# Kernel tuning notes

Hardware: AMD Instinct MI355X
Metric: run time of the kernel (lower is better)

Reference implementation:

```python
"""One inference step (prompt group + sample group, shared weights) of a hybrid decoder layer.

Layer: x -> x + W_out( sig(g_A) * P_A(NSA(h)) + sig(g_B) * P_B(HGRN2(h)) ),  h = RMSNorm(x)
       x -> x + ConvFFN(RMSNorm(x))   (gated MLP with causal depthwise conv, width 3)
Mixer A: native sparse attention (compressed blocks / top-k gathered blocks / sliding window).
Mixer B: HGRN2 gated linear recurrence with state expansion, chunkwise with per-token causality.

Inputs:
  x_prompt (BATCH, SEQ, D_MODEL), x_sample (DEC_BATCH, DEC_SEQ, D_MODEL)
  cache_cmp_kv, cache_slc_kv (DEPTH, N_POOL, PAGE_SIZE, 2, A_KV_GROUPS, A_HEAD_DIM)  paged K/V rows
  page_table (DEC_BATCH, PAST_LEN // PAGE_SIZE) int32
  state_win_kv (DEPTH, DEC_BATCH, min(WINDOW, PAST_LEN), 2, A_KV_GROUPS, A_HEAD_DIM)
  state_hgrn (DEPTH, DEC_BATCH, B_HEADS, B_KEY_DIM, B_VAL_DIM)
  state_ffn_conv (DEPTH, DEC_BATCH, FFN_CONV - 1, D_FF)
  + weights (leading DEPTH axis).
Output tuple:
  y_prompt (BATCH, SEQ, D_MODEL), y_sample (DEC_BATCH, DEC_SEQ, D_MODEL),
  cmp_kv_prompt (DEPTH, BATCH, SEQ, 2, G, HD), cmp_kv_sample (DEPTH, DEC_BATCH, DEC_SEQ, 2, G, HD),
  slc_kv_prompt (DEPTH, BATCH, SEQ, 2, G, HD), slc_kv_sample (DEPTH, DEC_BATCH, DEC_SEQ, 2, G, HD),
  win_kv_prompt (DEPTH, BATCH, min(WINDOW, SEQ), 2, G, HD), win_kv_sample (DEPTH, DEC_BATCH, min(WINDOW, PAST_LEN), 2, G, HD),
  hgrn_prompt (DEPTH, BATCH, B_HEADS, B_KEY_DIM, B_VAL_DIM), hgrn_sample (DEPTH, DEC_BATCH, B_HEADS, B_KEY_DIM, B_VAL_DIM),
  ffn_conv_prompt (DEPTH, BATCH, FFN_CONV - 1, D_FF), ffn_conv_sample (DEPTH, DEC_BATCH, FFN_CONV - 1, D_FF)
"""
import math
import jax, jax.numpy as jnp
from jax import lax
import numpy as np

D_MODEL = 1024
BATCH = 4
SEQ = 4096
DEPTH = 1
DEC_BATCH = 32
DEC_SEQ = 8
PAST_LEN = 16384
PAGE_SIZE = 128

A_HEADS = 8
A_KV_GROUPS = 2
A_HPG = A_HEADS // A_KV_GROUPS
A_HEAD_DIM = 64
A_WIDTH = A_HEADS * A_HEAD_DIM
A_KV_WIDTH = A_KV_GROUPS * A_HEAD_DIM
CMP_BLOCK = 32
CMP_STRIDE = 16
SLC_BLOCK = 64
N_SELECT = 16
WINDOW = 512
Q_BLOCK = 128
ROPE_THETA = 10000.0
FORCE_SCORE = 1e4
NEG_INF = -1e30
B_HEADS = 4
B_KEY_DIM = 128
B_VAL_DIM = 128
B_KWIDTH = B_HEADS * B_KEY_DIM
B_WIDTH = B_HEADS * B_VAL_DIM
HGRN_CHUNK = 64
D_FF = 2816
FFN_CONV = 3
EPS = 1e-6
IN_WIDTHS = (A_WIDTH, 2 * A_KV_WIDTH, 2 * A_KV_WIDTH, 2 * A_KV_WIDTH, 3 * A_HEADS,
             B_KWIDTH, B_KWIDTH, B_WIDTH, B_WIDTH, 2 * D_MODEL)
D_IN = sum(IN_WIDTHS)


def rms_norm(x, g):
    xf = x.astype(jnp.float32)
    y = xf * lax.rsqrt(jnp.mean(xf * xf, axis=-1, keepdims=True) + EPS)
    return (y * g.astype(jnp.float32)).astype(x.dtype)


def rope(x, pos):
    half = x.shape[-1] // 2
    inv = ROPE_THETA ** (-jnp.arange(half, dtype=jnp.float32) / half)
    ang = pos.astype(jnp.float32)[:, None] * inv[None, :]
    cos = jnp.cos(ang)[None, :, None, :]
    sin = jnp.sin(ang)[None, :, None, :]
    xf = x.astype(jnp.float32)
    x1, x2 = xf[..., :half], xf[..., half:]
    return jnp.concatenate([x1 * cos - x2 * sin, x2 * cos + x1 * sin], axis=-1).astype(x.dtype)


def masked_softmax(s, mask):
    s = jnp.where(mask, s.astype(jnp.float32), NEG_INF)
    p = jnp.exp(s - jnp.max(s, axis=-1, keepdims=True)) * mask
    return p / jnp.maximum(jnp.sum(p, axis=-1, keepdims=True), 1e-30)


def pad_time(rows):
    T = rows.shape[1]
    tp = -(-T // SLC_BLOCK) * SLC_BLOCK
    return jnp.pad(rows, ((0, 0), (0, tp - T), (0, 0), (0, 0), (0, 0)))


def mixer_features(h, pos, lb, w_in, q_norm_g, k_norm_g):
    B, T, _ = h.shape
    z = h @ w_in
    offs = np.cumsum(IN_WIDTHS)[:-1].tolist()
    q_a, kv_c, kv_s, kv_w, gate_a, q_b, f_b, i_b, g_b, mg = jnp.split(z, offs, axis=-1)
    q = rope(rms_norm(q_a.reshape(B, T, A_HEADS, A_HEAD_DIM), q_norm_g), pos)

    def kv_rows(kv, i):
        kv = kv.reshape(B, T, 2, A_KV_GROUPS, A_HEAD_DIM)
        k = rope(rms_norm(kv[:, :, 0], k_norm_g[i]), pos)
        return jnp.stack([k, kv[:, :, 1]], axis=2)

    gates = jax.nn.sigmoid(gate_a).reshape(B, T, A_HEADS, 3)
    fz = f_b.astype(jnp.float32)
    lb = lb.astype(jnp.float32)
    logf = jnp.log(lb + (1.0 - lb) * jax.nn.sigmoid(fz)).reshape(B, T, B_HEADS, B_KEY_DIM)
    kb = ((1.0 - lb) * jax.nn.sigmoid(-fz)).reshape(B, T, B_HEADS, B_KEY_DIM)
    qb = jax.nn.silu(q_b.astype(jnp.float32)).reshape(B, T, B_HEADS, B_KEY_DIM)
    vb = i_b.astype(jnp.float32).reshape(B, T, B_HEADS, B_VAL_DIM)
    gb = jax.nn.silu(g_b)
    ma, mb = jnp.split(jax.nn.sigmoid(mg), 2, axis=-1)
    return (q, kv_rows(kv_c, 0), kv_rows(kv_s, 1), kv_rows(kv_w, 2), gates, qb, kb, vb, logf, gb, ma, mb)


def compress(rows, pos_emb, w1, w2):
    B, T = rows.shape[:2]
    R = CMP_BLOCK // CMP_STRIDE
    n_chunk = T // CMP_STRIDE
    n_cmp = n_chunk - R + 1
    ch = rows.reshape(B, n_chunk, CMP_STRIDE, 2, A_KV_GROUPS, A_HEAD_DIM)
    ch = ch.transpose(0, 1, 3, 4, 2, 5).reshape(B, n_chunk, 2, A_KV_GROUPS, CMP_STRIDE * A_HEAD_DIM)
    w1r = w1.reshape(2, R, CMP_STRIDE * A_HEAD_DIM, A_HEAD_DIM)
    pre = jnp.einsum('jf,jfe->je', pos_emb.reshape(2, CMP_BLOCK * A_HEAD_DIM), w1)[None, None, :, None, :]
    for r in range(R):
        pre = pre + jnp.einsum('bcjgf,jfe->bcjge', ch, w1r[:, r])[:, r:r + n_cmp]
    out = jnp.einsum('bcjge,jed->bcjgd', jax.nn.silu(pre), w2)
    c_end = jnp.arange(n_cmp, dtype=jnp.int32) * CMP_STRIDE + (CMP_BLOCK - 1)
    return out[:, :, 0], out[:, :, 1], c_end


def select_blocks(rows):
    B, T = rows.shape[:2]
    blk = rows.reshape(B, T // SLC_BLOCK, SLC_BLOCK, 2, A_KV_GROUPS, A_HEAD_DIM)
    return blk.transpose(0, 4, 1, 2, 3, 5)


def nsa_core(q, q_pos, gates, kc, vc, c_end, kv_blk, kv_win, w_pos):
    B, Tq = q.shape[:2]
    NC = kc.shape[1]
    NS = kv_blk.shape[2]
    qg = q.reshape(B, Tq, A_KV_GROUPS, A_HPG, A_HEAD_DIM) * (A_HEAD_DIM ** -0.5)
    m_c = (c_end[None, :] <= q_pos[:, None])[None, :, None, None, :]
    p_c = masked_softmax(jnp.einsum('btghd,bcgd->btghc', qg, kc), m_c)
    o_c = jnp.einsum('btghc,bcgd->btghd', p_c.astype(vc.dtype), vc)
    c_start = jnp.arange(NC, dtype=jnp.int32) * CMP_STRIDE
    s_start = jnp.arange(NS, dtype=jnp.int32) * SLC_BLOCK
    cover = ((c_start[:, None] < s_start[None, :] + SLC_BLOCK)
             & (c_start[:, None] + CMP_BLOCK > s_start[None, :])).astype(jnp.float32)
    imp = jnp.einsum('btghc,cs->btgs', p_c, cover)
    blk = jnp.arange(NS, dtype=jnp.int32)[None, :]
    cur = (q_pos // SLC_BLOCK)[:, None]
    forced = (blk == 0) | (blk == cur) | (blk == cur - 1)
    valid = s_start[None, :] <= q_pos[:, None]
    score = jnp.where(forced[None, :, None, :], FORCE_SCORE,
                      jnp.where(valid[None, :, None, :], imp, -1.0))
    _, idx = lax.top_k(score, min(N_SELECT, NS))
    n = idx.shape[-1]
    bi = jnp.arange(B)[:, None, None, None]
    gi = jnp.arange(A_KV_GROUPS)[None, None, :, None]
    sel = kv_blk[bi, gi, idx]
    sel = sel.reshape(B, Tq, A_KV_GROUPS, n * SLC_BLOCK, 2, A_HEAD_DIM)
    sel_pos = (idx[..., None] * SLC_BLOCK + jnp.arange(SLC_BLOCK, dtype=jnp.int32)).reshape(B, Tq, A_KV_GROUPS, n * SLC_BLOCK)
    m_s = (sel_pos <= q_pos[None, :, None, None])[:, :, :, None, :]
    p_s = masked_softmax(jnp.einsum('btghd,btgkd->btghk', qg, sel[..., 0, :]), m_s)
    o_s = jnp.einsum('btghk,btgkd->btghd', p_s.astype(sel.dtype), sel[..., 1, :])
    dpos = q_pos[:, None] - w_pos[None, :]
    m_w = ((dpos >= 0) & (dpos < WINDOW) & (w_pos[None, :] >= 0))[None, :, None, None, :]
    p_w = masked_softmax(jnp.einsum('btghd,bkgd->btghk', qg, kv_win[:, :, 0]), m_w)
    o_w = jnp.einsum('btghk,bkgd->btghd', p_w.astype(kv_win.dtype), kv_win[:, :, 1])
    g = gates.reshape(B, Tq, A_KV_GROUPS, A_HPG, 3)
    o = g[..., 0:1] * o_c + g[..., 1:2] * o_s + g[..., 2:3] * o_w
    return o.reshape(B, Tq, A_WIDTH)


def hgrn2_recurrence(q, k, v, logf, s0):
    B, T, H, DK = q.shape
    C = math.gcd(T, HGRN_CHUNK)
    n = T // C

    def to_chunks(a):
        return jnp.swapaxes(a.reshape(B, n, C, *a.shape[2:]), 0, 1)

    tri = jnp.tril(jnp.ones((C, C), dtype=bool))[None, :, :, None, None]

    def step(S, inp):
        qc, kc, vc, lf = inp
        b = jnp.cumsum(lf, axis=1)
        o_inter = jnp.einsum('bthk,bhkv->bthv', qc * jnp.exp(b), S)
        d = b[:, :, None] - b[:, None, :]
        decay = jnp.where(tri, jnp.exp(jnp.where(tri, d, 0.0)), 0.0)
        A = jnp.einsum('bthk,btshk,bshk->btsh', qc, decay, kc)
        o_intra = jnp.einsum('btsh,bshv->bthv', A, vc)
        b_last = b[:, -1]
        S_new = jnp.exp(b_last)[..., None] * S + jnp.einsum('bshk,bshv->bhkv', kc * jnp.exp(b_last[:, None] - b), vc)
        return S_new, o_inter + o_intra

    S, o = lax.scan(step, s0, (to_chunks(q), to_chunks(k), to_chunks(v), to_chunks(logf)))
    return jnp.swapaxes(o, 0, 1).reshape(B, T, H, v.shape[-1]), S


def hgrn_readout(o, gb, g_norm):
    B, T = o.shape[:2]
    return rms_norm(o, g_norm).reshape(B, T, B_WIDTH).astype(gb.dtype) * gb


def merge_and_ffn(x, o_a, o_b, ma, mb, w_branch, w_out, ffn_norm_g, ffn_w_in, ffn_conv_w, ffn_conv_b, ffn_w_out, conv_buf):
    m = ma * (o_a.astype(x.dtype) @ w_branch[:A_WIDTH]) + mb * (o_b @ w_branch[A_WIDTH:])
    x = x + m @ w_out
    h = rms_norm(x, ffn_norm_g)
    a, b = jnp.split(h @ ffn_w_in, 2, axis=-1)
    T = a.shape[1]
    a_ext = jnp.concatenate([conv_buf.astype(a.dtype), a], axis=1)
    a_conv = ffn_conv_b + sum(a_ext[:, j:j + T] * ffn_conv_w[j] for j in range(FFN_CONV))
    y = x + (jax.nn.silu(a_conv) * b) @ ffn_w_out
    return y, a_ext[:, -(FFN_CONV - 1):]


def trunk_layer(xp, xs, cmp_pool, slc_pool, page_table, win_buf, hgrn_state, conv_buf, lb,
                attn_norm_g, w_in, q_norm_g, k_norm_g, cmp_pos_emb, cmp_w1, cmp_w2, hgrn_norm_g,
                w_branch, w_out, ffn_norm_g, ffn_w_in, ffn_conv_w, ffn_conv_b, ffn_w_out):
    B, T = xp.shape[:2]
    DB, TS = xs.shape[:2]
    pos_p = jnp.arange(T, dtype=jnp.int32)
    pos_s = PAST_LEN + jnp.arange(TS, dtype=jnp.int32)
    (q_p, kvc_p, kvs_p, kvw_p, gt_p, qb_p, kb_p, vb_p, lf_p, gb_p, ma_p, mb_p) = mixer_features(
        rms_norm(xp, attn_norm_g), pos_p, lb, w_in, q_norm_g, k_norm_g)
    (q_s, kvc_s, kvs_s, kvw_s, gt_s, qb_s, kb_s, vb_s, lf_s, gb_s, ma_s, mb_s) = mixer_features(
        rms_norm(xs, attn_norm_g), pos_s, lb, w_in, q_norm_g, k_norm_g)

    kc_p, vc_p, cend_p = compress(pad_time(kvc_p), cmp_pos_emb, cmp_w1, cmp_w2)
    blk_p = select_blocks(pad_time(kvs_p))
    kvw_pad = jnp.pad(kvw_p, ((0, 0), (WINDOW, 0), (0, 0), (0, 0), (0, 0)))

    def prompt_block(i):
        s0 = i * Q_BLOCK
        return nsa_core(
            lax.dynamic_slice_in_dim(q_p, s0, Q_BLOCK, axis=1),
            s0 + jnp.arange(Q_BLOCK, dtype=jnp.int32),
            lax.dynamic_slice_in_dim(gt_p, s0, Q_BLOCK, axis=1),
            kc_p, vc_p, cend_p, blk_p,
            lax.dynamic_slice_in_dim(kvw_pad, s0, WINDOW + Q_BLOCK, axis=1),
            s0 - WINDOW + jnp.arange(WINDOW + Q_BLOCK, dtype=jnp.int32))

    oa_p = lax.map(prompt_block, jnp.arange(T // Q_BLOCK, dtype=jnp.int32))
    oa_p = jnp.swapaxes(oa_p, 0, 1).reshape(B, T, A_WIDTH)

    past_c = cmp_pool[page_table].reshape(DB, -1, 2, A_KV_GROUPS, A_HEAD_DIM)
    past_s = slc_pool[page_table].reshape(DB, -1, 2, A_KV_GROUPS, A_HEAD_DIM)
    kc_s, vc_s, cend_s = compress(pad_time(jnp.concatenate([past_c, kvc_s.astype(past_c.dtype)], axis=1)),
                                  cmp_pos_emb, cmp_w1, cmp_w2)
    blk_s = select_blocks(pad_time(jnp.concatenate([past_s, kvs_s.astype(past_s.dtype)], axis=1)))
    wb = win_buf.shape[1]
    win_s = jnp.concatenate([win_buf, kvw_s.astype(win_buf.dtype)], axis=1)
    oa_s = nsa_core(q_s, pos_s, gt_s, kc_s, vc_s, cend_s, blk_s, win_s,
                    PAST_LEN - wb + jnp.arange(wb + TS, dtype=jnp.int32))

    o_p, S_p = hgrn2_recurrence(qb_p, kb_p, vb_p, lf_p, jnp.zeros((B, B_HEADS, B_KEY_DIM, B_VAL_DIM), jnp.float32))
    o_s, S_s = hgrn2_recurrence(qb_s, kb_s, vb_s, lf_s, hgrn_state.astype(jnp.float32))
    ob_p = hgrn_readout(o_p, gb_p, hgrn_norm_g)
    ob_s = hgrn_readout(o_s, gb_s, hgrn_norm_g)

    yp, conv_p = merge_and_ffn(xp, oa_p, ob_p, ma_p, mb_p, w_branch, w_out, ffn_norm_g, ffn_w_in,
                               ffn_conv_w, ffn_conv_b, ffn_w_out, jnp.zeros((B, FFN_CONV - 1, D_FF), xp.dtype))
    ys, conv_s = merge_and_ffn(xs, oa_s, ob_s, ma_s, mb_s, w_branch, w_out, ffn_norm_g, ffn_w_in,
                               ffn_conv_w, ffn_conv_b, ffn_w_out, conv_buf)
    return (yp, ys, kvc_p, kvc_s, kvs_p, kvs_s, kvw_p[:, -min(WINDOW, T):], win_s[:, -wb:],
            S_p, S_s, conv_p, conv_s)


def setup_inputs(seed: int = 0) -> dict:
    key = jax.random.key(seed)
    ks = jax.random.split(key, 24)
    f32 = jnp.float32
    n_pages = PAST_LEN // PAGE_SIZE
    n_pool = (DEC_BATCH * n_pages * 5) // 4
    win_buf = min(WINDOW, PAST_LEN)

    def nrm(k, shape, s):
        return s * jax.random.normal(k, shape, f32)

    page_table = jax.random.permutation(ks[4], n_pool)[:DEC_BATCH * n_pages].reshape(DEC_BATCH, n_pages).astype(jnp.int32)
    return {
        'x_prompt': nrm(ks[0], (BATCH, SEQ, D_MODEL), 1.0),
        'x_sample': nrm(ks[1], (DEC_BATCH, DEC_SEQ, D_MODEL), 1.0),
        'cache_cmp_kv': nrm(ks[2], (DEPTH, n_pool, PAGE_SIZE, 2, A_KV_GROUPS, A_HEAD_DIM), 1.0),
        'cache_slc_kv': nrm(ks[3], (DEPTH, n_pool, PAGE_SIZE, 2, A_KV_GROUPS, A_HEAD_DIM), 1.0),
        'page_table': page_table,
        'state_win_kv': nrm(ks[5], (DEPTH, DEC_BATCH, win_buf, 2, A_KV_GROUPS, A_HEAD_DIM), 1.0),
        'state_hgrn': nrm(ks[6], (DEPTH, DEC_BATCH, B_HEADS, B_KEY_DIM, B_VAL_DIM), 0.5),
        'state_ffn_conv': nrm(ks[7], (DEPTH, DEC_BATCH, FFN_CONV - 1, D_FF), 1.0),
        'attn_norm_g': 1.0 + nrm(ks[8], (DEPTH, D_MODEL), 0.02),
        'w_in': nrm(ks[9], (DEPTH, D_MODEL, D_IN), D_MODEL ** -0.5),
        'q_norm_g': 1.0 + nrm(ks[10], (DEPTH, A_HEAD_DIM), 0.02),
        'k_norm_g': 1.0 + nrm(ks[11], (DEPTH, 3, A_HEAD_DIM), 0.02),
        'cmp_pos_emb': nrm(ks[12], (DEPTH, 2, CMP_BLOCK, A_HEAD_DIM), 0.1),
        'cmp_w1': nrm(ks[13], (DEPTH, 2, CMP_BLOCK * A_HEAD_DIM, A_HEAD_DIM), (CMP_BLOCK * A_HEAD_DIM) ** -0.5),
        'cmp_w2': nrm(ks[14], (DEPTH, 2, A_HEAD_DIM, A_HEAD_DIM), A_HEAD_DIM ** -0.5),
        'hgrn_lb_logits': nrm(ks[15], (DEPTH + 1, B_KWIDTH), 0.5),
        'hgrn_norm_g': 1.0 + nrm(ks[16], (DEPTH, B_VAL_DIM), 0.02),
        'w_branch': nrm(ks[17], (DEPTH, A_WIDTH + B_WIDTH, D_MODEL), A_WIDTH ** -0.5),
        'w_out': nrm(ks[18], (DEPTH, D_MODEL, D_MODEL), D_MODEL ** -0.5),
        'ffn_norm_g': 1.0 + nrm(ks[19], (DEPTH, D_MODEL), 0.02),
        'ffn_w_in': nrm(ks[20], (DEPTH, D_MODEL, 2 * D_FF), D_MODEL ** -0.5),
        'ffn_conv_w': nrm(ks[21], (DEPTH, FFN_CONV, D_FF), FFN_CONV ** -0.5),
        'ffn_conv_b': nrm(ks[22], (DEPTH, D_FF), 0.01),
        'ffn_w_out': nrm(ks[23], (DEPTH, D_FF, D_MODEL), D_FF ** -0.5),
    }


def reference(x_prompt, x_sample, cache_cmp_kv, cache_slc_kv, page_table, state_win_kv, state_hgrn,
              state_ffn_conv, attn_norm_g, w_in, q_norm_g, k_norm_g, cmp_pos_emb, cmp_w1, cmp_w2,
              hgrn_lb_logits, hgrn_norm_g, w_branch, w_out, ffn_norm_g, ffn_w_in, ffn_conv_w,
              ffn_conv_b, ffn_w_out):
    lbs = jnp.cumsum(jax.nn.softmax(hgrn_lb_logits.astype(jnp.float32), axis=0), axis=0)
    yp, ys = x_prompt, x_sample
    cols = [[] for _ in range(10)]
    for l in range(DEPTH):
        yp, ys, *st = trunk_layer(
            yp, ys, cache_cmp_kv[l], cache_slc_kv[l], page_table, state_win_kv[l], state_hgrn[l],
            state_ffn_conv[l], lbs[l], attn_norm_g[l], w_in[l], q_norm_g[l], k_norm_g[l],
            cmp_pos_emb[l], cmp_w1[l], cmp_w2[l], hgrn_norm_g[l], w_branch[l], w_out[l],
            ffn_norm_g[l], ffn_w_in[l], ffn_conv_w[l], ffn_conv_b[l], ffn_w_out[l])
        for c, s in zip(cols, st):
            c.append(s)
    (cmp_kv_prompt, cmp_kv_sample, slc_kv_prompt, slc_kv_sample, win_kv_prompt, win_kv_sample,
     hgrn_prompt, hgrn_sample, ffn_conv_prompt, ffn_conv_sample) = [jnp.stack(c) for c in cols]
    return (yp, ys, cmp_kv_prompt, cmp_kv_sample, slc_kv_prompt, slc_kv_sample, win_kv_prompt,
            win_kv_sample, hgrn_prompt, hgrn_sample, ffn_conv_prompt, ffn_conv_sample)
```

## Files before the change

kernel.hip:

```cpp
#include <hip/hip_runtime.h>
#include <cstdio>
#include <cstdint>
#define MK_ONE_LAUNCH 1
namespace pg8 {
#define PG8_LAS __attribute__((address_space(3)))
typedef unsigned short bf16_t;
typedef short bf16x8 __attribute__((ext_vector_type(8)));
typedef float f32x4 __attribute__((ext_vector_type(4)));
typedef unsigned u32x4 __attribute__((ext_vector_type(4)));
constexpr int BM = 256, BK = 64, HALF = 128, HTB = HALF * BK * 2  , STAGE_BYTES = 8 * HTB, NXCD = 8, WGM = 8;

__host__ __device__ __forceinline__ int lds_byte(int r, int c) { const int st = (r >> 4) * 2 + (c >> 5), rr = r & 15, cc = c & 31, ob = rr * 64 + cc * 2; return st * 1024 + (ob ^ (((ob >> 9) & 1) << 5)); }
__host__ __device__ __forceinline__ void stage_rc(int b, int& R, int& C) { const int st = b / 1024, sb = b % 1024, swz = sb ^ (((sb >> 9) & 1) << 5); R = (st >> 1) * 16 + swz / 64; C = (st & 1) * 32 + (swz % 64) / 2; }
__host__ __device__ __forceinline__ int perm32(int rho) { const int n = rho >> 4, i = rho & 15; return 8 * (i >> 2) + 4 * n + (i & 3); }

struct Unit { int pm, pn; };
struct Gemm { const bf16_t* A; const bf16_t* Bt; int M, N, K; };

struct StaticOrder {
    int nM, nN, nwg, G, c;
    __host__ __device__ void init(int M, int N, int G_, int c_) { nM = M / BM; nN = N / BM; nwg = nM * nN; G = G_; c = c_; }
    __host__ __device__ bool next(int i, Unit& u) const {
        const long L = (long)i * G + c; if (L >= nwg) return false;
        int wgid = (int)L; { const int q = nwg / NXCD, r = nwg % NXCD, xcd = wgid % NXCD, off = wgid / NXCD; wgid = (xcd < r ? xcd * (q + 1) : r * (q + 1) + (xcd - r) * q) + off; }
        const int nig = WGM * nN, gid = wgid / nig, fm = gid * WGM, gsz = (nM - fm) < WGM ? (nM - fm) : WGM;
        u.pm = fm + ((wgid % nig) % gsz); u.pn = (wgid % nig) / gsz; return true;
    }
    __device__ __forceinline__ void a_ready(const Unit&) const {}
    __device__ __forceinline__ void done(const Unit&) const {}
};

__device__ __forceinline__ unsigned cvt_pk_bf16(float lo, float hi) { unsigned r; asm volatile("v_cvt_pk_bf16_f32 %0, %1, %2" : "=v"(r) : "v"(lo), "v"(hi)); return r; }
typedef float f32x2 __attribute__((ext_vector_type(2)));
__device__ __forceinline__ f32x2 gelu_pk(f32x2 v) {
    const f32x2 av = __builtin_elementwise_abs(v), d = av * 0.2316418882f + 1.0f;
    f32x2 t; t.x = __builtin_amdgcn_rcpf(d.x); t.y = __builtin_amdgcn_rcpf(d.y);
    f32x2 q = t * 0.5307027145f + (-0.7265760135f); q = q * t + 0.7107068705f; q = q * t + (-0.142248368f); q = q * t + 0.127414796f; q = q * t;
    const f32x2 s = (v * v) * (-0.72134752044f);
    f32x2 e; e.x = __builtin_amdgcn_exp2f(s.x); e.y = __builtin_amdgcn_exp2f(s.y);
    const f32x2 m = v * (q * e), r = v - m;
    f32x2 o; o.x = v.x < 0.f ? m.x : r.x; o.y = v.y < 0.f ? m.y : r.y; return o;
}

template <int ACT  > struct EpiBf16 {
    static constexpr bool PERM = true, AFTER_DRAIN = false; static_assert(ACT == 0 || ACT == 1, "EpiBf16: ACT is 0 (none) or 1 (gelu_pk)");
    bf16_t* O; int ldc; const float* bias; int split_cols; size_t split_stride; float scale0;
    __device__ __forceinline__ void operator()(const f32x4 (&acc)[2][2][4][2], const Unit& u, int wr, int wc, int fr, int fq) const {
        const int row0 = u.pm * BM + wr * 64 + fr; int colt = u.pn * BM; bf16_t* base = O;
        float sc = 1.f; if (split_cols) { const int t = colt / split_cols; base += (size_t)t * split_stride; colt -= t * split_cols; if (t == 0) sc = scale0; }
        const int col0 = colt + wc * 32 + 8 * fq, bcol0 = u.pn * BM + wc * 32 + 8 * fq;
        f32x4 bv[2][2];
#pragma unroll
        for (int bj = 0; bj < 2; ++bj)
#pragma unroll
            for (int n = 0; n < 2; ++n) bv[bj][n] = bias ? *(const f32x4*)(bias + bcol0 + bj * HALF + 4 * n) : (f32x4){0.f, 0.f, 0.f, 0.f};
#pragma unroll
        for (int ai = 0; ai < 2; ++ai)
#pragma unroll
            for (int m = 0; m < 4; ++m) { bf16_t* rowp = base + (size_t)(row0 + ai * HALF + m * 16) * ldc + col0;
#pragma unroll
                for (int bj = 0; bj < 2; ++bj) { f32x4 v0 = acc[ai][bj][m][0] + bv[bj][0], v1 = acc[ai][bj][m][1] + bv[bj][1];
                    if (ACT == 1) { f32x2 a = gelu_pk((f32x2){v0[0], v0[1]}), b = gelu_pk((f32x2){v0[2], v0[3]}), c = gelu_pk((f32x2){v1[0], v1[1]}), d = gelu_pk((f32x2){v1[2], v1[3]});
                        v0 = (f32x4){a.x, a.y, b.x, b.y}; v1 = (f32x4){c.x, c.y, d.x, d.y}; }
                    v0 = v0 * sc; v1 = v1 * sc; u32x4 w; w.x = cvt_pk_bf16(v0[0], v0[1]); w.y = cvt_pk_bf16(v0[2], v0[3]); w.z = cvt_pk_bf16(v1[0], v1[1]); w.w = cvt_pk_bf16(v1[2], v1[3]);
                    *(u32x4*)(rowp + bj * HALF) = w; } }
    }
};


__device__ __forceinline__ float bf_lo(unsigned w) { return __uint_as_float(w << 16); }
__device__ __forceinline__ float bf_hi(unsigned w) { return __uint_as_float(w & 0xffff0000u); }
__device__ __forceinline__ float sigm(float x) { return __builtin_amdgcn_rcpf(1.f + __expf(-x)); }
typedef unsigned u32x2 __attribute__((ext_vector_type(2)));
template <int MODE> struct EpiBranch {
    static constexpr bool PERM = true, AFTER_DRAIN = false;
    bf16_t* T; bf16_t* Mo; const bf16_t* Z; int zld; int zoff; int ldc;
    __device__ __forceinline__ void operator()(const f32x4 (&acc)[2][2][4][2], const Unit& u, int wr, int wc, int fr, int fq) const {
        const int row0 = u.pm * BM + wr * 64 + fr, col0 = u.pn * BM + wc * 32 + 8 * fq;
#pragma unroll
        for (int am = 0; am < 4; ++am) { const int ai = am >> 1, mb = (am & 1) * 2;
            u32x2 zz[4][2][2], tw[4][2][2];
#pragma unroll
            for (int m = mb; m < mb + 2; ++m) { const size_t row = (size_t)(row0 + ai * HALF + m * 16);
#pragma unroll
                for (int bj = 0; bj < 2; ++bj)
#pragma unroll
                    for (int n = 0; n < 2; ++n) { const int col = col0 + bj * HALF + n * 4; zz[m][bj][n] = *(const u32x2*)(Z + row * zld + zoff + col); if (MODE == 1) tw[m][bj][n] = *(const u32x2*)(T + row * ldc + col); } }
#pragma unroll
            for (int m = mb; m < mb + 2; ++m) { const size_t row = (size_t)(row0 + ai * HALF + m * 16);
#pragma unroll
                for (int bj = 0; bj < 2; ++bj)
#pragma unroll
                    for (int n = 0; n < 2; ++n) { const int col = col0 + bj * HALF + n * 4; const u32x2 z2 = zz[m][bj][n];
                        f32x4 gt; gt[0] = sigm(bf_lo(z2.x)); gt[1] = sigm(bf_hi(z2.x)); gt[2] = sigm(bf_lo(z2.y)); gt[3] = sigm(bf_hi(z2.y));
                        f32x4 v = acc[ai][bj][m][n] * gt;
                        if (MODE == 1) { const u32x2 t2 = tw[m][bj][n]; f32x4 t; t[0] = bf_lo(t2.x); t[1] = bf_hi(t2.x); t[2] = bf_lo(t2.y); t[3] = bf_hi(t2.y); v = v + t; }
                        u32x2 w; w.x = cvt_pk_bf16(v[0], v[1]); w.y = cvt_pk_bf16(v[2], v[3]); *(u32x2*)((MODE == 0 ? T : Mo) + row * ldc + col) = w; } } }
    }
};
struct EpiRes {
    static constexpr bool PERM = false, AFTER_DRAIN = false;
    const float* baseP; const float* baseS; float* out; int ldc; int split;
    __device__ __forceinline__ void operator()(const f32x4 (&acc)[2][2][4][2], const Unit& u, int wr, int wc, int fr, int fq) const {
        const int row0 = u.pm * BM + wr * 64 + fr, col0 = u.pn * BM + wc * 32 + 4 * fq;
#pragma unroll
        for (int am = 0; am < 4; ++am) { const int ai = am >> 1, mb = (am & 1) * 2; f32x4 bv[4][2][2];
#pragma unroll
            for (int m = mb; m < mb + 2; ++m) { const int row = row0 + ai * HALF + m * 16;
                const float* bp = (row < split ? baseP + (size_t)row * ldc : baseS + (size_t)(row - split) * ldc) + col0;
#pragma unroll
                for (int bj = 0; bj < 2; ++bj)
#pragma unroll
                    for (int n = 0; n < 2; ++n) bv[m][bj][n] = *(const f32x4*)(bp + bj * HALF + n * 16); }
#pragma unroll
            for (int m = mb; m < mb + 2; ++m) { const int row = row0 + ai * HALF + m * 16; float* op = out + (size_t)row * ldc + col0;
#pragma unroll
                for (int bj = 0; bj < 2; ++bj)
#pragma unroll
                    for (int n = 0; n < 2; ++n) *(f32x4*)(op + bj * HALF + n * 16) = acc[ai][bj][m][n] + bv[m][bj][n]; } }
    }
};

__device__ __forceinline__ float dpp_shr1(float x) { return __int_as_float(__builtin_amdgcn_update_dpp(0, __float_as_int(x), 0x111, 0xf, 0xf, false)); }
__device__ __forceinline__ float dpp_shr2(float x) { return __int_as_float(__builtin_amdgcn_update_dpp(0, __float_as_int(x), 0x112, 0xf, 0xf, false)); }
__device__ __forceinline__ float dpp_ror1(float x) { return __int_as_float(__builtin_amdgcn_update_dpp(0, __float_as_int(x), 0x121, 0xf, 0xf, false)); }
__device__ __forceinline__ float dpp_ror2(float x) { return __int_as_float(__builtin_amdgcn_update_dpp(0, __float_as_int(x), 0x122, 0xf, 0xf, false)); }
struct EpiResNorm {
    static constexpr bool PERM = true, AFTER_DRAIN = false;
    const float* base; float* out; bf16_t* Hn; const float* gain; float* SSP; int ldc;
    __device__ __forceinline__ void operator()(const f32x4 (&acc)[2][2][4][2], const Unit& u, int wr, int wc, int fr, int fq) const {
        const int row0 = u.pm * BM + wr * 64 + fr, col0 = u.pn * BM + wc * 32 + 8 * fq;
        f32x4 gv[2][2];
#pragma unroll
        for (int bj = 0; bj < 2; ++bj)
#pragma unroll
            for (int n = 0; n < 2; ++n) gv[bj][n] = *(const f32x4*)(gain + col0 + bj * HALF + n * 4);
#pragma unroll
        for (int am = 0; am < 4; ++am) { const int ai = am >> 1, mb = (am & 1) * 2; f32x4 bv[4][2][2];
#pragma unroll
            for (int m = mb; m < mb + 2; ++m) { const size_t o = (size_t)(row0 + ai * HALF + m * 16) * ldc + col0;
#pragma unroll
                for (int bj = 0; bj < 2; ++bj)
#pragma unroll
                    for (int n = 0; n < 2; ++n) bv[m][bj][n] = *(const f32x4*)(base + o + bj * HALF + n * 4); }
#pragma unroll
            for (int m = mb; m < mb + 2; ++m) { const size_t row = (size_t)(row0 + ai * HALF + m * 16); const size_t o = row * ldc + col0; float ss = 0.f;
#pragma unroll
                for (int bj = 0; bj < 2; ++bj)
#pragma unroll
                    for (int n = 0; n < 2; ++n) { const f32x4 x = bv[m][bj][n] + acc[ai][bj][m][n]; *(f32x4*)(out + o + bj * HALF + n * 4) = x;
                        ss += (x[0] * x[0] + x[1] * x[1]) + (x[2] * x[2] + x[3] * x[3]); const f32x4 h = x * gv[bj][n];
                        u32x2 w; w.x = cvt_pk_bf16(h[0], h[1]); w.y = cvt_pk_bf16(h[2], h[3]); *(u32x2*)(Hn + o + bj * HALF + n * 4) = w; }
                ss += __shfl_xor(ss, 16); ss += __shfl_xor(ss, 32);
                if (fq == 0) SSP[row * 16 + u.pn * 4 + wc] = ss; } }
    }
};
struct EpiFfn {
    static constexpr bool PERM = true, AFTER_DRAIN = false;
    bf16_t* G; const PG8_LAS float* rsl; const PG8_LAS int* slots; const PG8_LAS float* cwl; float* RAW; float* HALO; int mp, dff;
    __device__ __forceinline__ void operator()(const f32x4 (&acc)[2][2][4][2], const Unit& u, int wr, int wc, int fr, int fq) const {
        const int ca = u.pn * 128 + wc * 32 + 8 * fq;
        f32x4 cb[2], w0[2], w1[2], w2[2];
        const bool smp = u.pm * BM >= mp;
        const int slot = slots[u.pm], ct = slots[128 + u.pn] * 512 + wc * 32 + 8 * fq;
#pragma unroll
        for (int n = 0; n < 2; ++n) { cb[n] = *(const PG8_LAS f32x4*)(cwl + ct + 4 * n); w0[n] = *(const PG8_LAS f32x4*)(cwl + ct + 128 + 4 * n); w1[n] = *(const PG8_LAS f32x4*)(cwl + ct + 256 + 4 * n); w2[n] = *(const PG8_LAS f32x4*)(cwl + ct + 384 + 4 * n); }
#pragma unroll
        for (int ai = 0; ai < 2; ++ai) { f32x4 ap[2] = {(f32x4){0.f, 0.f, 0.f, 0.f}, (f32x4){0.f, 0.f, 0.f, 0.f}};
#pragma unroll
            for (int m = 0; m < 4; ++m) { const int rl = ai * HALF + wr * 64 + m * 16 + fr, row = u.pm * BM + rl;
                const float rs = rsl[slot * 256 + rl];
                const bool rawrow = smp ? ((fr & 7) < 2) : (m == 0 && fr < 2), halorow = smp ? ((fr & 7) >= 6) : (m == 3 && fr >= 14);
                int ridx, hidx;
                if (!smp) { const int blk = row >> 6; ridx = blk * 2 + fr; hidx = blk * 2 + (fr - 14); } else { const int rr = row - mp; ridx = 512 + (rr >> 3) * 2 + (fr & 7); hidx = 512 + (rr >> 3) * 2 + (fr & 7) - 6; }
#pragma unroll
                for (int n = 0; n < 2; ++n) { const f32x4 a0 = acc[ai][0][m][n] * rs, bb = acc[ai][1][m][n] * rs; f32x4 g;
#pragma unroll
                    for (int j = 0; j < 4; ++j) { const float s1 = dpp_shr1(a0[j]), s2 = dpp_shr2(a0[j]), r1 = dpp_ror1(ap[n][j]), r2 = dpp_ror2(ap[n][j]);
                        const float a1 = fr >= 1 ? s1 : r1, a2 = fr >= 2 ? s2 : r2;
                        const float cv = cb[n][j] + w0[n][j] * a2 + w1[n][j] * a1 + w2[n][j] * a0[j]; g[j] = cv * sigm(cv) * bb[j]; }
                    if (rawrow) { *(f32x4*)(RAW + (size_t)ridx * 2 * dff + ca + 4 * n) = a0; *(f32x4*)(RAW + ((size_t)ridx * 2 + 1) * dff + ca + 4 * n) = bb; }
                    else { u32x2 w; w.x = cvt_pk_bf16(g[0], g[1]); w.y = cvt_pk_bf16(g[2], g[3]); *(u32x2*)(G + (size_t)row * dff + ca + 4 * n) = w; }
                    if (halorow) *(f32x4*)(HALO + (size_t)hidx * dff + ca + 4 * n) = a0;
                    ap[n] = a0; } } }
    }
};

__device__ __forceinline__ bool static_unit(int nM, int nN, int G, int c, int i, int& pm, int& pn) {
    const int nwg = nM * nN; const long L = (long)i * G + c; if (L >= nwg) return false;
    int wgid = (int)L; { const int q = nwg / NXCD, r = nwg % NXCD, xcd = wgid % NXCD, off = wgid / NXCD; wgid = (xcd < r ? xcd * (q + 1) : r * (q + 1) + (xcd - r) * q) + off; }
    const int nig = WGM * nN, gid = wgid / nig, fm = gid * WGM, gsz = (nM - fm) < WGM ? (nM - fm) : WGM;
    pm = fm + ((wgid % nig) % gsz); pn = (wgid % nig) / gsz; return true;
}
template <class Epi, class Sched, bool ALIGN_EPI = false, bool SP2 = false>
__device__ __forceinline__ void gemm_phase(PG8_LAS unsigned char* lds, const Gemm g, const Sched& S, const Epi& E, const int tid_in) {
    const int tid = tid_in, wid = __builtin_amdgcn_readfirstlane(tid >> 6), lane = tid & 63, wr = wid >> 2, wc = wid & 3, fr = lane & 15, fq = lane >> 4;
    const int K = g.K, nt = K / BK;
    unsigned voffA[2], voffB[2];
#pragma unroll
    for (int i = 0; i < 2; ++i) { int R, C; stage_rc(tid * 16 + i * 8192, R, C); const int Rb = Epi::PERM ? ((R & ~31) + perm32(R & 31)) : R;
        voffA[i] = (unsigned)(R * K + C) * 2u; voffB[i] = (unsigned)(Rb * K + C) * 2u; }
    const size_t kstep = (size_t)(BK * 2);
    const size_t hstep = (size_t)HALF * K * 2;
    const size_t tstep = 2 * hstep;
    const unsigned ldsw = (unsigned)wid * 1024u;
    const int aoff = lds_byte(wr * 64 + fr, fq * 8), boff = lds_byte(wc * 32 + fr, fq * 8);
#define PG8_SA(b, h) (((b) * 2 + (h)) * HTB)
#define PG8_SB(b, h) ((4 + (b) * 2 + (h)) * HTB)
#define PG8_STAGE(bufoff, gbase, voff) do { _Pragma("unroll") for (int _i = 0; _i < 2; ++_i) \
        __builtin_amdgcn_global_load_lds((const unsigned*)((const char*)(gbase) + (voff)[_i]), (PG8_LAS unsigned*)(lds + (bufoff) + ldsw + _i * 8192), 16, 0, 0); } while (0)
#define PG8_LDA(dst, b, h) do { _Pragma("unroll") for (int m = 0; m < 4; ++m) _Pragma("unroll") for (int k = 0; k < 2; ++k) dst[m][k] = *(const PG8_LAS bf16x8*)(lds + PG8_SA(b, h) + aoff + m * 2048 + k * 1024); } while (0)
#define PG8_LDB(dst, b, h) do { _Pragma("unroll") for (int n = 0; n < 2; ++n) _Pragma("unroll") for (int k = 0; k < 2; ++k) dst[n][k] = *(const PG8_LAS bf16x8*)(lds + PG8_SB(b, h) + boff + n * 2048 + k * 1024); } while (0)
#define PG8_MMA(ai, bj, At, Bt) do { __builtin_amdgcn_s_setprio(1); _Pragma("unroll") for (int m = 0; m < 4; ++m) _Pragma("unroll") for (int n = 0; n < 2; ++n) _Pragma("unroll") for (int k = 0; k < 2; ++k) \
        acc[ai][bj][m][n] = __builtin_amdgcn_mfma_f32_16x16x32_bf16(Bt[n][k], At[m][k], acc[ai][bj][m][n], 0, 0, 0); __builtin_amdgcn_s_setprio(0); } while (0)
#define PG8_WAIT_V(n) asm volatile("s_waitcnt vmcnt(" #n ")" ::: "memory")
#define PG8_WAIT_L(n) asm volatile("s_waitcnt lgkmcnt(" #n ")" ::: "memory")
#define PG8_BAR __builtin_amdgcn_s_barrier()
#define PG8_SCHED __builtin_amdgcn_sched_barrier(0)
    Unit cur, nxt; int ui = 0;
    if (!S.next(0, cur)) return;
    f32x4 acc[2][2][4][2];
#pragma unroll
    for (int a = 0; a < 2; ++a)
#pragma unroll
        for (int b = 0; b < 2; ++b)
#pragma unroll
            for (int m = 0; m < 4; ++m)
#pragma unroll
                for (int n = 0; n < 2; ++n) acc[a][b][m][n] = (f32x4){0.f, 0.f, 0.f, 0.f};
    bf16x8 At[4][2], B0[2][2], B1[2][2];
    const char* cA = (const char*)g.A + (size_t)cur.pm * tstep; const char* cB = (const char*)g.Bt + (size_t)cur.pn * tstep;
    S.a_ready(cur);
    if constexpr (SP2) {
        PG8_STAGE(PG8_SB(0, 0), cB, voffB); PG8_STAGE(PG8_SB(0, 1), cB + hstep, voffB); PG8_STAGE(PG8_SA(0, 0), cA, voffA); PG8_STAGE(PG8_SA(0, 1), cA + hstep, voffA);
        if (wr == 1) PG8_BAR;
        PG8_WAIT_V(2); PG8_BAR;
        PG8_STAGE(PG8_SB(1, 0), cB + kstep, voffB); PG8_STAGE(PG8_SA(1, 0), cA + kstep, voffA); PG8_STAGE(PG8_SB(1, 1), cB + hstep + kstep, voffB);
        PG8_WAIT_V(6); PG8_BAR;
    } else {
        PG8_STAGE(PG8_SB(0, 0), cB, voffB); PG8_STAGE(PG8_SA(0, 0), cA, voffA); PG8_STAGE(PG8_SB(0, 1), cB + hstep, voffB); PG8_STAGE(PG8_SA(0, 1), cA + hstep, voffA);
        if (wr == 1) PG8_BAR;
        PG8_WAIT_V(4); PG8_BAR;
        PG8_STAGE(PG8_SB(1, 0), cB + kstep, voffB); PG8_STAGE(PG8_SA(1, 0), cA + kstep, voffA); PG8_STAGE(PG8_SB(1, 1), cB + hstep + kstep, voffB);
        PG8_WAIT_V(6); PG8_BAR;
    }
    for (;;) {
        const bool has_next = S.next(ui + 1, nxt);
        const char* nA = has_next ? (const char*)g.A + (size_t)nxt.pm * tstep : cA; const char* nB = has_next ? (const char*)g.Bt + (size_t)nxt.pn * tstep : cB;
        for (int t = 0; t < nt; t += 2) {
            const bool last = (t == nt - 2);
            const char* a1 = cA + (size_t)(t + 1) * kstep;
            const char* a2 = last ? nA : cA + (size_t)(t + 2) * kstep; const char* b2 = last ? nB : cB + (size_t)(t + 2) * kstep;
            const char* a3 = a2 + kstep; const char* b3 = b2 + kstep;
            if (last && has_next) S.a_ready(nxt);
            if constexpr (SP2) {
            PG8_LDB(B0, 0, 0); PG8_LDB(B1, 0, 1); PG8_SCHED; PG8_LDA(At, 0, 0); PG8_STAGE(PG8_SA(1, 1), a1 + hstep, voffA);
            PG8_WAIT_V(8); PG8_WAIT_L(0); PG8_BAR; PG8_MMA(0, 0, At, B0); PG8_MMA(0, 1, At, B1); PG8_BAR; PG8_SCHED;
            PG8_LDA(At, 0, 1); PG8_STAGE(PG8_SB(0, 0), b2, voffB); PG8_STAGE(PG8_SB(0, 1), b2 + hstep, voffB); PG8_STAGE(PG8_SA(0, 0), a2, voffA);
            PG8_WAIT_V(8); PG8_WAIT_L(0); PG8_BAR; PG8_MMA(1, 0, At, B0); PG8_MMA(1, 1, At, B1); PG8_BAR; PG8_SCHED;
            PG8_LDB(B0, 1, 0); PG8_LDB(B1, 1, 1); PG8_SCHED; PG8_LDA(At, 1, 0); PG8_STAGE(PG8_SA(0, 1), a2 + hstep, voffA);
            PG8_WAIT_V(8); PG8_WAIT_L(0); PG8_BAR; PG8_MMA(0, 0, At, B0); PG8_MMA(0, 1, At, B1); PG8_BAR; PG8_SCHED;
            PG8_LDA(At, 1, 1); PG8_STAGE(PG8_SB(1, 0), b3, voffB); PG8_STAGE(PG8_SB(1, 1), b3 + hstep, voffB); PG8_STAGE(PG8_SA(1, 0), a3, voffA);
            PG8_WAIT_V(8); PG8_WAIT_L(0); PG8_BAR; PG8_MMA(1, 0, At, B0); PG8_MMA(1, 1, At, B1); PG8_BAR; PG8_SCHED;
            } else {
            PG8_LDB(B0, 0, 0); PG8_SCHED; PG8_LDA(At, 0, 0); PG8_STAGE(PG8_SA(1, 1), a1 + hstep, voffA);
            PG8_WAIT_L(8); PG8_BAR; PG8_WAIT_L(0); PG8_MMA(0, 0, At, B0); PG8_BAR; PG8_SCHED;
            PG8_LDB(B1, 0, 1); PG8_STAGE(PG8_SB(0, 0), b2, voffB);
            PG8_BAR; PG8_WAIT_L(0); PG8_MMA(0, 1, At, B1); PG8_BAR;
            PG8_LDA(At, 0, 1); PG8_STAGE(PG8_SA(0, 0), a2, voffA);
            PG8_BAR; PG8_WAIT_L(0); PG8_MMA(1, 0, At, B0); PG8_BAR; PG8_SCHED;
            PG8_STAGE(PG8_SB(0, 1), b2 + hstep, voffB);
            PG8_WAIT_V(6); PG8_BAR; PG8_MMA(1, 1, At, B1); PG8_BAR;
            PG8_LDB(B0, 1, 0); PG8_SCHED; PG8_LDA(At, 1, 0); PG8_STAGE(PG8_SA(0, 1), a2 + hstep, voffA);
            PG8_WAIT_L(8); PG8_BAR; PG8_WAIT_L(0); PG8_MMA(0, 0, At, B0); PG8_BAR; PG8_SCHED;
            PG8_LDB(B1, 1, 1); PG8_STAGE(PG8_SB(1, 0), b3, voffB);
            PG8_BAR; PG8_WAIT_L(0); PG8_MMA(0, 1, At, B1); PG8_BAR;
            PG8_LDA(At, 1, 1); PG8_STAGE(PG8_SA(1, 0), a3, voffA);
            PG8_BAR; PG8_WAIT_L(0); PG8_MMA(1, 0, At, B0); PG8_BAR; PG8_SCHED;
            PG8_STAGE(PG8_SB(1, 1), b3 + hstep, voffB);
            PG8_WAIT_V(6); PG8_BAR; PG8_MMA(1, 1, At, B1); PG8_BAR;
            }
        }
        if constexpr (ALIGN_EPI) { if (wr == 0) PG8_BAR; }
        if constexpr (!Epi::AFTER_DRAIN) { E(acc, cur, wr, wc, fr, fq); S.done(cur); }
        if (!has_next) break;
#pragma unroll
        for (int a = 0; a < 2; ++a)
#pragma unroll
            for (int b = 0; b < 2; ++b)
#pragma unroll
                for (int m = 0; m < 4; ++m)
#pragma unroll
                    for (int n = 0; n < 2; ++n) acc[a][b][m][n] = (f32x4){0.f, 0.f, 0.f, 0.f};
        cur = nxt; cA = nA; cB = nB; ++ui;
        if constexpr (ALIGN_EPI) { if (wr == 1) PG8_BAR; }
    }
    PG8_WAIT_V(0);
    if constexpr (!ALIGN_EPI) { if (wr == 0) PG8_BAR; }
    PG8_BAR;
    if constexpr (Epi::AFTER_DRAIN) { E.fused(acc, cur, wr, wc, fr, fq, lds, wid, lane); S.done(cur); }
#undef PG8_SA
#undef PG8_SB
#undef PG8_STAGE
#undef PG8_LDA
#undef PG8_LDB
#undef PG8_MMA
#undef PG8_WAIT_V
#undef PG8_WAIT_L
#undef PG8_BAR
#undef PG8_SCHED
}
}

constexpr int DM = 1024, NBAT = 4, SEQ = 4096, MP = NBAT * SEQ, DECB = 32, TS = 8, MS = DECB * TS, MT = MP + MS;
constexpr int PAST = 16384, PAGE = 128, NPG = PAST / PAGE;
constexpr int DIN = 5400, DINP = 5632, DFF = 2816, DFF2 = 5632;
constexpr int ZQ = 0, ZKC = 512, ZGA = 1280, ZQB = 1304, ZFB = 1816, ZIB = 2328, ZGB = 2840, ZMG = 3352;
constexpr int NCH_P = 256, NCH_S = 1024;
constexpr int CROWS = NBAT * NCH_P + DECB * NCH_S;
constexpr float EPS = 1e-6f;
constexpr size_t O_YP = 0, O_YS = 16777216, O_CKP = 17039360, O_CKS = 21233664, O_SKP = 21299200, O_SKS = 25493504, O_WKP = 25559040, O_WKS = 26083328,
                 O_HP = 30277632, O_HS = 30539776, O_FCP = 32636928, O_FCS = 32659456, O_END = 32839680;
constexpr size_t MiB = 1u << 20;
constexpr size_t WS_CTL = 0, CTL_ZERO_BYTES = 1 * MiB;
constexpr size_t WS_WIN = 2 * MiB, WS_WBA = 14 * MiB, WS_WBB = 15 * MiB, WS_WOUT = 16 * MiB, WS_WFIN = 18 * MiB, WS_WFOUT = 29 * MiB, WS_W1T = 35 * MiB, WS_ROPE = 36 * MiB, WS_LB = 38 * MiB, WS_CBIAS = 38 * MiB + 4096, WS_M0 = 38 * MiB + 8192;
constexpr size_t WS_H = 40 * MiB, WS_Z = 80 * MiB, WS_QR = 260 * MiB, WS_KVC = 280 * MiB, WS_KVS = 290 * MiB, WS_KVW = 300 * MiB, WS_GATES = 310 * MiB, WS_PBUF = 312 * MiB, WS_KC = 380 * MiB, WS_VC = 390 * MiB;
constexpr size_t WS_U = 400 * MiB, WS_SP = 464 * MiB, WS_OI = 496 * MiB, WS_DEC = 528 * MiB, WS_QI = 530 * MiB, WS_OCS = 546 * MiB, WS_IMPS = 547 * MiB, WS_OWS = 548 * MiB, WS_OA = 550 * MiB, WS_OB = 570 * MiB, WS_RAW = 587 * MiB, WS_VTS = 600 * MiB, WS_VTW = 606 * MiB, WS_VCT = 612 * MiB, WS_HALO = 621 * MiB, WS_T1 = 630 * MiB, WS_SSP = 696 * MiB, WS_MB = 700 * MiB, WS_X1 = 740 * MiB, WS_G = 810 * MiB, WS_END = 900 * MiB;
constexpr int CW_TMO = 0, CW_BAR = 4096, CW_XDONE = 16384;
constexpr int RING_OFF = 0, RING_BYTES = 131072;
constexpr int LDSCTL_OFF = RING_BYTES, MISC_OFF = LDSCTL_OFF + 320;
constexpr int LDS_BYTES = 163840;
constexpr int NWAVES = 8;

#define LAS __attribute__((address_space(3)))
typedef unsigned short bf16;
typedef unsigned v4u __attribute__((ext_vector_type(4)));
typedef unsigned v2u __attribute__((ext_vector_type(2)));
// ... 47 lines not shown
__device__ __forceinline__ XcdBarrier xcd_barrier_post(unsigned* bar, volatile LAS unsigned* st) {
    XcdBarrier b; b.bar = bar; b.x = xb_xcc_id(); b.st = st;
    if (threadIdx.x == 0) (void)xb_add(&bar[XB_XCNT(b.x)], 1u);
    return b;
}
__device__ __forceinline__ void xcd_barrier_complete(unsigned* bar, unsigned x, unsigned& nloc, unsigned& nx) {
    const unsigned G = gridDim.x * gridDim.y * gridDim.z;
    unsigned sum, cnt, mine, sp = 0u;
    for (;;) {
        sum = 0u; cnt = 0u; mine = 0u;
#pragma unroll
        for (unsigned j = 0; j < 16; ++j) { const unsigned c = xb_ld(&bar[XB_XCNT(j)]); sum += c; cnt += (c > 0u) ? 1u : 0u; mine = (j == x) ? c : mine; }
        if (sum == G) break;
        __builtin_amdgcn_s_sleep(1);
        if ((++sp & 255u) == 0u) { if (xb_ld(&bar[XB_TMO])) break; if (sp > XB_SPIN_CAP) { atomicAdd(&bar[XB_TMO], 1u); break; } }
    }
    nloc = mine > 0u ? mine : 1u; nx = cnt > 0u ? cnt : 1u;
}

__device__ __forceinline__ void xcd_barrier(const XcdBarrier& b, const int tid_now) {
    asm volatile("s_waitcnt vmcnt(0)" ::: "memory");
    __syncthreads();
    if (tid_now == 0) {
        unsigned* bar = b.bar;
        __builtin_amdgcn_s_waitcnt(0);
        unsigned nloc = b.st[0], nx = b.st[1];
        if (nloc == 0u) { xcd_barrier_complete(bar, b.x, nloc, nx); b.st[0] = nloc; b.st[1] = nx; }
        const unsigned old = xb_add(&bar[XB_XSUB(b.x)], 1u);
        const unsigned gen = old / nloc;
        if (old + 1u == (gen + 1u) * nloc) {
            __builtin_amdgcn_fence(__ATOMIC_RELEASE, "agent");
            asm volatile("s_waitcnt vmcnt(0)" ::: "memory");
            const unsigned og = xb_add(&bar[XB_TOP], 1u);
            const unsigned tg = og / nx;
            if (og + 1u == (tg + 1u) * nx) xb_add(&bar[XB_TOPGEN], 1u);
            else XB_SPIN(xb_ld(&bar[XB_TOPGEN]) == tg, bar);
            __builtin_amdgcn_fence(__ATOMIC_ACQUIRE, "agent");
            xb_add(&bar[XB_XGEN(b.x)], 1u);
            asm volatile("s_waitcnt vmcnt(0)" ::: "memory");
        } else {
            XB_SPIN(xb_ld(&bar[XB_XGEN(b.x)]) == gen, bar);
            __builtin_amdgcn_fence(__ATOMIC_ACQUIRE, "agent");
            asm volatile("s_waitcnt vmcnt(0)" ::: "memory");
        }
    }
    __syncthreads();
}

struct Frame {
    LAS unsigned char* lds;
    int tid, lane, wave, vcu, G;
    const float *xp, *xs, *cache_cmp, *cache_slc, *st_win, *st_hgrn, *st_conv, *attn_g, *w_in, *q_g, *k_g, *pos_emb, *cmp_w1, *cmp_w2, *lb_logits, *hgrn_g, *w_branch, *w_out, *ffn_g, *ffn_w_in, *conv_w, *conv_b, *ffn_w_out;
    const int* ptab;
    float* out;
    bf16 *WIN, *WBA, *WBB, *WOUT, *WFIN, *WFOUT, *W1T, *H, *Z, *QR, *KVC, *KVS, *KVW, *KC, *VC, *VCT, *VTS, *VTW, *SP, *QI, *OA, *OB, *MB, *GB;
    float *ROPE, *LB, *CBIAS, *M0, *RAW, *HALO, *SSP, *OCS, *IMPS, *OWS, *GATES, *PBUF, *U, *OI, *DEC, *T1, *X1;
};

__device__ __forceinline__ int ffn_perm(int n) { return n < DFF ? (n >> 7) * 256 + (n & 127) : ((n - DFF) >> 7) * 256 + 128 + ((n - DFF) & 127); }
__device__ __forceinline__ void transpose_load(float (&tv)[32], const float* W, int ld, int N, int Nvalid, int item, int lane) {
    const int nblk = N / 32, kb = item / nblk, nb = item % nblk, k0 = 64 * kb, nn = 32 * nb + (lane & 31);
#pragma unroll
    for (int i = 0; i < 32; ++i) { const int kk = 2 * i + (lane >> 5); tv[i] = nn < Nvalid ? W[(size_t)(k0 + kk) * ld + nn] : 0.f; }
}
__device__ __forceinline__ void transpose_item(const float* W, int ld, int K, int N, int Nvalid, bf16* WT, int row_off, LAS float* scr, int item, int lane, bool perm = false) {
    const int nblk = N / 32, kb = item / nblk, nb = item % nblk, k0 = 64 * kb, n0 = 32 * nb;
    const int nn = n0 + (lane & 31);
    float tv[32];
#pragma unroll
    for (int i = 0; i < 32; ++i) { const int kk = 2 * i + (lane >> 5); tv[i] = nn < Nvalid ? W[(size_t)(k0 + kk) * ld + nn] : 0.f; }
#pragma unroll
    for (int i = 0; i < 32; ++i) { const int kk = 2 * i + (lane >> 5); scr[kk * 33 + (lane & 31)] = tv[i]; }
    LDS_WAIT();
    const int c = lane & 7;
#pragma unroll
    for (int j = 0; j < 4; ++j) { const int n = (lane >> 3) + 8 * j; const LAS float* s = scr + (8 * c) * 33 + n;
        v4u o; o.x = pk2(s[0 * 33], s[1 * 33]); o.y = pk2(s[2 * 33], s[3 * 33]); o.z = pk2(s[4 * 33], s[5 * 33]); o.w = pk2(s[6 * 33], s[7 * 33]);
        *(v4u*)(WT + (size_t)(row_off + (perm ? ffn_perm(n0 + n) : n0 + n)) * K + k0 + 8 * c) = o; }
    LDS_WAIT();
}
__device__ __forceinline__ void rms_row_bf16(const float* xrow, const float* g, bf16* orow, int lane) {
    const f32x4* xr = (const f32x4*)xrow + lane; const f32x4* gr = (const f32x4*)g + lane;
    f32x4 v[4]; float s = 0.f;
#pragma unroll
    for (int j = 0; j < 4; ++j) { v[j] = xr[64 * j]; s += (v[j].x * v[j].x + v[j].y * v[j].y) + (v[j].z * v[j].z + v[j].w * v[j].w); }
    const float rs = rsqrtf(wave_sum(s) * (1.f / DM) + EPS);
    unsigned long long* o8 = (unsigned long long*)orow + lane;
#pragma unroll
    for (int j = 0; j < 4; ++j) { const f32x4 gg = gr[64 * j]; o8[64 * j] = (unsigned long long)pk2(v[j].x * rs * gg.x, v[j].y * rs * gg.y) | ((unsigned long long)pk2(v[j].z * rs * gg.z, v[j].w * rs * gg.w) << 32); }
}
__device__ __forceinline__ void p0_prologue(const Frame& F) {
    LAS float* scr = (LAS float*)(F.lds + RING_OFF + F.wave * 16384);
    const int gw = F.vcu * NWAVES + F.wave, NGW = F.G * NWAVES, lane = F.lane;
    constexpr int I_IN = 16 * (DINP / 32), I_BR = 8 * 32, I_OUT = 16 * 32, I_FIN = 16 * (DFF2 / 32), I_FOUT = (DFF / 64) * 32, I_W1 = 16 * 2;
    constexpr int NITEMS = I_IN + 2 * I_BR + I_OUT + I_FIN + I_FOUT + 4 * I_W1;
    for (int it = gw; it < NITEMS; it += NGW) {
        int r = it;
        if (r < I_IN) { transpose_item(F.w_in, DIN, DM, DINP, DIN, F.WIN, 0, scr, r, lane); continue; } r -= I_IN;
        if (r < I_BR) { transpose_item(F.w_branch, DM, 512, DM, DM, F.WBA, 0, scr, r, lane); continue; } r -= I_BR;
        if (r < I_BR) { transpose_item(F.w_branch + (size_t)512 * DM, DM, 512, DM, DM, F.WBB, 0, scr, r, lane); continue; } r -= I_BR;
        if (r < I_OUT) { transpose_item(F.w_out, DM, DM, DM, DM, F.WOUT, 0, scr, r, lane); continue; } r -= I_OUT;
        if (r < I_FIN) { transpose_item(F.ffn_w_in, DFF2, DM, DFF2, DFF2, F.WFIN, 0, scr, r, lane, true); continue; } r -= I_FIN;
        if (r < I_FOUT) { transpose_item(F.ffn_w_out, DM, DFF, DM, DM, F.WFOUT, 0, scr, r, lane); continue; } r -= I_FOUT;
        { const int jr = r / I_W1, rr = r % I_W1;
          transpose_item(F.cmp_w1 + (size_t)jr * 1024 * 64, 64, 1024, 64, 64, F.W1T, jr * 64, scr, rr, lane); }
    }
    for (int m = gw; m < MT; m += 2 * NGW) {
        const int m2 = m + NGW; const bool has2 = m2 < MT;
        const f32x4* x0 = (const f32x4*)(m < MP ? F.xp + (size_t)m * DM : F.xs + (size_t)(m - MP) * DM) + lane;
        const f32x4* x1 = (const f32x4*)(!has2 ? (const float*)x0 - lane * 4 : (m2 < MP ? F.xp + (size_t)m2 * DM : F.xs + (size_t)(m2 - MP) * DM)) + lane;
        const f32x4* gr = (const f32x4*)F.attn_g + lane;
        f32x4 v0[4], v1[4]; float s0 = 0.f, s1 = 0.f;
#pragma unroll
        for (int j = 0; j < 4; ++j) { v0[j] = x0[64 * j]; v1[j] = x1[64 * j]; }
#pragma unroll
        for (int j = 0; j < 4; ++j) { s0 += (v0[j].x * v0[j].x + v0[j].y * v0[j].y) + (v0[j].z * v0[j].z + v0[j].w * v0[j].w); s1 += (v1[j].x * v1[j].x + v1[j].y * v1[j].y) + (v1[j].z * v1[j].z + v1[j].w * v1[j].w); }
        const float r0 = rsqrtf(wave_sum(s0) * (1.f / DM) + EPS), r1 = rsqrtf(wave_sum(s1) * (1.f / DM) + EPS);
        unsigned long long* o0 = (unsigned long long*)(F.H + (size_t)m * DM) + lane; unsigned long long* o1 = (unsigned long long*)(F.H + (size_t)(has2 ? m2 : m) * DM) + lane;
#pragma unroll
        for (int j = 0; j < 4; ++j) { const f32x4 gg = gr[64 * j];
            o0[64 * j] = (unsigned long long)pk2(v0[j].x * r0 * gg.x, v0[j].y * r0 * gg.y) | ((unsigned long long)pk2(v0[j].z * r0 * gg.z, v0[j].w * r0 * gg.w) << 32);
            if (has2) o1[64 * j] = (unsigned long long)pk2(v1[j].x * r1 * gg.x, v1[j].y * r1 * gg.y) | ((unsigned long long)pk2(v1[j].z * r1 * gg.z, v1[j].w * r1 * gg.w) << 32); }
    }
    const int gt = (F.vcu * NWAVES * 64) + F.tid, NGT = F.G * NWAVES * 64;
    for (int e = gt; e < (SEQ + TS) * 32; e += NGT) {
        const int p = e >> 5, i = e & 31; const double pos = (double)(p < SEQ ? p : PAST + (p - SEQ));
        const double inv = exp(-(double)i * (9.210340371976184 / 32.0));
        double a = pos * inv; const double k = rint(a * 0.15915494309189535); a = fma(-k, 6.283185307179586, a); a = fma(-k, 2.4492935982947064e-16, a);
        const float af = (float)a; F.ROPE[2 * e] = cosf(af); F.ROPE[2 * e + 1] = sinf(af);
    }
    for (int e = gt; e < 512; e += NGT) { const float l0 = F.lb_logits[e], l1 = F.lb_logits[512 + e]; F.LB[e] = 1.f / (1.f + expf(l1 - l0)); }
    for (int o = gw; o < 128; o += NGW) { const int j = o >> 6, e = o & 63; float s = 0.f;
        float pe[32], ww[32];
#pragma unroll
        for (int i = 0; i < 32; ++i) { const int f = lane + 64 * i; pe[i] = F.pos_emb[j * 2048 + f]; ww[i] = F.cmp_w1[((size_t)j * 2048 + f) * 64 + e]; }
#pragma unroll
        for (int i = 0; i < 32; ++i) s += pe[i] * ww[i];
        s = wave_sum(s); if (lane == 0) F.CBIAS[o] = s; }
    if (gw == 0) { float mq = fabsf(F.q_g[lane]), mk = fmaxf(fmaxf(fabsf(F.k_g[lane]), fabsf(F.k_g[64 + lane])), fabsf(F.k_g[128 + lane])); mq = wave_max(mq); mk = wave_max(mk);
        if (lane == 0) F.M0[0] = fminf(QSCALE * 64.f * mq * mk, 60.f); }
    for (int e0 = gt; e0 < DECB * 504 * 64; e0 += 8 * NGT) {
        f32x4 cv[8];
#pragma unroll
        for (int i = 0; i < 8; ++i) { const int e = e0 + i * NGT; if (e < DECB * 504 * 64) { const int b = e / (504 * 64), w = e % (504 * 64); cv[i] = ((const f32x4*)F.st_win)[(size_t)b * 512 * 64 + 8 * 64 + w]; } }
#pragma unroll
        for (int i = 0; i < 8; ++i) { const int e = e0 + i * NGT; if (e < DECB * 504 * 64) { const int b = e / (504 * 64), w = e % (504 * 64); ((f32x4*)(F.out + O_WKS))[(size_t)b * 512 * 64 + w] = cv[i]; } }
    }
}

template <int NR> __device__ __forceinline__ void p2_block(const Frame& F, const int rfirst, const int lane, const float qg, const float kg0, const float kg1, const float kg2) {
    {
        const bool smp = rfirst >= MP;
        float vt[4][NR];
        bf16 zv[2][21];
#define P2_LOAD(i_) do { const bf16* z__ = F.Z + (size_t)(rfirst + (i_)) * DINP; _Pragma("unroll") for (int q__ = 0; q__ < 20; ++q__) zv[(i_) & 1][q__] = z__[q__ * 64 + lane]; zv[(i_) & 1][20] = z__[ZGA + (lane < 24 ? lane : 0)]; } while (0)
        P2_LOAD(0);
#pragma unroll
        for (int i = 0; i < NR; ++i) {
            if (i + 1 < NR) P2_LOAD(i + 1);
            const int r = rfirst + i, rr = r - MP;
            const bf16* zrow = zv[i & 1];
            const int p = smp ? SEQ + (rr % TS) : (r % SEQ);
            const f32x2 cs = ((const f32x2*)F.ROPE)[p * 32 + (lane & 31)];
            const float c = cs.x, s = cs.y;
#pragma unroll
            for (int hd = 0; hd < 8; ++hd) {
                const float x = bf2f(zrow[hd]); const float ss = wave_sum(x * x);
                const float y = x * rsqrtf(ss * (1.f / 64.f) + EPS) * qg; const float pr = __shfl_xor(y, 32);
                const float o = lane < 32 ? y * c - pr * s : y * c + pr * s;
                F.QR[(size_t)r * 512 + hd * 64 + lane] = (bf16)f2bf(o * QSCALE);
            }
#pragma unroll
            for (int br = 0; br < 3; ++br) {
                const float kg = br == 0 ? kg0 : (br == 1 ? kg1 : kg2);
                bf16* kvb = (br == 0 ? F.KVC : (br == 1 ? F.KVS : F.KVW)) + (size_t)r * 256;
                float* od;
                if (!smp) { const int b = r / SEQ, t = r % SEQ;
                    if (br == 0) od = F.out + O_CKP + (size_t)r * 256; else if (br == 1) od = F.out + O_SKP + (size_t)r * 256;
                    else od = t >= SEQ - 512 ? F.out + O_WKP + ((size_t)b * 512 + (t - (SEQ - 512))) * 256 : nullptr;
                } else { const int b = rr / TS, t = rr % TS;
                    if (br == 0) od = F.out + O_CKS + (size_t)rr * 256; else if (br == 1) od = F.out + O_SKS + (size_t)rr * 256;
                    else od = F.out + O_WKS + ((size_t)b * 512 + 504 + t) * 256;
                }
#pragma unroll
                for (int part = 0; part < 4; ++part) {
                    const float x = bf2f(zrow[8 + br * 4 + part]); float o = x;
                    if (part < 2) { const float ss = wave_sum(x * x); const float y = x * rsqrtf(ss * (1.f / 64.f) + EPS) * kg; const float pr = __shfl_xor(y, 32);
                        o = lane < 32 ? y * c - pr * s : y * c + pr * s; }
                    kvb[part * 64 + lane] = (bf16)f2bf(o);
                    if (od) od[part * 64 + lane] = o;
                    if (part >= 2 && br >= 1) vt[(br - 1) * 2 + (part - 2)][i % NR] = o;
                }
            }
            if (lane < 24) F.GATES[(size_t)r * 24 + lane] = sigm(bf2f(zrow[20]));
        }
#undef P2_LOAD
        if (NR == 8) { const int r0 = rfirst, b = r0 / SEQ, t0 = r0 % SEQ;
#pragma unroll
            for (int q = 0; q < 4; ++q) { v4u w; w.x = pkbf(vt[q][0], vt[q][1]); w.y = pkbf(vt[q][2 % NR], vt[q][3 % NR]); w.z = pkbf(vt[q][4 % NR], vt[q][5 % NR]); w.w = pkbf(vt[q][6 % NR], vt[q][7 % NR]);
                *(v4u*)((q < 2 ? F.VTS : F.VTW) + ((size_t)(b * 2 + (q & 1)) * 64 + lane) * SEQ + t0) = w; } }
    }
}
__device__ __forceinline__ void p2_features(const Frame& F) {
    const int gw = F.vcu * NWAVES + F.wave, NGW = F.G * NWAVES, lane = F.lane;
    const float qg = F.q_g[lane]; const float kg0 = F.k_g[lane], kg1 = F.k_g[64 + lane], kg2 = F.k_g[128 + lane];
    for (int rb = gw; rb < MP / 8; rb += NGW) p2_block<8>(F, rb * 8, lane, qg, kg0, kg1, kg2);
    for (int r = MP + gw; r < MT; r += NGW) p2_block<1>(F, r, lane, qg, kg0, kg1, kg2);
}

__device__ __forceinline__ void cmp_gemm_task(const Frame& F, int task, int lane) {
    const int nt = task & 7, t8 = task >> 3, seq = t8 >> 6, jg = (t8 >> 4) & 3, tile = t8 & 15;
    const int j = jg >> 1, c0 = tile * 16, Q = lane >> 4, fr = lane & 15;
    f32x4 acc[2] = {(f32x4){0.f, 0.f, 0.f, 0.f}, (f32x4){0.f, 0.f, 0.f, 0.f}};
    const bf16* ab = F.KVC + ((size_t)seq * SEQ + 16 * (c0 + fr)) * 256 + jg * 64 + 8 * Q;
    const bf16* wb = F.W1T + (size_t)(j * 128 + nt * 16 + fr) * 1024 + 8 * Q;
#pragma unroll 16
    for (int ks = 0; ks < 32; ++ks) {
        const bf16x8 B = *(const bf16x8*)(wb + ks * 32), A = *(const bf16x8*)(ab + (ks >> 1) * 256 + (ks & 1) * 32);
        acc[ks & 1] = __builtin_amdgcn_mfma_f32_16x16x32_bf16(A, B, acc[ks & 1], 0, 0, 0);
    }
    const f32x4 r = acc[0] + acc[1];
    float* pb = F.PBUF + ((size_t)jg * CROWS + crow_base(seq) + c0) * 128;
#pragma unroll
    for (int rg = 0; rg < 4; ++rg) pb[(size_t)(4 * Q + rg) * 128 + nt * 16 + fr] = r[rg];
}
__device__ __forceinline__ void cmp_tail_run(const Frame& F, int run, int lane) {
    int seq, jg, c0, nblk;
    if (run < 128) { seq = run >> 5; jg = (run >> 3) & 3; c0 = (run & 7) * 32; nblk = 255; } else { const int u = run - 128; seq = NBAT + (u >> 7); jg = (u >> 5) & 3; c0 = (u & 31) * 32; nblk = 1023; }
    const int j = jg >> 1, g = jg & 1;
    float w2r[64];
#pragma unroll
    for (int e = 0; e < 64; ++e) w2r[e] = F.cmp_w2[(size_t)j * 4096 + e * 64 + lane];
    const float cb = F.CBIAS[j * 64 + lane];
    const float* pb = F.PBUF + ((size_t)jg * CROWS + crow_base(seq)) * 128;
    bf16* dst = (j == 0 ? F.KC : F.VC) + ((size_t)g * CROWS + crow_base(seq)) * 64;
    bf16* dstT = F.VCT + ((size_t)g * 64 + lane) * CROWS + crow_base(seq);
    float pa[2][4], pc[2][4];
#define CT_LOAD(s_, cc_) do { _Pragma("unroll") for (int u = 0; u < 4; ++u) { const int c__ = (cc_) + u; pa[s_][u] = pb[(size_t)c__ * 128 + lane]; pc[s_][u] = pb[(size_t)(c__ + 1 < NCH_S ? c__ + 1 : c__) * 128 + 64 + lane]; } } while (0)
#define CT_STEP(s_, cc_) do { float o4[4]; _Pragma("unroll") for (int u = 0; u < 4; ++u) { const int c = (cc_) + u; const float sv = silu(cb + pa[s_][u] + pc[s_][u]); float o = 0.f; \
        _Pragma("unroll") for (int e = 0; e < 64; ++e) o += __int_as_float(__builtin_amdgcn_readlane(__float_as_int(sv), e)) * w2r[e]; \
        o = c < nblk ? o : 0.f; o4[u] = o; dst[(size_t)c * 64 + lane] = (bf16)f2bf(o); } \
        if (j == 1) { v2u w__; w__.x = pkbf(o4[0], o4[1]); w__.y = pkbf(o4[2], o4[3]); *(v2u*)(dstT + (cc_)) = w__; } } while (0)
    CT_LOAD(0, c0);
#pragma unroll 1
    for (int cc = c0; cc < c0 + 32; cc += 8) {
        CT_LOAD(1, cc + 4);
        CT_STEP(0, cc);
        if (cc + 8 < c0 + 32) CT_LOAD(0, cc + 8);
        CT_STEP(1, cc + 4);
    }
#undef CT_LOAD
#undef CT_STEP
}

__device__ __forceinline__ void cmp_tail_flat(const Frame& F, int w, int lane) {
    const int jg = w >> 9, wl = w & 511, j = jg >> 1, g = jg & 1;
    const int start = wl < 256 ? 68 * wl : 17408 + 64 * (wl - 256), nrows = wl < 256 ? 68 : 64;
    float w2r[64];
#pragma unroll
    for (int e = 0; e < 64; ++e) w2r[e] = F.cmp_w2[(size_t)j * 4096 + e * 64 + lane];
    const float cb = F.CBIAS[j * 64 + lane];
    const float* pb = F.PBUF + (size_t)jg * CROWS * 128;
    bf16* dst = (j == 0 ? F.KC : F.VC) + (size_t)g * CROWS * 64;
    bf16* dstT = F.VCT + ((size_t)g * 64 + lane) * CROWS;
    float pa[2][4], pc[2][4];
#define CT_LOAD(s_, cc_) do { _Pragma("unroll") for (int u = 0; u < 4; ++u) { const int c__ = (cc_) + u; pa[s_][u] = pb[(size_t)c__ * 128 + lane]; pc[s_][u] = pb[(size_t)(c__ + 1 < CROWS ? c__ + 1 : c__) * 128 + 64 + lane]; } } while (0)
#define CT_STEP(s_, cc_) do { float o4[4]; _Pragma("unroll") for (int u = 0; u < 4; ++u) { const int cr = (cc_) + u; const float sv = silu(cb + pa[s_][u] + pc[s_][u]); float o = 0.f; \
        _Pragma("unroll") for (int e = 0; e < 64; ++e) o += __int_as_float(__builtin_amdgcn_readlane(__float_as_int(sv), e)) * w2r[e]; \
        const bool keep = cr < NBAT * NCH_P ? ((cr & (NCH_P - 1)) < NCH_P - 1) : (((cr - NBAT * NCH_P) & (NCH_S - 1)) < NCH_S - 1);     \
        o = keep ? o : 0.f; o4[u] = o; dst[(size_t)cr * 64 + lane] = (bf16)f2bf(o); } \
        if (j == 1) { v2u w__; w__.x = pkbf(o4[0], o4[1]); w__.y = pkbf(o4[2], o4[3]); *(v2u*)(dstT + (cc_)) = w__; } } while (0)
    CT_LOAD(0, start);
#pragma unroll 1
    for (int cc = start; cc < start + nrows; cc += 8) {
        const bool two = cc + 4 < start + nrows;
        if (two) CT_LOAD(1, cc + 4);
        CT_STEP(0, cc);
        if (cc + 8 < start + nrows) CT_LOAD(0, cc + 8);
        if (two) CT_STEP(1, cc + 4);
    }
#undef CT_LOAD
#undef CT_STEP
}

__device__ __forceinline__ void cmp_tail_mfma(const Frame& F, int w, int lane) {
    const int jg = w >> 9, wl = w & 511, j = jg >> 1, g = jg & 1, fr = lane & 15, Q = lane >> 4;
    bf16x8 Bw[4][2];
#pragma unroll
    for (int nt = 0; nt < 4; ++nt)
#pragma unroll
        for (int ks = 0; ks < 2; ++ks) { float t[8];
#pragma unroll
            for (int i = 0; i < 8; ++i) t[i] = F.cmp_w2[(size_t)j * 4096 + (32 * ks + 8 * Q + i) * 64 + 16 * nt + fr];
            v4u u; u.x = pkbf(t[0], t[1]); u.y = pkbf(t[2], t[3]); u.z = pkbf(t[4], t[5]); u.w = pkbf(t[6], t[7]); Bw[nt][ks] = __builtin_bit_cast(bf16x8, u); }
    f32x4 cbv[4];
#pragma unroll
    for (int q = 0; q < 4; ++q) cbv[q] = *(const f32x4*)(F.CBIAS + j * 64 + 32 * (q >> 1) + 8 * Q + 4 * (q & 1));
    const float* pb = F.PBUF + (size_t)jg * CROWS * 128;
    bf16* dst = (j == 0 ? F.KC : F.VC) + (size_t)g * CROWS * 64;
    bf16* dstT = F.VCT + (size_t)g * 64 * CROWS;
    const bool five = wl < 64;
    f32x4 la[2][4], lc[2][4];
#define CM_TILE(i_) ((i_) < 4 ? 4 * wl + (i_) : 2048 + wl)
#define CM_LOAD(s_, tile_) do { const int r__ = (tile_) * 16 + fr, r1__ = r__ + 1 < CROWS ? r__ + 1 : r__; const float* pa__ = pb + (size_t)r__ * 128 + 8 * Q; const float* pc__ = pb + (size_t)r1__ * 128 + 64 + 8 * Q; \
        _Pragma("unroll") for (int q = 0; q < 4; ++q) { la[s_][q] = *(const f32x4*)(pa__ + 32 * (q >> 1) + 4 * (q & 1)); lc[s_][q] = *(const f32x4*)(pc__ + 32 * (q >> 1) + 4 * (q & 1)); } } while (0)
#define CM_STEP(s_, tile_) do { bf16x8 Af[2]; \
        _Pragma("unroll") for (int ks = 0; ks < 2; ++ks) { float sv[8]; \
            _Pragma("unroll") for (int i = 0; i < 8; ++i) { const int q = 2 * ks + (i >> 2); sv[i] = silu(cbv[q][i & 3] + la[s_][q][i & 3] + lc[s_][q][i & 3]); } \
            v4u u; u.x = pkbf(sv[0], sv[1]); u.y = pkbf(sv[2], sv[3]); u.z = pkbf(sv[4], sv[5]); u.w = pkbf(sv[6], sv[7]); Af[ks] = __builtin_bit_cast(bf16x8, u); } \
        const int cr0 = (tile_) * 16 + 4 * Q; bool keep[4]; \
        _Pragma("unroll") for (int rg = 0; rg < 4; ++rg) { const int cr = cr0 + rg; keep[rg] = cr < NBAT * NCH_P ? ((cr & (NCH_P - 1)) < NCH_P - 1) : (((cr - NBAT * NCH_P) & (NCH_S - 1)) < NCH_S - 1); }     \
        _Pragma("unroll") for (int nt = 0; nt < 4; ++nt) { f32x4 acc = (f32x4){0.f, 0.f, 0.f, 0.f}; \
            acc = __builtin_amdgcn_mfma_f32_16x16x32_bf16(Af[0], Bw[nt][0], acc, 0, 0, 0); acc = __builtin_amdgcn_mfma_f32_16x16x32_bf16(Af[1], Bw[nt][1], acc, 0, 0, 0); \
            _Pragma("unroll") for (int rg = 0; rg < 4; ++rg) { acc[rg] = keep[rg] ? acc[rg] : 0.f; dst[(size_t)(cr0 + rg) * 64 + 16 * nt + fr] = (bf16)f2bf(acc[rg]); } \
            if (j == 1) { v2u w__; w__.x = pkbf(acc[0], acc[1]); w__.y = pkbf(acc[2], acc[3]); *(v2u*)(dstT + (size_t)(16 * nt + fr) * CROWS + cr0) = w__; } } } while (0)
    CM_LOAD(0, CM_TILE(0));
    CM_LOAD(1, CM_TILE(1)); CM_STEP(0, CM_TILE(0));
    CM_LOAD(0, CM_TILE(2)); CM_STEP(1, CM_TILE(1));
    CM_LOAD(1, CM_TILE(3)); CM_STEP(0, CM_TILE(2));
    if (five) CM_LOAD(0, CM_TILE(4));
    CM_STEP(1, CM_TILE(3));
    if (five) CM_STEP(0, CM_TILE(4));
#undef CM_TILE
#undef CM_LOAD
#undef CM_STEP
}

constexpr int HG_QT = 0, HG_KT = 17408, HG_KHT = 34816, HG_VT = 53248, HG_AB = 71680, HG_TOT = 80896;
constexpr int HP = 136, HPT = 72;
__device__ __forceinline__ void hgrn_a_task(const Frame& F, int task) {
    const int tid = F.tid, lane = F.lane, wave = F.wave;
    const int h = task & 3, bn = task >> 2, r0 = bn * 64;
    LAS bf16* QT = (LAS bf16*)(F.lds + HG_QT); LAS bf16* KT = (LAS bf16*)(F.lds + HG_KT); LAS bf16* KHT = (LAS bf16*)(F.lds + HG_KHT);
    LAS bf16* VT = (LAS bf16*)(F.lds + HG_VT); LAS bf16* AB = (LAS bf16*)(F.lds + HG_AB); LAS float* TOT = (LAS float*)(F.lds + HG_TOT);
    const int k = tid & 127, tq = tid >> 7;
    const float lbk = F.LB[h * 128 + k];
    float lf[16], kb[16], qs[16];
    float run = 0.f;
#pragma unroll
    for (int i = 0; i < 16; ++i) { const int t = tq * 16 + i; const bf16* z = F.Z + (size_t)(r0 + t) * DINP + h * 128 + k;
        const float fz = bf2f(z[ZFB]); const float sg = sigm(fz); const float f = lbk + (1.f - lbk) * sg;
        run += __logf(f); lf[i] = run; kb[i] = (1.f - lbk) * (1.f - sg); qs[i] = silu(bf2f(z[ZQB]));
        VT[k * HPT + t] = z[ZIB]; }
    TOT[tq * 128 + k] = run;
    __syncthreads();
    const float t0 = TOT[k], t1 = TOT[128 + k], t2 = TOT[256 + k], t3 = TOT[384 + k];
    const float off = tq == 0 ? 0.f : (tq == 1 ? t0 : (tq == 2 ? t0 + t1 : t0 + t1 + t2));
    const float bref = t0 + t1, blast = (t0 + t1) + (t2 + t3);
#pragma unroll
    for (int i = 0; i < 16; ++i) { const int t = tq * 16 + i; const float b = off + lf[i];
        QT[t * HP + k] = (bf16)f2bf(qs[i] * __expf(b - bref));
        KT[t * HP + k] = (bf16)f2bf(kb[i] * __expf(bref - b));
        KHT[k * HPT + t] = (bf16)f2bf(kb[i] * __expf(blast - b));
        F.QI[(size_t)(r0 + t) * 512 + h * 128 + k] = (bf16)f2bf(qs[i] * __expf(b)); }
    if (tq == 0) F.DEC[(size_t)task * 128 + k] = __expf(blast);
    __syncthreads();
    const int fr = lane & 15, Q = lane >> 4;
    { const int mt = wave >> 1;
#pragma unroll
      for (int q = 0; q < 2; ++q) { const int nt = 2 * (wave & 1) + q; f32x4 acc = (f32x4){0.f, 0.f, 0.f, 0.f};
        if (nt <= mt) {
#pragma unroll
            for (int ks = 0; ks < 4; ++ks) { const bf16x8 a = *(const LAS bf16x8*)(QT + (16 * mt + fr) * HP + 32 * ks + 8 * Q); const bf16x8 b = *(const LAS bf16x8*)(KT + (16 * nt + fr) * HP + 32 * ks + 8 * Q);
                acc = __builtin_amdgcn_mfma_f32_16x16x32_bf16(a, b, acc, 0, 0, 0); } }
#pragma unroll
        for (int rg = 0; rg < 4; ++rg) { const int t = 16 * mt + 4 * Q + rg, s = 16 * nt + fr; AB[t * HPT + s] = (bf16)f2bf(s <= t ? acc[rg] : 0.f); } } }
    __syncthreads();
    { const int mt = wave >> 1;
#pragma unroll
      for (int q = 0; q < 4; ++q) { const int nt = 4 * (wave & 1) + q; f32x4 acc = (f32x4){0.f, 0.f, 0.f, 0.f};
#pragma unroll
        for (int ks = 0; ks < 2; ++ks) { const bf16x8 a = *(const LAS bf16x8*)(AB + (16 * mt + fr) * HPT + 32 * ks + 8 * Q); const bf16x8 b = *(const LAS bf16x8*)(VT + (16 * nt + fr) * HPT + 32 * ks + 8 * Q);
            acc = __builtin_amdgcn_mfma_f32_16x16x32_bf16(a, b, acc, 0, 0, 0); }
#pragma unroll
        for (int rg = 0; rg < 4; ++rg) ((bf16*)F.OI)[(size_t)(r0 + 16 * mt + 4 * Q + rg) * 512 + h * 128 + 16 * nt + fr] = (bf16)f2bf(acc[rg]); } }
    { const int mt = wave;
#pragma unroll
      for (int nt = 0; nt < 8; ++nt) { f32x4 acc = (f32x4){0.f, 0.f, 0.f, 0.f};
#pragma unroll
        for (int ks = 0; ks < 2; ++ks) { const bf16x8 a = *(const LAS bf16x8*)(KHT + (16 * mt + fr) * HPT + 32 * ks + 8 * Q); const bf16x8 b = *(const LAS bf16x8*)(VT + (16 * nt + fr) * HPT + 32 * ks + 8 * Q);
            acc = __builtin_amdgcn_mfma_f32_16x16x32_bf16(a, b, acc, 0, 0, 0); }
#pragma unroll
        for (int rg = 0; rg < 4; ++rg) ((bf16*)F.U)[((size_t)task * 128 + 16 * mt + 4 * Q + rg) * 128 + 16 * nt + fr] = (bf16)f2bf(acc[rg]); } }
    __syncthreads();
}
__device__ __forceinline__ void hgrn_scan(const Frame& F) {
    const int gt = F.vcu * NWAVES * 64 + F.tid, NGT = F.G * NWAVES * 64;
    for (int it = gt; it < 16 * 8192; it += NGT) {
        const int bh = it >> 13, e = it & 8191, k = e >> 6, v = (e & 63) * 2, b = bh >> 2, h = bh & 3;
        float s0 = 0.f, s1 = 0.f;
        float d[2][8]; unsigned uw[2][8];
#define HS_LOAD(s_, n0_) do { _Pragma("unroll") for (int j = 0; j < 8; ++j) { const int task = (b * 64 + (n0_) + j) * 4 + h; d[s_][j] = F.DEC[(size_t)task * 128 + k]; uw[s_][j] = *(const unsigned*)((const bf16*)F.U + ((size_t)task * 128 + k) * 128 + v); } } while (0)
#define HS_STEP(s_, n0_) do { _Pragma("unroll") for (int j = 0; j < 8; ++j) { const int task = (b * 64 + (n0_) + j) * 4 + h; *(unsigned*)(F.SP + ((size_t)task * 128 + k) * 128 + v) = pkbf(s0, s1); \
        s0 = d[s_][j] * s0 + bflo(uw[s_][j]); s1 = d[s_][j] * s1 + bfhi(uw[s_][j]); } } while (0)
        HS_LOAD(0, 0);
#pragma unroll 1
        for (int n0 = 0; n0 < 64; n0 += 16) { HS_LOAD(1, n0 + 8); HS_STEP(0, n0); if (n0 + 16 < 64) HS_LOAD(0, n0 + 16); HS_STEP(1, n0 + 8); }
#undef HS_LOAD
#undef HS_STEP
        *(f32x2*)(F.out + O_HP + ((size_t)bh * 128 + k) * 128 + v) = (f32x2){s0, s1};
    }
}
constexpr int HC_ST = 0, HC_OL = 34816, OLP = 132;
__device__ __forceinline__ void hgrn_c_task(const Frame& F, int task) {
    const int tid = F.tid, lane = F.lane, wave = F.wave;
    const int h = task & 3, bn = task >> 2, r0 = bn * 64;
    LAS bf16* ST = (LAS bf16*)(F.lds + HC_ST); LAS float* OL = (LAS float*)(F.lds + HC_OL);
    { unsigned w[16];
#pragma unroll
      for (int i = 0; i < 16; ++i) { const int e = tid + 512 * i, k = e >> 6, v = (e & 63) * 2; w[i] = *(const unsigned*)(F.SP + ((size_t)task * 128 + k) * 128 + v); }
#pragma unroll
      for (int i = 0; i < 16; ++i) { const int e = tid + 512 * i, k = e >> 6, v = (e & 63) * 2; ST[v * HP + k] = (bf16)(w[i] & 0xffffu); ST[(v + 1) * HP + k] = (bf16)(w[i] >> 16); } }
    __syncthreads();
    const int fr = lane & 15, Q = lane >> 4, mt = wave >> 1;
#pragma unroll
    for (int q = 0; q < 4; ++q) { const int nt = 4 * (wave & 1) + q; f32x4 acc = (f32x4){0.f, 0.f, 0.f, 0.f};
#pragma unroll
        for (int ks = 0; ks < 4; ++ks) { const bf16x8 a = *(const bf16x8*)(F.QI + (size_t)(r0 + 16 * mt + fr) * 512 + h * 128 + 32 * ks + 8 * Q); const bf16x8 b = *(const LAS bf16x8*)(ST + (16 * nt + fr) * HP + 32 * ks + 8 * Q);
            acc = __builtin_amdgcn_mfma_f32_16x16x32_bf16(a, b, acc, 0, 0, 0); }
#pragma unroll
        for (int rg = 0; rg < 4; ++rg) { const int t = 16 * mt + 4 * Q + rg, v = 16 * nt + fr; OL[t * OLP + v] = acc[rg] + bf2f(((const bf16*)F.OI)[(size_t)(r0 + t) * 512 + h * 128 + v]); } }
    __syncthreads();
    { bf16 gz[8][2]; const float g0 = F.hgrn_g[lane], g1 = F.hgrn_g[64 + lane];
#pragma unroll
      for (int i = 0; i < 8; ++i) { const bf16* z = F.Z + (size_t)(r0 + wave * 8 + i) * DINP + ZGB + h * 128; gz[i][0] = z[lane]; gz[i][1] = z[64 + lane]; }
#pragma unroll
      for (int i = 0; i < 8; ++i) { const int t = wave * 8 + i; const float x0 = OL[t * OLP + lane], x1 = OL[t * OLP + 64 + lane];
        const float rs = rsqrtf(wave_sum(x0 * x0 + x1 * x1) * (1.f / 128.f) + EPS);
        bf16* ob = F.OB + (size_t)(r0 + t) * 512 + h * 128;
        ob[lane] = (bf16)f2bf(x0 * rs * g0 * silu(bf2f(gz[i][0])));
        ob[64 + lane] = (bf16)f2bf(x1 * rs * g1 * silu(bf2f(gz[i][1]))); } }
    __syncthreads();
}
__device__ __forceinline__ void hgrn_sample_task(const Frame& F, int task) {
    const int tid = F.tid, b = task >> 2, h = task & 3, v = tid & 127, kq = tid >> 7;
    LAS float* fL = (LAS float*)F.lds; LAS float* kL = fL + 128; LAS float* qL = fL + 256; LAS float* vL = fL + 384; LAS float* red = fL + 512;
    float S[32];
    const float* s0 = F.st_hgrn + ((size_t)(b * 4 + h) * 128 + kq * 32) * 128 + v;
#pragma unroll
    for (int i = 0; i < 32; ++i) S[i] = s0[(size_t)i * 128];
    bf16 zf[TS], zq[TS], zi[TS];
    if (tid < 128) {
#pragma unroll
        for (int t = 0; t < TS; ++t) { const bf16* z = F.Z + (size_t)(MP + b * TS + t) * DINP + h * 128; zf[t] = z[ZFB + tid]; zq[t] = z[ZQB + tid]; zi[t] = z[ZIB + tid]; } }
    const float lbk = F.LB[h * 128 + (tid & 127)];
#pragma unroll
    for (int t = 0; t < TS; ++t) {
        const int r = MP + b * TS + t; const bf16* z = F.Z + (size_t)r * DINP + h * 128;
        if (tid < 128) { const float fz = bf2f(zf[t]);
            fL[tid] = lbk + (1.f - lbk) * sigm(fz); kL[tid] = (1.f - lbk) * sigm(-fz); qL[tid] = silu(bf2f(zq[t])); vL[tid] = bf2f(zi[t]); }
        __syncthreads();
        const float vv = vL[v]; float part = 0.f;
#pragma unroll
        for (int i = 0; i < 32; ++i) { const int kk = kq * 32 + i; S[i] = fL[kk] * S[i] + kL[kk] * vv; part += qL[kk] * S[i]; }
        red[kq * 128 + v] = part;
        __syncthreads();
        if (tid < 64) { const float o0 = (red[tid] + red[128 + tid]) + (red[256 + tid] + red[384 + tid]); const float o1 = (red[64 + tid] + red[192 + tid]) + (red[320 + tid] + red[448 + tid]);
            const float rs = rsqrtf(wave_sum(o0 * o0 + o1 * o1) * (1.f / 128.f) + EPS);
            bf16* ob = F.OB + (size_t)r * 512 + h * 128;
            ob[tid] = (bf16)f2bf(o0 * rs * F.hgrn_g[tid] * silu(bf2f(z[ZGB + tid])));
            ob[64 + tid] = (bf16)f2bf(o1 * rs * F.hgrn_g[64 + tid] * silu(bf2f(z[ZGB + 64 + tid]))); }
        __syncthreads();
    }
    float* so = F.out + O_HS + ((size_t)(b * 4 + h) * 128 + kq * 32) * 128 + v;
#pragma unroll
    for (int i = 0; i < 32; ++i) so[(size_t)i * 128] = S[i];
}

__device__ __forceinline__ void p10_fix(const Frame& F) {
    const int gt = F.vcu * NWAVES * 64 + F.tid, NGT = F.G * NWAVES * 64;
    constexpr int CG4 = DFF / 4;
    const f32x4 z4 = (f32x4){0.f, 0.f, 0.f, 0.f};
    for (int it = gt; it < 576 * CG4; it += NGT) {
        const int idx = it / CG4, c = (it % CG4) * 4;
        const f32x4 a0 = *(const f32x4*)(F.RAW + (size_t)idx * 2 * DFF + c), bb = *(const f32x4*)(F.RAW + ((size_t)idx * 2 + 1) * DFF + c);
        f32x4 a1, a2; int r;
        if (idx < 512) { const int k = idx >> 1, i = idx & 1; r = 64 * k + i; const bool first = (k & 63) == 0;
            const f32x4 h0 = first ? z4 : *(const f32x4*)(F.HALO + (size_t)(2 * (k - 1)) * DFF + c), h1 = first ? z4 : *(const f32x4*)(F.HALO + (size_t)(2 * (k - 1) + 1) * DFF + c);
            if (i == 0) { a1 = h1; a2 = h0; } else { a1 = *(const f32x4*)(F.RAW + (size_t)(idx - 1) * 2 * DFF + c); a2 = h1; } }
        else { const int s = (idx - 512) >> 1, i = idx & 1; r = MP + TS * s + i;
            const f32x4 c0 = *(const f32x4*)(F.st_conv + ((size_t)s * 2) * DFF + c), c1 = *(const f32x4*)(F.st_conv + ((size_t)s * 2 + 1) * DFF + c);
            if (i == 0) { a1 = c1; a2 = c0; } else { a1 = *(const f32x4*)(F.RAW + (size_t)(idx - 1) * 2 * DFF + c); a2 = c1; } }
        const f32x4 cb = *(const f32x4*)(F.conv_b + c), w0 = *(const f32x4*)(F.conv_w + c), w1 = *(const f32x4*)(F.conv_w + DFF + c), w2 = *(const f32x4*)(F.conv_w + 2 * DFF + c);
        f32x4 g;
#pragma unroll
        for (int j = 0; j < 4; ++j) { const float cv = cb[j] + w0[j] * a2[j] + w1[j] * a1[j] + w2[j] * a0[j]; g[j] = silu(cv) * bb[j]; }
        v2u w; w.x = pkbf(g[0], g[1]); w.y = pkbf(g[2], g[3]); *(v2u*)(F.GB + (size_t)r * DFF + c) = w;
    }
    for (int it = gt; it < (NBAT * 2 + DECB * 2) * CG4; it += NGT) { const int q = it / CG4, c = (it % CG4) * 4;
        if (q < NBAT * 2) { const int bq = q >> 1, i = q & 1; *(f32x4*)(F.out + O_FCP + (size_t)q * DFF + c) = *(const f32x4*)(F.HALO + (size_t)(2 * (64 * bq + 63) + i) * DFF + c); }
        else { const int q2 = q - NBAT * 2; *(f32x4*)(F.out + O_FCS + (size_t)q2 * DFF + c) = *(const f32x4*)(F.HALO + (size_t)(512 + q2) * DFF + c); } }
}

__device__ __forceinline__ int cg2_addr(int row, int c) { return row * 2048 + ((c ^ (row & 15)) << 4); }
__device__ __forceinline__ void cmp_gemm_wg2(const Frame& F, int task, const int tid, const int lane, const int wave) {
    const int b = task >> 4, j = (task >> 3) & 1, eighth = task & 7, Q = lane >> 4, fr = lane & 15;
    LAS unsigned char* As = F.lds;
    bf16x8 Bf[32];
    { const bf16* wp = F.W1T + (size_t)(j * 128 + 16 * wave + fr) * 1024 + 8 * Q;
#pragma unroll
      for (int ks = 0; ks < 32; ++ks) Bf[ks] = *(const bf16x8*)(wp + 32 * ks); }
    const int p32 = tid & 31, rin = tid >> 5, gst = p32 >> 4;
    const unsigned loff = (unsigned)(j * 128 + 4 * p32 + rin * 256) * 4u;
    const char* cbase = (const char*)F.cache_cmp;
    const int ptv = F.ptab[b * NPG + eighth * 16 + (lane & 15)];
    const int wofs = rin * 8 + ((p32 & 15) >> 1), wsub = (p32 & 1) * 8;
    f32x4 st[2][8];
#define CG2_LOAD(g_, q_) do { const int pg = __builtin_amdgcn_readlane(ptv, (g_)); const char* ub__ = cbase + (size_t)pg * (PAGE * 1024); \
        _Pragma("unroll") for (int i = 0; i < 8; ++i) st[q_][i] = *(const f32x4*)(ub__ + i * 16384 + loff); } while (0)
#define CG2_WRITE(buf_, q_) do { _Pragma("unroll") for (int i = 0; i < 8; ++i) { v2u w; w.x = pkbf(st[q_][i].x, st[q_][i].y); w.y = pkbf(st[q_][i].z, st[q_][i].w); \
        *(LAS v2u*)(As + (buf_) * 32768 + cg2_addr(gst * 8 + i, wofs) + wsub) = w; } } while (0)
    CG2_LOAD(0, 0); CG2_LOAD(1, 1); CG2_WRITE(0, 0);
    asm volatile("s_waitcnt lgkmcnt(0)" ::: "memory"); __builtin_amdgcn_s_barrier(); asm volatile("" ::: "memory");
    CG2_LOAD(2, 0);
    float* pb = F.PBUF + ((size_t)(j * 2 + (Q >> 1)) * CROWS + crow_base(NBAT + b) + eighth * 128 + 4 * (Q & 1)) * 128 + 16 * wave + fr;
#define CG2_BODY(g, q_) do { \
        f32x4 acc = (f32x4){0.f, 0.f, 0.f, 0.f}; \
        const LAS unsigned char* ab = As + (q_) * 32768 + fr * 2048 + ((Q ^ (fr & 3)) << 4); \
        f32x4 acc1 = (f32x4){0.f, 0.f, 0.f, 0.f}; \
        _Pragma("unroll") \
        for (int ks = 0; ks < 32; ks += 2) { const bf16x8 A0 = *(const LAS bf16x8*)(ab + (((4 * ks) ^ (fr & 12)) << 4)), A1 = *(const LAS bf16x8*)(ab + (((4 * (ks + 1)) ^ (fr & 12)) << 4)); \
            acc = __builtin_amdgcn_mfma_f32_16x16x32_bf16(A0, Bf[ks], acc, 0, 0, 0); acc1 = __builtin_amdgcn_mfma_f32_16x16x32_bf16(A1, Bf[ks + 1], acc1, 0, 0, 0); } \
        acc = acc + acc1; \
        _Pragma("unroll") \
        for (int rg = 0; rg < 4; ++rg) pb[(size_t)((g) * 8 + rg) * 128] = acc[rg]; \
        if ((g) + 1 < 16) CG2_WRITE(1 - (q_), 1 - (q_)); \
        asm volatile("s_waitcnt lgkmcnt(0)" ::: "memory"); __builtin_amdgcn_s_barrier(); asm volatile("" ::: "memory"); \
        if ((g) + 3 < 16) CG2_LOAD((g) + 3, 1 - (q_)); } while (0)
#pragma unroll 1
    for (int g = 0; g < 16; g += 2) { CG2_BODY(g, 0); CG2_BODY(g + 1, 1); }
#undef CG2_BODY
#undef CG2_LOAD
#undef CG2_WRITE
}

constexpr float NEG_BIG = -1e30f, M_INIT = -1e20f;
__device__ __forceinline__ float qmax4(float v) { const auto a = __builtin_amdgcn_permlane16_swap(__float_as_uint(v), __float_as_uint(v), false, false); v = fmaxf(__uint_as_float(a[0]), __uint_as_float(a[1]));
    const auto b = __builtin_amdgcn_permlane32_swap(__float_as_uint(v), __float_as_uint(v), false, false); return fmaxf(__uint_as_float(b[0]), __uint_as_float(b[1])); }
__device__ __forceinline__ float qsum4(float v) { const auto a = __builtin_amdgcn_permlane16_swap(__float_as_uint(v), __float_as_uint(v), false, false); v = __uint_as_float(a[0]) + __uint_as_float(a[1]);
    const auto b = __builtin_amdgcn_permlane32_swap(__float_as_uint(v), __float_as_uint(v), false, false); return __uint_as_float(b[0]) + __uint_as_float(b[1]); }

__device__ __forceinline__ void nsa_batch(const char* kbase, const char* vbase, int stride, int koff, int voff, int f32src, int kidx, bool valid, const float (&q)[4], bool do_pv,
                                          float (&m)[4], float (&l)[4], float (&acc)[4], f32x4& pv, LAS f32x4* wl_p, LAS int* wl_idx, int lane) {
    float vv[64];
    if (do_pv) {
        if (!f32src) { const bf16* vb = (const bf16*)vbase + voff + lane;
#pragma unroll
            for (int jj = 0; jj < 64; ++jj) vv[jj] = bf2f(vb[(size_t)__builtin_amdgcn_readlane(kidx, jj) * stride]); }
        else { const float* vb = (const float*)vbase + voff + lane;
#pragma unroll
            for (int jj = 0; jj < 64; ++jj) vv[jj] = vb[(size_t)__builtin_amdgcn_readlane(kidx, jj) * stride]; }
    }
    float sc[4] = {0.f, 0.f, 0.f, 0.f};
    if (!f32src) { const v4u* kp = (const v4u*)(kbase + ((size_t)kidx * stride + koff) * 2);
#pragma unroll
        for (int c8 = 0; c8 < 8; ++c8) { const v4u w = kp[c8]; const float kv[8] = {bflo(w.x), bfhi(w.x), bflo(w.y), bfhi(w.y), bflo(w.z), bfhi(w.z), bflo(w.w), bfhi(w.w)};
#pragma unroll
            for (int e = 0; e < 8; ++e)
#pragma unroll
                for (int hh = 0; hh < 4; ++hh) sc[hh] += __int_as_float(__builtin_amdgcn_readlane(__float_as_int(q[hh]), c8 * 8 + e)) * kv[e]; } }
    else { const f32x4* kp = (const f32x4*)(kbase + ((size_t)kidx * stride + koff) * 4);
#pragma unroll
        for (int c4 = 0; c4 < 16; ++c4) { const f32x4 w = kp[c4];
#pragma unroll
            for (int e = 0; e < 4; ++e)
#pragma unroll
                for (int hh = 0; hh < 4; ++hh) sc[hh] += __int_as_float(__builtin_amdgcn_readlane(__float_as_int(q[hh]), c4 * 4 + e)) * w[e]; } }
#pragma unroll
    for (int hh = 0; hh < 4; ++hh) { const float sv = valid ? sc[hh] : -1e30f; const float mn = fmaxf(m[hh], wave_max(sv));
        const float p = valid ? ex2(sv - mn) : 0.f; const float al = ex2(m[hh] - mn);
        l[hh] = l[hh] * al + wave_sum(p); acc[hh] *= al; m[hh] = mn; pv[hh] = p; }
    if (do_pv) {
#pragma unroll
        for (int jj = 0; jj < 64; ++jj) {
#pragma unroll
            for (int hh = 0; hh < 4; ++hh) acc[hh] += __int_as_float(__builtin_amdgcn_readlane(__float_as_int(pv[hh]), jj)) * vv[jj]; }
    }
}
constexpr int SL_A = 0, SL_E = 272, SL_SC = 544, SL_SEL = 816, SL_WM = 832, SL_WL = 928, SL_WACC = 1024, SL_PW = 1024 + 6144, SL_END = SL_PW + 8 * 320;
constexpr int SW_MX = 832, SW_LS = 960, SW_OP = 1088, SW_PT = SW_OP + 8 * 256, SW_END = SW_PT + 128;
__device__ __forceinline__ void nsa_sample_wg(const Frame& F, const int tid, const int lane, const int wave, int r, int g, LAS float* L) {
    const int rr = r - MP, bsm = rr / TS, t = rr - bsm * TS;
    const int* pt = F.ptab + bsm * NPG;
    const int fr = lane & 15, Q = lane >> 4, hq = fr & 3;
    bf16x8 qf[2];
#pragma unroll
    for (int ks = 0; ks < 2; ++ks) qf[ks] = *(const bf16x8*)(F.QR + (size_t)r * 512 + (g * 4 + hq) * 64 + 32 * ks + 8 * Q);
    float g0 = 0.f, g1 = 0.f, g2 = 0.f, oc_ = 0.f, ow_ = 0.f;
    if (tid < 256) { const int hh = tid >> 6, d = tid & 63; const float* gp_ = F.GATES + (size_t)r * 24 + (g * 4 + hh) * 3; g0 = gp_[0]; g1 = gp_[1]; g2 = gp_[2];
        oc_ = F.OCS[(size_t)rr * 512 + (g * 4 + hh) * 64 + d]; ow_ = F.OWS[(size_t)rr * 512 + (g * 4 + hh) * 64 + d]; }
    if (tid >= 384) ((LAS int*)(L + SW_PT))[tid - 384] = pt[tid - 384];
    if (tid < 260) { const int s = tid; const float im = F.IMPS[((size_t)rr * 2 + g) * 272 + (s < 257 ? s : 256)];
        L[SL_SC + s] = s >= 257 ? -3e38f : (((s == 0) | (s >= 255)) ? 1e4f : im); }
    __syncthreads();
    if (tid < 257) { const int s = tid; const float my = L[SL_SC + s]; int cnt = 0;
        for (int s4 = 0; s4 < 65; ++s4) { const f32x4 o = *(LAS f32x4*)(L + SL_SC + 4 * s4);
#pragma unroll
            for (int e = 0; e < 4; ++e) cnt += ((o[e] > my) | ((o[e] == my) & (4 * s4 + e < s))) ? 1 : 0; }
        if (cnt < 16) ((LAS int*)(L + SL_SEL))[cnt] = s; }
    __syncthreads();
    const int s0 = __builtin_amdgcn_readfirstlane(((LAS int*)(L + SL_SEL))[2 * wave]), s1 = __builtin_amdgcn_readfirstlane(((LAS int*)(L + SL_SEL))[2 * wave + 1]);
    f32x4 S[2][2][2];
#pragma unroll
    for (int kb = 0; kb < 2; ++kb) { const int s = kb ? s1 : s0;
        if (s < 256) { const float* base = F.cache_slc + ((size_t)__builtin_amdgcn_readfirstlane(((LAS int*)(L + SW_PT))[s >> 1]) * PAGE + (s & 1) * 64) * 256 + g * 64 + 8 * Q;
#pragma unroll
            for (int hf = 0; hf < 2; ++hf)
#pragma unroll
                for (int sub = 0; sub < 2; ++sub) { const f32x4* kp = (const f32x4*)(base + (size_t)(32 * hf + 16 * sub + fr) * 256); const f32x4 a0 = kp[0], a1 = kp[1], b0 = kp[8], b1 = kp[9];
                    v4u w0, w1; w0.x = pkbf(a0.x, a0.y); w0.y = pkbf(a0.z, a0.w); w0.z = pkbf(a1.x, a1.y); w0.w = pkbf(a1.z, a1.w); w1.x = pkbf(b0.x, b0.y); w1.y = pkbf(b0.z, b0.w); w1.z = pkbf(b1.x, b1.y); w1.w = pkbf(b1.z, b1.w);
                    f32x4 a = (f32x4){0.f, 0.f, 0.f, 0.f}; a = __builtin_amdgcn_mfma_f32_16x16x32_bf16(__builtin_bit_cast(bf16x8, w0), qf[0], a, 0, 0, 0); a = __builtin_amdgcn_mfma_f32_16x16x32_bf16(__builtin_bit_cast(bf16x8, w1), qf[1], a, 0, 0, 0);
                    S[kb][hf][sub] = a; } }
        else {
#pragma unroll
            for (int hf = 0; hf < 2; ++hf)
#pragma unroll
                for (int sub = 0; sub < 2; ++sub) { const int jn = 32 * hf + 16 * sub + fr; const bf16* kp = F.KVS + (size_t)(MP + bsm * TS + (jn < TS ? jn : TS - 1)) * 256 + g * 64 + 8 * Q;
                    f32x4 a = (f32x4){0.f, 0.f, 0.f, 0.f}; a = __builtin_amdgcn_mfma_f32_16x16x32_bf16(*(const bf16x8*)kp, qf[0], a, 0, 0, 0); a = __builtin_amdgcn_mfma_f32_16x16x32_bf16(*(const bf16x8*)(kp + 32), qf[1], a, 0, 0, 0);
#pragma unroll
                    for (int rg = 0; rg < 4; ++rg) a[rg] = (32 * hf + 16 * sub + 4 * Q + rg <= t) ? a[rg] : NEG_BIG;
                    S[kb][hf][sub] = a; } } }
    float vr[2][2][4][8];
#pragma unroll
    for (int kb = 0; kb < 2; ++kb) { const int s = kb ? s1 : s0;
        if (s < 256) { const float* base = F.cache_slc + ((size_t)__builtin_amdgcn_readfirstlane(((LAS int*)(L + SW_PT))[s >> 1]) * PAGE + (s & 1) * 64) * 256 + 128 + g * 64 + fr;
#pragma unroll
            for (int hf = 0; hf < 2; ++hf)
#pragma unroll
                for (int dt = 0; dt < 4; ++dt)
#pragma unroll
                    for (int i = 0; i < 8; ++i) vr[kb][hf][dt][i] = base[(size_t)(32 * hf + (i >> 2) * 16 + 4 * Q + (i & 3)) * 256 + 16 * dt]; }
        else {
#pragma unroll
            for (int hf = 0; hf < 2; ++hf)
#pragma unroll
                for (int dt = 0; dt < 4; ++dt)
#pragma unroll
                    for (int i = 0; i < 8; ++i) { const int kk = 32 * hf + (i >> 2) * 16 + 4 * Q + (i & 3); vr[kb][hf][dt][i] = bf2f(F.KVS[(size_t)(MP + bsm * TS + (kk < TS ? kk : TS - 1)) * 256 + 128 + g * 64 + 16 * dt + fr]); } } }
    { float m_ = M_INIT;
#pragma unroll
        for (int kb = 0; kb < 2; ++kb)
#pragma unroll
            for (int hf = 0; hf < 2; ++hf)
#pragma unroll
                for (int sub = 0; sub < 2; ++sub)
#pragma unroll
                    for (int rg = 0; rg < 4; ++rg) m_ = fmaxf(m_, S[kb][hf][sub][rg]);
        m_ = qmax4(m_); float l_ = 0.f;
#pragma unroll
        for (int kb = 0; kb < 2; ++kb)
#pragma unroll
            for (int hf = 0; hf < 2; ++hf)
#pragma unroll
                for (int sub = 0; sub < 2; ++sub)
#pragma unroll
                    for (int rg = 0; rg < 4; ++rg) l_ += ex2(S[kb][hf][sub][rg] - m_);
        l_ = qsum4(l_);
        if (Q == 0) { L[SW_MX + wave * 16 + fr] = m_; L[SW_LS + wave * 16 + fr] = l_; } }
    __syncthreads();
    float Mx = M_INIT;
#pragma unroll
    for (int w = 0; w < 8; ++w) Mx = fmaxf(Mx, L[SW_MX + w * 16 + fr]);
    f32x4 O[4];
#pragma unroll
    for (int dt = 0; dt < 4; ++dt) O[dt] = (f32x4){0.f, 0.f, 0.f, 0.f};
#pragma unroll
    for (int kb = 0; kb < 2; ++kb)
#pragma unroll
        for (int hf = 0; hf < 2; ++hf) { float p[2][4];
#pragma unroll
            for (int sub = 0; sub < 2; ++sub)
#pragma unroll
                for (int rg = 0; rg < 4; ++rg) p[sub][rg] = ex2(S[kb][hf][sub][rg] - Mx);
            v4u w; w.x = pkbf(p[0][0], p[0][1]); w.y = pkbf(p[0][2], p[0][3]); w.z = pkbf(p[1][0], p[1][1]); w.w = pkbf(p[1][2], p[1][3]); const bf16x8 pf = __builtin_bit_cast(bf16x8, w);
#pragma unroll
            for (int dt = 0; dt < 4; ++dt) { const float (&v8)[8] = vr[kb][hf][dt];
                v4u u; u.x = pkbf(v8[0], v8[1]); u.y = pkbf(v8[2], v8[3]); u.z = pkbf(v8[4], v8[5]); u.w = pkbf(v8[6], v8[7]);
                O[dt] = __builtin_amdgcn_mfma_f32_16x16x32_bf16(__builtin_bit_cast(bf16x8, u), pf, O[dt], 0, 0, 0); } }
    if (fr < 4) {
#pragma unroll
        for (int dt = 0; dt < 4; ++dt)
#pragma unroll
            for (int rg = 0; rg < 4; ++rg) L[SW_OP + wave * 256 + (16 * dt + 4 * Q + rg) * 4 + fr] = O[dt][rg]; }
    __syncthreads();
    if (tid < 256) { const int hh = tid >> 6, d = tid & 63; float M = M_INIT;
#pragma unroll
        for (int w = 0; w < 8; ++w) M = fmaxf(M, L[SW_MX + w * 16 + hh]);
        float Ls = 0.f, ob = 0.f;
#pragma unroll
        for (int w = 0; w < 8; ++w) { Ls += L[SW_LS + w * 16 + hh] * ex2(L[SW_MX + w * 16 + hh] - M); ob += L[SW_OP + w * 256 + d * 4 + hh]; }
        const float o = g0 * oc_ + g1 * ob / fmaxf(Ls, 1e-30f) + g2 * ow_;
        F.OA[(size_t)r * 512 + (g * 4 + hh) * 64 + d] = (bf16)f2bf(o); }
    __syncthreads();
}

constexpr int SC_WMX = 0, SC_WLS = 256, SC_MT = 512, SC_LT = 544, SC_A = 576, SC_E = SC_A + 8 * 272, SC_OP = SC_E + 8 * 272, SC_END = SC_OP + 8 * 2048;
__device__ __forceinline__ void nsa_sample_cmp(const Frame& F, int b, int g, const int tid, const int lane, const int wave, LAS float* L) {
    const int fr = lane & 15, Q = lane >> 4, tok = fr & 7, hsel = fr >> 3, crb = crow_base(NBAT + b), kb0 = 128 * wave;
    bf16x8 qf[2][2];
#pragma unroll
    for (int j = 0; j < 2; ++j)
#pragma unroll
        for (int ks = 0; ks < 2; ++ks) qf[j][ks] = *(const bf16x8*)(F.QR + (size_t)(MP + b * TS + tok) * 512 + (g * 4 + 2 * j + hsel) * 64 + 32 * ks + 8 * Q);
    const bf16* kp = F.KC + ((size_t)g * CROWS + crb + kb0 + fr) * 64 + 8 * Q;
    f32x4 S[4][2][2];
#pragma unroll
    for (int st = 0; st < 4; ++st)
#pragma unroll
        for (int sub = 0; sub < 2; ++sub) { const bf16x8 k0 = *(const bf16x8*)(kp + (size_t)(st * 32 + sub * 16) * 64), k1 = *(const bf16x8*)(kp + (size_t)(st * 32 + sub * 16) * 64 + 32);
#pragma unroll
            for (int j = 0; j < 2; ++j) { f32x4 a = (f32x4){0.f, 0.f, 0.f, 0.f}; a = __builtin_amdgcn_mfma_f32_16x16x32_bf16(k0, qf[j][0], a, 0, 0, 0); a = __builtin_amdgcn_mfma_f32_16x16x32_bf16(k1, qf[j][1], a, 0, 0, 0);
#pragma unroll
                for (int rg = 0; rg < 4; ++rg) if (kb0 + st * 32 + sub * 16 + 4 * Q + rg > 1022) a[rg] = NEG_BIG;
                S[st][sub][j] = a; } }
    float mx[2], ls[2];
#pragma unroll
    for (int j = 0; j < 2; ++j) { float m_ = NEG_BIG;
#pragma unroll
        for (int st = 0; st < 4; ++st)
#pragma unroll
            for (int sub = 0; sub < 2; ++sub)
#pragma unroll
                for (int rg = 0; rg < 4; ++rg) m_ = fmaxf(m_, S[st][sub][j][rg]);
        m_ = qmax4(m_); float l_ = 0.f;
#pragma unroll
        for (int st = 0; st < 4; ++st)
#pragma unroll
            for (int sub = 0; sub < 2; ++sub)
#pragma unroll
                for (int rg = 0; rg < 4; ++rg) l_ += ex2(S[st][sub][j][rg] - m_);
        l_ = qsum4(l_); mx[j] = m_; ls[j] = l_;
        if (Q == 0) { L[SC_WMX + (wave * 2 + j) * 16 + fr] = m_; L[SC_WLS + (wave * 2 + j) * 16 + fr] = l_; } }
    __syncthreads();
    float M[2], invl[2];
#pragma unroll
    for (int j = 0; j < 2; ++j) { float m_ = NEG_BIG;
#pragma unroll
        for (int w = 0; w < 8; ++w) m_ = fmaxf(m_, L[SC_WMX + (w * 2 + j) * 16 + fr]);
        float l_ = 0.f;
#pragma unroll
        for (int w = 0; w < 8; ++w) l_ += L[SC_WLS + (w * 2 + j) * 16 + fr] * ex2(L[SC_WMX + (w * 2 + j) * 16 + fr] - m_);
        M[j] = m_; invl[j] = 1.f / fmaxf(l_, 1e-30f);
        if (wave == 0 && Q == 0) L[SC_LT + j * 16 + fr] = invl[j]; }
    f32x4 O[2][4];
#pragma unroll
    for (int j = 0; j < 2; ++j)
#pragma unroll
        for (int dt = 0; dt < 4; ++dt) O[j][dt] = (f32x4){0.f, 0.f, 0.f, 0.f};
    const bf16* vp = F.VCT + ((size_t)g * 64 + fr) * CROWS + crb + kb0 + 4 * Q;
#pragma unroll
    for (int st = 0; st < 4; ++st) { bf16x8 pf[2]; float p[2][2][4];
#pragma unroll
        for (int j = 0; j < 2; ++j) {
#pragma unroll
            for (int sub = 0; sub < 2; ++sub)
#pragma unroll
                for (int rg = 0; rg < 4; ++rg) p[j][sub][rg] = ex2(S[st][sub][j][rg] - M[j]);
            v4u w; w.x = pkbf(p[j][0][0], p[j][0][1]); w.y = pkbf(p[j][0][2], p[j][0][3]); w.z = pkbf(p[j][1][0], p[j][1][1]); w.w = pkbf(p[j][1][2], p[j][1][3]); pf[j] = __builtin_bit_cast(bf16x8, w); }
#pragma unroll
        for (int sub = 0; sub < 2; ++sub) { float a = 0.f, e = 0.f;
#pragma unroll
            for (int j = 0; j < 2; ++j) { a += ((p[j][sub][0] + p[j][sub][1]) + (p[j][sub][2] + p[j][sub][3])) * invl[j]; e += p[j][sub][3] * invl[j]; }
            a += __shfl_xor(a, 8); e += __shfl_xor(e, 8);
            const int s_ = (kb0 + 32 * st + 16 * sub) / 4 + Q;
            if (hsel == 0) { L[SC_A + tok * 272 + s_] = a; L[SC_E + tok * 272 + s_] = e; } }
#pragma unroll
        for (int dt = 0; dt < 4; ++dt) { const v2u lo = *(const v2u*)(vp + (size_t)dt * 16 * CROWS + st * 32), hi = *(const v2u*)(vp + (size_t)dt * 16 * CROWS + st * 32 + 16);
            v4u w; w.x = lo.x; w.y = lo.y; w.z = hi.x; w.w = hi.y; const bf16x8 vf = __builtin_bit_cast(bf16x8, w);
#pragma unroll
            for (int j = 0; j < 2; ++j) O[j][dt] = __builtin_amdgcn_mfma_f32_16x16x32_bf16(vf, pf[j], O[j][dt], 0, 0, 0); } }
#pragma unroll
    for (int j = 0; j < 2; ++j)
#pragma unroll
        for (int dt = 0; dt < 4; ++dt)
#pragma unroll
            for (int rg = 0; rg < 4; ++rg) L[SC_OP + wave * 2048 + (16 * dt + 4 * Q + rg) * 32 + 16 * j + fr] = O[j][dt][rg];
    __syncthreads();
#pragma unroll
    for (int i = 0; i < 4; ++i) { const int idx = tid + 512 * i, d = idx >> 5, col = idx & 31; float o = 0.f;
#pragma unroll
        for (int w = 0; w < 8; ++w) o += L[SC_OP + w * 2048 + idx];
        const int tk = col & 7, hd = 2 * (col >> 4) + ((col >> 3) & 1);
        F.OCS[(size_t)(b * TS + tk) * 512 + (g * 4 + hd) * 64 + d] = o * L[SC_LT + col]; }
    for (int i = tid; i < 8 * 257; i += NWAVES * 64) { const int tk = i / 257, s_ = i % 257;
        F.IMPS[((size_t)(b * TS + tk) * 2 + g) * 272 + s_] = (s_ < 256 ? L[SC_A + tk * 272 + s_] : 0.f) + (s_ > 0 ? L[SC_E + tk * 272 + s_ - 1] : 0.f); }
    __syncthreads();
}

__device__ __forceinline__ void nsa_sample_win(const Frame& F, int b, int g, const int tid, const int lane, const int wave, LAS float* L) {
    const int fr = lane & 15, Q = lane >> 4, tok = fr & 7, hsel = fr >> 3;
    bf16x8 qf[2][2];
#pragma unroll
    for (int j = 0; j < 2; ++j)
#pragma unroll
        for (int ks = 0; ks < 2; ++ks) qf[j][ks] = *(const bf16x8*)(F.QR + (size_t)(MP + b * TS + tok) * 512 + (g * 4 + 2 * j + hsel) * 64 + 32 * ks + 8 * Q);
    const float* swb = F.st_win + (size_t)b * 512 * 256;
    f32x4 S[3][2][2];
#pragma unroll
    for (int k = 0; k < 3; ++k) { const int st = wave + 8 * k;
#pragma unroll
        for (int sub = 0; sub < 2; ++sub)
#pragma unroll
            for (int j = 0; j < 2; ++j) S[k][sub][j] = (f32x4){NEG_BIG, NEG_BIG, NEG_BIG, NEG_BIG};
        if (st < 17) {
#pragma unroll
            for (int sub = 0; sub < 2; ++sub) { bf16x8 k0, k1;
                if (st < 16) { const f32x4* kp = (const f32x4*)(swb + (size_t)(32 * st + 16 * sub + fr) * 256 + g * 64 + 8 * Q); const f32x4 a0 = kp[0], a1 = kp[1], b0 = kp[8], b1 = kp[9];
                    v4u w0, w1; w0.x = pkbf(a0.x, a0.y); w0.y = pkbf(a0.z, a0.w); w0.z = pkbf(a1.x, a1.y); w0.w = pkbf(a1.z, a1.w); w1.x = pkbf(b0.x, b0.y); w1.y = pkbf(b0.z, b0.w); w1.z = pkbf(b1.x, b1.y); w1.w = pkbf(b1.z, b1.w);
                    k0 = __builtin_bit_cast(bf16x8, w0); k1 = __builtin_bit_cast(bf16x8, w1); }
                else { const int jn = 16 * sub + fr; const bf16* kp = F.KVW + (size_t)(MP + b * TS + (jn < TS ? jn : TS - 1)) * 256 + g * 64 + 8 * Q; k0 = *(const bf16x8*)kp; k1 = *(const bf16x8*)(kp + 32); }
#pragma unroll
                for (int j = 0; j < 2; ++j) { f32x4 a = (f32x4){0.f, 0.f, 0.f, 0.f}; a = __builtin_amdgcn_mfma_f32_16x16x32_bf16(k0, qf[j][0], a, 0, 0, 0); a = __builtin_amdgcn_mfma_f32_16x16x32_bf16(k1, qf[j][1], a, 0, 0, 0);
#pragma unroll
                    for (int rg = 0; rg < 4; ++rg) { const int kk = 16 * sub + 4 * Q + rg; const bool ok = st < 16 ? (32 * st + kk >= tok + 1) : (kk <= tok); a[rg] = ok ? a[rg] : NEG_BIG; }
                    S[k][sub][j] = a; } } } }
    float Mx[2], invl[2];
#pragma unroll
    for (int j = 0; j < 2; ++j) { float m_ = NEG_BIG;
#pragma unroll
        for (int k = 0; k < 3; ++k)
#pragma unroll
            for (int sub = 0; sub < 2; ++sub)
#pragma unroll
                for (int rg = 0; rg < 4; ++rg) m_ = fmaxf(m_, S[k][sub][j][rg]);
        m_ = fmaxf(qmax4(m_), M_INIT); float l_ = 0.f;
#pragma unroll
        for (int k = 0; k < 3; ++k)
#pragma unroll
            for (int sub = 0; sub < 2; ++sub)
#pragma unroll
                for (int rg = 0; rg < 4; ++rg) l_ += ex2(S[k][sub][j][rg] - m_);
        l_ = qsum4(l_);
        if (Q == 0) { L[SC_WMX + (wave * 2 + j) * 16 + fr] = m_; L[SC_WLS + (wave * 2 + j) * 16 + fr] = l_; } }
    __syncthreads();
#pragma unroll
    for (int j = 0; j < 2; ++j) { float m_ = M_INIT;
#pragma unroll
        for (int w = 0; w < 8; ++w) m_ = fmaxf(m_, L[SC_WMX + (w * 2 + j) * 16 + fr]);
        float l_ = 0.f;
#pragma unroll
        for (int w = 0; w < 8; ++w) l_ += L[SC_WLS + (w * 2 + j) * 16 + fr] * ex2(L[SC_WMX + (w * 2 + j) * 16 + fr] - m_);
        Mx[j] = m_; invl[j] = 1.f / fmaxf(l_, 1e-30f);
        if (wave == 0 && Q == 0) L[SC_LT + j * 16 + fr] = invl[j]; }
    f32x4 O[2][4];
#pragma unroll
    for (int j = 0; j < 2; ++j)
#pragma unroll
        for (int dt = 0; dt < 4; ++dt) O[j][dt] = (f32x4){0.f, 0.f, 0.f, 0.f};
#pragma unroll
    for (int k = 0; k < 3; ++k) { const int st = wave + 8 * k;
        if (st < 17) { bf16x8 pf[2];
#pragma unroll
            for (int j = 0; j < 2; ++j) { float p[2][4];
#pragma unroll
                for (int sub = 0; sub < 2; ++sub)
#pragma unroll
                    for (int rg = 0; rg < 4; ++rg) p[sub][rg] = ex2(S[k][sub][j][rg] - Mx[j]);
                v4u w; w.x = pkbf(p[0][0], p[0][1]); w.y = pkbf(p[0][2], p[0][3]); w.z = pkbf(p[1][0], p[1][1]); w.w = pkbf(p[1][2], p[1][3]); pf[j] = __builtin_bit_cast(bf16x8, w); }
#pragma unroll
            for (int dt = 0; dt < 4; ++dt) { float v8[8];
#pragma unroll
                for (int i = 0; i < 8; ++i) { const int kk = (i >> 2) * 16 + 4 * Q + (i & 3);
                    if (st < 16) v8[i] = swb[(size_t)(32 * st + kk) * 256 + 128 + g * 64 + 16 * dt + fr];
                    else v8[i] = bf2f(F.KVW[(size_t)(MP + b * TS + (kk < TS ? kk : TS - 1)) * 256 + 128 + g * 64 + 16 * dt + fr]); }
                v4u w; w.x = pkbf(v8[0], v8[1]); w.y = pkbf(v8[2], v8[3]); w.z = pkbf(v8[4], v8[5]); w.w = pkbf(v8[6], v8[7]); const bf16x8 vf = __builtin_bit_cast(bf16x8, w);
#pragma unroll
                for (int j = 0; j < 2; ++j) O[j][dt] = __builtin_amdgcn_mfma_f32_16x16x32_bf16(vf, pf[j], O[j][dt], 0, 0, 0); } } }
#pragma unroll
    for (int j = 0; j < 2; ++j)
#pragma unroll
        for (int dt = 0; dt < 4; ++dt)
#pragma unroll
            for (int rg = 0; rg < 4; ++rg) L[SC_OP + wave * 2048 + (16 * dt + 4 * Q + rg) * 32 + 16 * j + fr] = O[j][dt][rg];
    __syncthreads();
#pragma unroll
    for (int i = 0; i < 4; ++i) { const int idx = tid + 512 * i, d = idx >> 5, col = idx & 31; float o = 0.f;
#pragma unroll
        for (int w = 0; w < 8; ++w) o += L[SC_OP + w * 2048 + idx];
        const int tk = col & 7, hd = 2 * (col >> 4) + ((col >> 3) & 1);
        F.OWS[(size_t)(b * TS + tk) * 512 + (g * 4 + hd) * 64 + d] = o * L[SC_LT + col]; }
    __syncthreads();
}

constexpr int NW_KBUF = 0, NW_VBUF = 16384, NW_UNI = 32768, NW_OACC = 33024, NW_END = NW_OACC + 65536;
static_assert(NW_END <= 131072, "nsa_wg LDS map");
__device__ __forceinline__ int nw_kaddr(int key, int c) { return (key >> 1) * 256 + ((((key & 1) * 8 + c) ^ ((key >> 1) & 15)) * 16); }
__device__ __forceinline__ int nw_vaddr(int d, int q) { return d * 64 + ((q ^ ((d >> 2) & 3)) * 16); }
struct NwStage { const bf16* src0; int mul; int w0, w1; bool kthr; };
struct NwReg { v4u a, b; };
__device__ __forceinline__ void nw_load(NwReg& r, const NwStage& st, int kb) { r.a = *(const v4u*)(st.src0 + (size_t)kb * st.mul); r.b = *(const v4u*)(st.src0 + (size_t)(kb + 32) * st.mul); }
__device__ __forceinline__ void nw_write(LAS unsigned char* L, int buf, const NwStage& st, const NwReg& r) {
    if (st.kthr) { *(LAS v4u*)(L + NW_KBUF + buf * 8192 + st.w0) = r.a; *(LAS v4u*)(L + NW_KBUF + buf * 8192 + 4096 + st.w0) = r.b; }
    else { *(LAS v2u*)(L + NW_VBUF + buf * 8192 + st.w0) = (v2u){r.a.x, r.a.y}; *(LAS v2u*)(L + NW_VBUF + buf * 8192 + st.w1) = (v2u){r.a.z, r.a.w};
           *(LAS v2u*)(L + NW_VBUF + buf * 8192 + 4096 + st.w0) = (v2u){r.b.x, r.b.y}; *(LAS v2u*)(L + NW_VBUF + buf * 8192 + 4096 + st.w1) = (v2u){r.b.z, r.b.w}; }
}
#define NW_BAR() do { asm volatile("s_waitcnt lgkmcnt(0)" ::: "memory"); __builtin_amdgcn_s_barrier(); asm volatile("" ::: "memory"); } while (0)
template <int MODE, int VAR>
__device__ __forceinline__ void nw_compute(LAS unsigned char* L, int buf, int kb0_, unsigned long long selm, int t, int tlast, int cvis,
                                           const bf16x8 (&qf)[2][2], const int (&kro)[2][2], const int (&vro)[4], float (&m)[2], float (&l)[2], f32x4 (&O)[2][4],
                                           const float (&invl)[2], LAS float* impw, float& eprev, int fr, int Q, int lane) {
#pragma unroll
      for (int hs = 0; hs < 2; ++hs) { const int kbh = kb0_ + 32 * hs;
        const bool active = MODE == 0 ? (kbh <= (tlast - 31) >> 4) : (kbh <= tlast);
        if (active) { const int kb = kbh;
            const LAS unsigned char* kbp = L + NW_KBUF + buf * 8192 + hs * 4096; const LAS unsigned char* vbp = L + NW_VBUF + buf * 8192 + hs * 4096;
            f32x4 S[2][2];
            __builtin_amdgcn_s_setprio(1);
#pragma unroll
            for (int sub = 0; sub < 2; ++sub) { const bf16x8 k0 = *(const LAS bf16x8*)(kbp + kro[sub][0]), k1 = *(const LAS bf16x8*)(kbp + kro[sub][1]);
#pragma unroll
                for (int h = 0; h < 2; ++h) { const float ini = (MODE != 0 && VAR == 0) ? -m[h] : 0.f; f32x4 a = (f32x4){ini, ini, ini, ini}; a = __builtin_amdgcn_mfma_f32_16x16x32_bf16(k0, qf[h][0], a, 0, 0, 0); a = __builtin_amdgcn_mfma_f32_16x16x32_bf16(k1, qf[h][1], a, 0, 0, 0); S[sub][h] = a; } }
            __builtin_amdgcn_s_setprio(0);
            const bool mine = MODE == 1 ? (bool)((selm >> (kb >> 6)) & 1ull) : true;
            const int tfirst = tlast - 15;
            const bool nomask = MODE == 0 ? (kb + 31 <= (tfirst - 31) >> 4) : (MODE == 1 ? (__all(mine) && kb + 31 <= tfirst) : (kb + 31 <= tfirst && kb + 512 > tlast));
            if (!nomask) {
#pragma unroll
            for (int sub = 0; sub < 2; ++sub)
#pragma unroll
                for (int rg = 0; rg < 4; ++rg) { const int kp = kb + sub * 16 + 4 * Q + rg;
                    const bool ok = MODE == 0 ? (kp <= cvis) : (MODE == 1 ? (mine & (kp <= t)) : ((kp <= t) & (kp + 512 > t)));
#pragma unroll
                    for (int h = 0; h < 2; ++h) S[sub][h][rg] = ok ? S[sub][h][rg] : NEG_BIG; }
            }
            if (VAR == 0) {
                bf16x8 pf[2];
#pragma unroll
                for (int h = 0; h < 2; ++h) { const f32x4 a = S[0][h], b = S[1][h];
                    float mn;
                    if (MODE == 0) { const float mx = qmax4(fmaxf(fmaxf(fmaxf(a[0], a[1]), fmaxf(a[2], a[3])), fmaxf(fmaxf(b[0], b[1]), fmaxf(b[2], b[3]))));
                        mn = fmaxf(m[h], mx); const float al = ex2(m[h] - mn); m[h] = mn; l[h] *= al;
#pragma unroll
                        for (int dt = 0; dt < 4; ++dt) O[h][dt] = O[h][dt] * al; }
                    else mn = 0.f;
                    const float p0 = ex2(a[0] - mn), p1 = ex2(a[1] - mn), p2 = ex2(a[2] - mn), p3 = ex2(a[3] - mn), p4 = ex2(b[0] - mn), p5 = ex2(b[1] - mn), p6 = ex2(b[2] - mn), p7 = ex2(b[3] - mn);
                    l[h] += ((p0 + p1) + (p2 + p3)) + ((p4 + p5) + (p6 + p7));
                    v4u w; w.x = pkbf(p0, p1); w.y = pkbf(p2, p3); w.z = pkbf(p4, p5); w.w = pkbf(p6, p7); pf[h] = __builtin_bit_cast(bf16x8, w); }
                __builtin_amdgcn_s_setprio(1);
#pragma unroll
                for (int dt = 0; dt < 4; ++dt) { const bf16x8 vf = *(const LAS bf16x8*)(vbp + vro[dt]);
#pragma unroll
                    for (int h = 0; h < 2; ++h) O[h][dt] = __builtin_amdgcn_mfma_f32_16x16x32_bf16(vf, pf[h], O[h][dt], 0, 0, 0); }
                __builtin_amdgcn_s_setprio(0);
            } else {
#pragma unroll
                for (int sub = 0; sub < 2; ++sub) { float a = 0.f, e = 0.f;
#pragma unroll
                    for (int rg = 0; rg < 4; ++rg)
#pragma unroll
                        for (int h = 0; h < 2; ++h) { const float pn = ex2(S[sub][h][rg] - m[h]) * invl[h]; a += pn; if (rg == 3) e += pn; }
                    const float up1 = __shfl(e, (lane + 48) & 63), up0 = __shfl(eprev, (lane + 48) & 63);
                    const int s = (kb >> 2) + sub * 4 + Q;
                    impw[fr * 64 + ((s + fr) & 63)] = a + (Q == 0 ? up0 : up1);
                    eprev = e; }
            }
        }
      }
}
template <int MODE, int VAR>
__device__ __forceinline__ void nw_run(LAS unsigned char* L, const NwStage& st, int kb0, int lim, unsigned long long U, unsigned long long selm, int t, int tlast, int cvis,
                                       const bf16x8 (&qf)[2][2], const int (&kro)[2][2], const int (&vro)[4], float (&m)[2], float (&l)[2], f32x4 (&O)[2][4],
                                       const float (&invl)[2], LAS float* impw, int fr, int Q, int lane) {
    if (kb0 > lim) return;
    NwReg r0, r1; nw_load(r0, st, kb0); r1 = r0;
    nw_write(L, 0, st, r0);
    NW_BAR();
    float eprev = 0.f;
    int buf = 0, kb = kb0, kb1 = kb0 + 64;
    if (MODE == 1) { while (kb1 <= lim && !((U >> (kb1 >> 6)) & 1ull)) kb1 += 64; }
    if (kb1 <= lim) nw_load(r0, st, kb1);
#define NW_STEP(RW, RL) { \
        int kb2 = kb1 + 64; \
        if (MODE == 1) { while (kb2 <= lim && !((U >> (kb2 >> 6)) & 1ull)) kb2 += 64; } \
        if (kb2 <= lim) nw_load(RL, st, kb2); \
        nw_compute<MODE, VAR>(L, buf, kb, selm, t, tlast, cvis, qf, kro, vro, m, l, O, invl, impw, eprev, fr, Q, lane); \
        if (kb1 <= lim) nw_write(L, buf ^ 1, st, RW); \
        NW_BAR(); \
        buf ^= 1; kb = kb1; kb1 = kb2; }
#pragma unroll 1
    for (;;) { NW_STEP(r0, r1) if (kb > lim) break; NW_STEP(r1, r0) if (kb > lim) break; }
#undef NW_STEP
}
template <bool FIRST> __device__ __forceinline__ void nw_finish(LAS float* wo, int lane, const float* gp, int br, float mreset, float (&m)[2], float (&l)[2], f32x4 (&O)[2][4]) {
#pragma unroll
    for (int h = 0; h < 2; ++h) { const float sc = gp[h * 3 + br] / fmaxf(qsum4(l[h]), 1e-30f);
#pragma unroll
        for (int dt = 0; dt < 4; ++dt)
#pragma unroll
            for (int rg = 0; rg < 4; ++rg) { volatile LAS float* p = wo + ((h * 4 + dt) * 4 + rg) * 64 + lane; const float v = O[h][dt][rg] * sc; *p = FIRST ? v : *p + v; }
        m[h] = mreset; l[h] = 0.f;
#pragma unroll
        for (int dt = 0; dt < 4; ++dt) O[h][dt] = (f32x4){0.f, 0.f, 0.f, 0.f}; }
}
__device__ __forceinline__ void nsa_wg_tile(const Frame& F, const int tid, const int lane, const int wave, int b, int g, int tile, LAS unsigned char* L) {
    const int fr = lane & 15, Q = lane >> 4, tg = wave >> 1, hp = wave & 1;
    const int T0 = tile * 64, t0 = T0 + 16 * tg, t = t0 + fr, tlast = t0 + 15, cur = tile;
    const size_t row0 = (size_t)b * SEQ; const int crb = b * NCH_P;
    bf16x8 qf[2][2];
#pragma unroll
    for (int h = 0; h < 2; ++h)
#pragma unroll
        for (int ks = 0; ks < 2; ++ks) qf[h][ks] = *(const bf16x8*)(F.QR + (row0 + t) * 512 + (g * 4 + 2 * hp + h) * 64 + 32 * ks + 8 * Q);
    const float* gp = F.GATES + (row0 + t) * 24 + (g * 4 + 2 * hp) * 3;
    int kro[2][2], vro[4];
#pragma unroll
    for (int sub = 0; sub < 2; ++sub)
#pragma unroll
        for (int ks = 0; ks < 2; ++ks) kro[sub][ks] = nw_kaddr(16 * sub + fr, 4 * ks + Q);
#pragma unroll
    for (int dt = 0; dt < 4; ++dt) vro[dt] = nw_vaddr(16 * dt + fr, Q);
    NwStage sC, sS, sW; const bool kthr = tid < 256; const int sk = tid >> 3, sc8 = tid & 7, sd = (tid & 255) >> 2, sp = tid & 3;
    sC.kthr = sS.kthr = sW.kthr = kthr;
    sC.w0 = sS.w0 = sW.w0 = kthr ? nw_kaddr(sk, sc8) : nw_vaddr(sd, 2 * (sp & 1)) + 8 * (sp >> 1);
    sC.w1 = sS.w1 = sW.w1 = nw_vaddr(sd, 2 * (sp & 1) + 1) + 8 * (sp >> 1);
    if (kthr) { sC.src0 = F.KC + ((size_t)g * CROWS + crb + sk) * 64 + 8 * sc8; sC.mul = 64;
                sS.src0 = F.KVS + (row0 + sk) * 256 + g * 64 + 8 * sc8; sS.mul = 256; sW.src0 = F.KVW + (row0 + sk) * 256 + g * 64 + 8 * sc8; sW.mul = 256; }
    else { sC.src0 = F.VCT + ((size_t)g * 64 + sd) * CROWS + crb + 8 * sp; sC.mul = 1;
           sS.src0 = F.VTS + ((size_t)(b * 2 + g) * 64 + sd) * SEQ + 8 * sp; sS.mul = 1; sW.src0 = F.VTW + ((size_t)(b * 2 + g) * 64 + sd) * SEQ + 8 * sp; sW.mul = 1; }
    LAS float* wo = (LAS float*)(L + NW_OACC + wave * 8192);
    LAS float* impw = (LAS float*)(L + NW_OACC + wave * 8192);
    float m[2] = {M_INIT, M_INIT}, l[2] = {0.f, 0.f}, invl[2] = {0.f, 0.f};
    f32x4 O[2][4];
#pragma unroll
    for (int h = 0; h < 2; ++h)
#pragma unroll
        for (int dt = 0; dt < 4; ++dt) O[h][dt] = (f32x4){0.f, 0.f, 0.f, 0.f};
    const int cvis = (t - 31) >> 4;
    const int clim = ((T0 + 63 - 31) >> 4) & ~63;
    nw_run<0, 0>(L, sC, 0, clim, 0ull, 0ull, t, tlast, cvis, qf, kro, vro, m, l, O, invl, impw, fr, Q, lane);
    unsigned long long selmask = ~0ull;
    if (cur >= 16) {
#pragma unroll
        for (int h = 0; h < 2; ++h) invl[h] = 1.f / fmaxf(qsum4(l[h]), 1e-30f);
        float mk[2] = {m[0], m[1]};
        nw_run<0, 1>(L, sC, 0, clim, 0ull, 0ull, t, tlast, cvis, qf, kro, vro, mk, l, O, invl, impw, fr, Q, lane);
        const LAS float* i0 = (const LAS float*)(L + NW_OACC + (tg * 2) * 8192); const LAS float* i1 = i0 + 2048;
        unsigned bits = 0;
#pragma unroll 1
        for (int half = 0; half < 2; ++half) {
            float my[8]; int cnt[8];
#pragma unroll
            for (int i = 0; i < 8; ++i) { const int s = 16 * Q + 8 * half + i; const bool forced = (s == 0) | (s == cur) | (s == cur - 1); const int a = fr * 64 + ((s + fr) & 63);
                my[i] = forced ? 1e4f : (s <= cur ? i0[a] + i1[a] : -1.f); cnt[i] = 0; }
#pragma unroll 1
            for (int s2 = 0; s2 <= cur; ++s2) { const bool forced2 = (s2 == 0) | (s2 >= cur - 1); const int a = fr * 64 + ((s2 + fr) & 63); const float o = forced2 ? 1e4f : i0[a] + i1[a];
#pragma unroll
                for (int i = 0; i < 8; ++i) cnt[i] += ((o > my[i]) | ((o == my[i]) & (s2 < 16 * Q + 8 * half + i))) ? 1 : 0; }
#pragma unroll
            for (int i = 0; i < 8; ++i) bits |= (cnt[i] < 16 ? 1u : 0u) << (8 * half + i);
        }
        unsigned lo = Q == 0 ? bits : (Q == 1 ? bits << 16 : 0u), hi = Q == 2 ? bits : (Q == 3 ? bits << 16 : 0u);
        lo |= __shfl_xor(lo, 16); lo |= __shfl_xor(lo, 32); hi |= __shfl_xor(hi, 16); hi |= __shfl_xor(hi, 32);
        selmask = ((unsigned long long)hi << 32) | lo;
    }
    unsigned ulo = (unsigned)selmask, uhi = (unsigned)(selmask >> 32);
#pragma unroll
    for (int o = 1; o < 16; o <<= 1) { ulo |= __shfl_xor(ulo, o); uhi |= __shfl_xor(uhi, o); }
    if (lane == 0) { ((LAS unsigned*)(L + NW_UNI))[wave * 2] = ulo; ((LAS unsigned*)(L + NW_UNI))[wave * 2 + 1] = uhi; }
    NW_BAR();
    unsigned long long U = 0ull;
#pragma unroll
    for (int w = 0; w < 8; ++w) U |= ((unsigned long long)((LAS unsigned*)(L + NW_UNI))[w * 2 + 1] << 32) | ((LAS unsigned*)(L + NW_UNI))[w * 2];
    U = ((unsigned long long)(unsigned)__builtin_amdgcn_readfirstlane((unsigned)(U >> 32)) << 32) | (unsigned)__builtin_amdgcn_readfirstlane((unsigned)U);
    const float m0 = F.M0[0];
    nw_finish<true>(wo, lane, gp, 0, m0, m, l, O);
    nw_run<1, 0>(L, sS, 0, T0 + 63, U, selmask, t, tlast, cvis, qf, kro, vro, m, l, O, invl, impw, fr, Q, lane);
    nw_finish<false>(wo, lane, gp, 1, m0, m, l, O);
    nw_run<2, 0>(L, sW, (T0 - 511 > 0 ? T0 - 511 : 0) & ~63, T0 + 63, 0ull, 0ull, t, tlast, cvis, qf, kro, vro, m, l, O, invl, impw, fr, Q, lane);
    nw_finish<false>(wo, lane, gp, 2, m0, m, l, O);
#pragma unroll
    for (int h = 0; h < 2; ++h)
#pragma unroll
        for (int dt = 0; dt < 4; ++dt) { volatile LAS float* p = wo + ((h * 4 + dt) * 4) * 64 + lane; v2u w; w.x = pk2(p[0], p[64]); w.y = pk2(p[128], p[192]);
            *(v2u*)(F.OA + (row0 + t) * 512 + (g * 4 + 2 * hp + h) * 64 + 16 * dt + 4 * Q) = w; }
    NW_BAR();
}

struct EpiSBranchA { float* T1; const bf16* Z; __device__ __forceinline__ void operator()(int row, int col, float v) const { T1[(size_t)row * DM + col] = sigm(bf2f(Z[(size_t)row * DINP + ZMG + col])) * v; } };
struct EpiSBranchB { const float* T1; bf16* MB; const bf16* Z; __device__ __forceinline__ void operator()(int row, int col, float v) const { MB[(size_t)row * DM + col] = (bf16)f2bf(T1[(size_t)row * DM + col] + sigm(bf2f(Z[(size_t)row * DINP + ZMG + DM + col])) * v); } };
struct EpiSRes { const float* base; float* out; __device__ __forceinline__ void operator()(int row, int col, float v) const { out[(size_t)row * DM + col] = base[(size_t)row * DM + col] + v; } };
template <int K, class EpiS> __device__ __forceinline__ void small_gemm(const Frame& F, const bf16* A, const bf16* Bt, const EpiS& E, const int tid, const int lane, const int wave) {
    constexpr int KW = K / 8;
    static_assert(KW % 32 == 0, "small_gemm: K/8 must be a multiple of 32");
    LAS float* red = (LAS float*)F.lds;
    const int fr = lane & 15, Q = lane >> 4;
    for (int task = F.vcu; task < 256; task += F.G) {
        const int rb = task >> 6, cb = task & 63;
        f32x4 acc[4];
#pragma unroll
        for (int mt = 0; mt < 4; ++mt) acc[mt] = (f32x4){0.f, 0.f, 0.f, 0.f};
        const bf16* ap = A + (size_t)(MP + 64 * rb + fr) * K + wave * KW + 8 * Q;
        const bf16* bp = Bt + (size_t)(16 * cb + fr) * K + wave * KW + 8 * Q;
#pragma unroll
        for (int ks = 0; ks < KW / 32; ++ks) { const bf16x8 B = *(const bf16x8*)(bp + 32 * ks);
#pragma unroll
            for (int mt = 0; mt < 4; ++mt) { const bf16x8 Af = *(const bf16x8*)(ap + (size_t)mt * 16 * K + 32 * ks); acc[mt] = __builtin_amdgcn_mfma_f32_16x16x32_bf16(Af, B, acc[mt], 0, 0, 0); } }
#pragma unroll
        for (int mt = 0; mt < 4; ++mt)
#pragma unroll
            for (int rg = 0; rg < 4; ++rg) red[(wave * 64 + 16 * mt + 4 * Q + rg) * 16 + fr] = acc[mt][rg];
        __syncthreads();
        for (int e = tid; e < 1024; e += NWAVES * 64) { float s = 0.f;
#pragma unroll
            for (int w = 0; w < 8; ++w) s += red[w * 1024 + e];
            E(MP + 64 * rb + (e >> 4), 16 * cb + (e & 15), s); }
        __syncthreads();
    }
}

__device__ __forceinline__ void small_gemm_rows(const Frame& F, const bf16* A, const bf16* Bt, const int tid, const int lane, const int wave) {
    constexpr int K = DM, KW = K / 8;
    LAS float* red = (LAS float*)F.lds;
    const int fr = lane & 15, Q = lane >> 4;
    for (int task = F.vcu; task < 256; task += F.G) {
        const int rb = task >> 4, cb = task & 15;
        f32x4 acc[4];
#pragma unroll
        for (int nt = 0; nt < 4; ++nt) acc[nt] = (f32x4){0.f, 0.f, 0.f, 0.f};
        const bf16* ap = A + (size_t)(MP + 16 * rb + fr) * K + wave * KW + 8 * Q;
        const bf16* bp = Bt + (size_t)(64 * cb + fr) * K + wave * KW + 8 * Q;
#pragma unroll
        for (int ks = 0; ks < KW / 32; ++ks) { const bf16x8 Af = *(const bf16x8*)(ap + 32 * ks);
#pragma unroll
            for (int nt = 0; nt < 4; ++nt) { const bf16x8 B = *(const bf16x8*)(bp + (size_t)nt * 16 * K + 32 * ks); acc[nt] = __builtin_amdgcn_mfma_f32_16x16x32_bf16(Af, B, acc[nt], 0, 0, 0); } }
#pragma unroll
        for (int nt = 0; nt < 4; ++nt)
#pragma unroll
            for (int rg = 0; rg < 4; ++rg) red[(wave * 16 + 4 * Q + rg) * 64 + 16 * nt + fr] = acc[nt][rg];
        __syncthreads();
#pragma unroll
        for (int i = 0; i < 2; ++i) { const int e = tid + i * NWAVES * 64, row = e >> 6, col = e & 63; float s = 0.f;
#pragma unroll
            for (int w = 0; w < 8; ++w) s += red[w * 1024 + e];
            const int grow = MP + 16 * rb + row, gcol = 64 * cb + col;
            const float x1 = F.xs[(size_t)(grow - MP) * DM + gcol] + s; F.X1[(size_t)grow * DM + gcol] = x1; F.H[(size_t)grow * DM + gcol] = (bf16)f2bf(x1 * F.ffn_g[gcol]);
            const float ss = wave_sum(x1 * x1); if (lane == 0) F.SSP[(size_t)grow * 16 + cb] = ss; }
        __syncthreads();
    }
}

#ifndef MK_ONE_LAUNCH
#define MK_ONE_LAUNCH 0
#endif
constexpr int N_PHASES = 12;
struct Args { const float* in[24]; float* out; unsigned char* ws; int ph_lo, ph_hi; };
__global__ void __launch_bounds__(NWAVES * 64, 2) fwd(Args args) {
    extern __shared__ __attribute__((aligned(16))) unsigned char lds[];
    Frame F;
    F.lds = (LAS unsigned char*)lds;
    F.tid = threadIdx.x; F.lane = F.tid & 63; F.wave = __builtin_amdgcn_readfirstlane(F.tid >> 6);
    F.G = gridDim.x; { const int bx = blockIdx.x; F.vcu = (F.G % 8 == 0) ? (bx % 8) * (F.G / 8) + bx / 8 : bx; }
    unsigned char* ws = args.ws;
    F.xp = args.in[0]; F.xs = args.in[1]; F.cache_cmp = args.in[2]; F.cache_slc = args.in[3]; F.ptab = (const int*)args.in[4]; F.st_win = args.in[5]; F.st_hgrn = args.in[6]; F.st_conv = args.in[7];
    F.attn_g = args.in[8]; F.w_in = args.in[9]; F.q_g = args.in[10]; F.k_g = args.in[11]; F.pos_emb = args.in[12]; F.cmp_w1 = args.in[13]; F.cmp_w2 = args.in[14]; F.lb_logits = args.in[15];
    F.hgrn_g = args.in[16]; F.w_branch = args.in[17]; F.w_out = args.in[18]; F.ffn_g = args.in[19]; F.ffn_w_in = args.in[20]; F.conv_w = args.in[21]; F.conv_b = args.in[22]; F.ffn_w_out = args.in[23];
    F.out = args.out;
    F.WIN = (bf16*)(ws + WS_WIN); F.WBA = (bf16*)(ws + WS_WBA); F.WBB = (bf16*)(ws + WS_WBB); F.WOUT = (bf16*)(ws + WS_WOUT); F.WFIN = (bf16*)(ws + WS_WFIN); F.WFOUT = (bf16*)(ws + WS_WFOUT); F.W1T = (bf16*)(ws + WS_W1T);
    F.H = (bf16*)(ws + WS_H); F.Z = (bf16*)(ws + WS_Z); F.QR = (bf16*)(ws + WS_QR); F.KVC = (bf16*)(ws + WS_KVC); F.KVS = (bf16*)(ws + WS_KVS); F.KVW = (bf16*)(ws + WS_KVW);
    F.KC = (bf16*)(ws + WS_KC); F.VC = (bf16*)(ws + WS_VC); F.VCT = (bf16*)(ws + WS_VCT); F.VTS = (bf16*)(ws + WS_VTS); F.VTW = (bf16*)(ws + WS_VTW); F.SP = (bf16*)(ws + WS_SP); F.QI = (bf16*)(ws + WS_QI); F.OA = (bf16*)(ws + WS_OA); F.OB = (bf16*)(ws + WS_OB); F.MB = (bf16*)(ws + WS_MB); F.GB = (bf16*)(ws + WS_G);
    F.ROPE = (float*)(ws + WS_ROPE); F.LB = (float*)(ws + WS_LB); F.CBIAS = (float*)(ws + WS_CBIAS); F.M0 = (float*)(ws + WS_M0); F.RAW = (float*)(ws + WS_RAW); F.HALO = (float*)(ws + WS_HALO); F.SSP = (float*)(ws + WS_SSP); F.OCS = (float*)(ws + WS_OCS); F.IMPS = (float*)(ws + WS_IMPS); F.OWS = (float*)(ws + WS_OWS); F.GATES = (float*)(ws + WS_GATES); F.PBUF = (float*)(ws + WS_PBUF); F.U = (float*)(ws + WS_U); F.OI = (float*)(ws + WS_OI);
    F.DEC = (float*)(ws + WS_DEC); F.T1 = (float*)(ws + WS_T1); F.X1 = (float*)(ws + WS_X1);
    for (int u = F.tid; u < (LDS_BYTES - LDSCTL_OFF) / 4; u += NWAVES * 64) ((LAS unsigned*)(F.lds + LDSCTL_OFF))[u] = 0u;
    __syncthreads();
    volatile LAS unsigned* MISC = (volatile LAS unsigned*)(F.lds + MISC_OFF);
    unsigned* barw = (unsigned*)(ws + WS_CTL) + CW_BAR;
    XcdBarrier bar; bar.bar = barw; bar.x = 0; bar.st = nullptr;
    if (MK_ONE_LAUNCH) bar = xcd_barrier_post(barw, MISC + 8);
    const int lo = args.ph_lo, hi = args.ph_hi;
#define IN(k) (lo <= (k) && (k) < hi)
#ifndef DOUBLE_MASK
#define DOUBLE_MASK 0
#endif
#define XDONE_SIGNAL(n_) do { if (MK_ONE_LAUNCH) { asm volatile("s_waitcnt vmcnt(0)" ::: "memory"); __syncthreads(); \
    if (F.tid == 0) { __builtin_amdgcn_fence(__ATOMIC_RELEASE, "agent"); asm volatile("s_waitcnt vmcnt(0)" ::: "memory"); (void)xb_add(&barw[CW_XDONE - CW_BAR], (n_)); } } } while (0)
#define DBL(k) (((DOUBLE_MASK) >> (k)) & 1)
#define SEAM(k) do { if (MK_ONE_LAUNCH && IN(k) && IN((k) + 1)) { REFRESH(); xcd_barrier(bar, F.tid); if (DBL(20)) { REFRESH(); xcd_barrier(bar, F.tid); } } } while (0)
#define REFRESH() do { int l_ = (int)__builtin_amdgcn_mbcnt_hi(~0u, __builtin_amdgcn_mbcnt_lo(~0u, 0u)); asm volatile("" : "+v"(l_)); F.lane = l_; F.tid = F.wave * 64 + l_; } while (0)
    const int gw = F.vcu * NWAVES + F.wave, NGW = F.G * NWAVES;
    LAS unsigned char* ring = F.lds + RING_OFF;

    if (IN(0)) { for (int rep_ = 0; rep_ < 1 + DBL(0); ++rep_) { REFRESH(); p0_prologue(F); } SEAM(0); }
    if (IN(1)) { for (int rep_ = 0; rep_ < 1 + DBL(1); ++rep_) { REFRESH();
        pg8::Gemm g{F.H, F.WIN, MT, DINP, DM}; pg8::StaticOrder S; S.init(MT, DINP, F.G, (int)blockIdx.x);
        pg8::EpiBf16<0> E{F.Z, DINP, nullptr, 0, 0, 1.f};
        if (((F.vcu >> 5) & 1) == 0) { for (int r3_ = 0; r3_ < 1 + DBL(24); ++r3_) for (int task = F.vcu; task < 512; task += F.G) { REFRESH(); cmp_gemm_wg2(F, task, F.tid, F.lane, F.wave); } __syncthreads(); REFRESH(); }
        pg8::gemm_phase<pg8::EpiBf16<0>, pg8::StaticOrder, true, true>(ring, g, S, E, F.tid);
        if (((F.vcu >> 5) & 1) == 1) { __syncthreads(); for (int r3_ = 0; r3_ < 1 + DBL(24); ++r3_) for (int task = F.vcu; task < 512; task += F.G) { REFRESH(); cmp_gemm_wg2(F, task, F.tid, F.lane, F.wave); } __syncthreads(); }
        } SEAM(1);
    }
    if (IN(2)) { for (int rep_ = 0; rep_ < 1 + DBL(2); ++rep_) { REFRESH(); p2_features(F); } SEAM(2); }
    if (IN(3)) { for (int rep_ = 0; rep_ < 1 + DBL(3); ++rep_) { REFRESH();
        for (int r2_ = 0; r2_ < 1 + DBL(15); ++r2_) for (int task = F.vcu; task < 1024; task += F.G) { REFRESH(); hgrn_a_task(F, task); }
        REFRESH();
        for (int task = gw; task < 2048; task += NGW) cmp_gemm_task(F, task, F.lane);
        } SEAM(3);
    }
    if (IN(4)) { for (int rep_ = 0; rep_ < 1 + DBL(4); ++rep_) { REFRESH();
        for (int r2_ = 0; r2_ < 1 + DBL(17); ++r2_) hgrn_scan(F);
        for (int r2_ = 0; r2_ < 1 + DBL(18); ++r2_) { if (NGW == 2048) cmp_tail_mfma(F, gw, F.lane); else for (int run = gw; run < 128 + 4096; run += NGW) cmp_tail_run(F, run, F.lane); }
        } SEAM(4);
    }
    if (IN(5)) { for (int rep_ = 0; rep_ < 1 + DBL(5); ++rep_) { REFRESH();
        { const bool late_ = MK_ONE_LAUNCH && F.G == 256 && F.vcu >= 64 && (F.vcu & 1); const int grp_ = F.vcu & 1;
#pragma unroll 1
          for (int step_ = 0; step_ < 5; ++step_) {
            const int kind_ = !late_ ? (step_ == 0 ? 0 : (step_ == 1 ? 1 : (step_ == 2 ? (grp_ == 0 ? 3 : 4) : (step_ == 3 ? 2 : (grp_ == 1 ? 3 : 4)))))
                                     : (step_ == 0 ? 1 : (step_ == 1 ? 0 : (step_ == 2 ? 4 : (step_ == 3 ? 2 : 3))));
            if (kind_ == 0) {
            if (F.G == 256) {
                if (F.vcu < 64) { REFRESH(); nsa_sample_cmp(F, F.vcu >> 1, F.vcu & 1, F.tid, F.lane, F.wave, (LAS float*)ring); REFRESH(); nsa_sample_win(F, F.vcu >> 1, F.vcu & 1, F.tid, F.lane, F.wave, (LAS float*)ring); XDONE_SIGNAL(1u); }
                const int i_ = F.vcu - 64, nt_ = F.vcu < 64 ? 2 : (F.vcu < 128 ? 6 : 5);
                for (int k_ = 0; k_ < nt_; ++k_) { const int task = F.vcu < 64 ? F.vcu + 64 * k_ : (k_ < 5 ? 128 + i_ + 192 * k_ : 1088 + i_); REFRESH(); if (task < 1024) hgrn_c_task(F, task); else hgrn_sample_task(F, task - 1024); }
            } else {
                for (int id = F.vcu; id < 64; id += F.G) { REFRESH(); nsa_sample_cmp(F, id >> 1, id & 1, F.tid, F.lane, F.wave, (LAS float*)ring); REFRESH(); nsa_sample_win(F, id >> 1, id & 1, F.tid, F.lane, F.wave, (LAS float*)ring); XDONE_SIGNAL(1u); }
                for (int task = F.vcu; task < 1024 + 128; task += F.G) { REFRESH(); if (task < 1024) hgrn_c_task(F, task); else hgrn_sample_task(F, task - 1024); }
            }
            } else if (kind_ == 1 || kind_ == 2) {
                for (int task = F.vcu; task < 256; task += F.G) { const int bg = task >> 5, jj = task & 31;
                    REFRESH(); nsa_wg_tile(F, F.tid, F.lane, F.wave, bg >> 1, bg & 1, kind_ == 1 ? 63 - jj : jj, ring); }
            } else if (kind_ == 3) {
                if (MK_ONE_LAUNCH) { if (F.tid == 0) { XB_SPIN(xb_ld(&barw[CW_XDONE - CW_BAR]) < 64u, barw); __builtin_amdgcn_fence(__ATOMIC_ACQUIRE, "agent"); asm volatile("s_waitcnt vmcnt(0)" ::: "memory"); } __syncthreads(); }
                for (int id = F.vcu; id < 2 * MS; id += F.G) { REFRESH(); nsa_sample_wg(F, F.tid, F.lane, F.wave, MP + (id >> 1), id & 1, (LAS float*)ring); }
            }
            __syncthreads(); REFRESH(); } }
        } SEAM(5);
    }
    if (IN(6)) { for (int rep_ = 0; rep_ < 1 + DBL(6); ++rep_) { REFRESH();
        { const bool sf_ = MK_ONE_LAUNCH && (F.vcu & 1);
#pragma unroll 1
          for (int part_ = 0; part_ < 2; ++part_) {
            if ((part_ == 0) == sf_) { REFRESH();
                small_gemm<512>(F, F.OA, F.WBA, EpiSBranchA{F.T1, F.Z}, F.tid, F.lane, F.wave);
                small_gemm<512>(F, F.OB, F.WBB, EpiSBranchB{F.T1, F.MB, F.Z}, F.tid, F.lane, F.wave); }
            else {
                { pg8::Gemm g{F.OA, F.WBA, MP, DM, 512}; pg8::StaticOrder S; S.init(MP, DM, F.G, (int)blockIdx.x);
                  pg8::EpiBranch<0> E{(bf16*)F.T1, F.MB, F.Z, DINP, ZMG, DM};
                  pg8::gemm_phase<pg8::EpiBranch<0>, pg8::StaticOrder, true, true>(ring, g, S, E, F.tid); }
                { pg8::Gemm g{F.OB, F.WBB, MP, DM, 512}; pg8::StaticOrder S; S.init(MP, DM, F.G, (int)blockIdx.x);
                  pg8::EpiBranch<1> E{(bf16*)F.T1, F.MB, F.Z, DINP, ZMG + DM, DM};
                  pg8::gemm_phase<pg8::EpiBranch<1>, pg8::StaticOrder, true, true>(ring, g, S, E, F.tid); } }
            __syncthreads(); REFRESH(); } }
        } SEAM(6);
    }
    if (IN(7)) { for (int rep_ = 0; rep_ < 1 + DBL(7); ++rep_) { REFRESH();
        pg8::Gemm g{F.MB, F.WOUT, MP, DM, DM}; pg8::StaticOrder S; S.init(MP, DM, F.G, (int)blockIdx.x);
        pg8::EpiResNorm E{F.xp, F.X1, F.H, F.ffn_g, F.SSP, DM};
        { const bool sf_ = MK_ONE_LAUNCH && (F.vcu & 1);
#pragma unroll 1
          for (int part_ = 0; part_ < 2; ++part_) {
            if ((part_ == 0) == sf_) { REFRESH(); small_gemm_rows(F, F.MB, F.WOUT, F.tid, F.lane, F.wave); }
            else pg8::gemm_phase<pg8::EpiResNorm, pg8::StaticOrder, true, true>(ring, g, S, E, F.tid);
            __syncthreads(); REFRESH(); } }
        } if (MK_ONE_LAUNCH && IN(7) && IN(9)) { REFRESH(); xcd_barrier(bar, F.tid); }
    }
    if (IN(9)) { for (int rep_ = 0; rep_ < 1 + DBL(9); ++rep_) { REFRESH();
        pg8::Gemm g{F.H, F.WFIN, MT, DFF2, DM}; pg8::StaticOrder S; S.init(MT, DFF2, F.G, (int)blockIdx.x);
        LAS int* SLOT = (LAS int*)(F.lds + LDSCTL_OFF + 1024); LAS float* RSL = (LAS float*)(F.lds + LDSCTL_OFF + 2048); LAS float* CWL = (LAS float*)(F.lds + LDSCTL_OFF + 8192);
#pragma unroll
        for (int i = 0; i < 6; ++i) { int upm = 0, upn = 0; const bool has = pg8::static_unit(MT / 256, DFF2 / 256, F.G, (int)blockIdx.x, i, upm, upn);
            if (has && F.tid < 256) { const f32x4* sp = (const f32x4*)(F.SSP + ((size_t)upm * 256 + F.tid) * 16); const f32x4 s4 = (sp[0] + sp[1]) + (sp[2] + sp[3]);
                RSL[i * 256 + F.tid] = rsqrtf(((s4[0] + s4[1]) + (s4[2] + s4[3])) * (1.f / 1024.f) + EPS); }
            if (has) { const int q = F.tid >> 7, cc = F.tid & 127; CWL[i * 512 + q * 128 + cc] = q == 0 ? F.conv_b[upn * 128 + cc] : F.conv_w[(size_t)(q - 1) * DFF + upn * 128 + cc]; }
            if (has && F.tid == 0) { SLOT[upm] = i; SLOT[128 + upn] = i; } }
        __syncthreads();
        pg8::EpiFfn E{F.GB, RSL, SLOT, CWL, F.RAW, F.HALO, MP, DFF};
        pg8::gemm_phase<pg8::EpiFfn, pg8::StaticOrder, true, true>(ring, g, S, E, F.tid);
        } SEAM(9);
    }
    if (IN(10)) { for (int rep_ = 0; rep_ < 1 + DBL(10); ++rep_) { REFRESH(); p10_fix(F); } SEAM(10); }
    if (IN(11)) { for (int rep_ = 0; rep_ < 1 + DBL(11); ++rep_) { REFRESH();
        pg8::Gemm g{F.GB, F.WFOUT, MP, DM, DFF}; pg8::StaticOrder S; S.init(MP, DM, F.G, (int)blockIdx.x);
        pg8::EpiRes E{F.X1, F.X1 + (size_t)MP * DM, F.out + O_YP, DM, MP};
        { const bool sf_ = MK_ONE_LAUNCH && (F.vcu & 1);
#pragma unroll 1
          for (int part_ = 0; part_ < 2; ++part_) {
            if ((part_ == 0) == sf_) { REFRESH(); small_gemm<DFF>(F, F.GB, F.WFOUT, EpiSRes{F.X1, F.out + O_YP}, F.tid, F.lane, F.wave); }
            else pg8::gemm_phase<pg8::EpiRes, pg8::StaticOrder, true, true>(ring, g, S, E, F.tid);
            __syncthreads(); REFRESH(); } }
    } }
#undef IN
#undef SEAM
#undef REFRESH
}

extern "C" void kernel_launch(void* const* d_in, const int* in_sizes, int n_in, void* d_out, int out_size, void* d_ws, size_t ws_size, hipStream_t stream) {
    static int grid = 0;
    if (grid == 0) {
        if (n_in != 24 || out_size != (int)O_END || ws_size < WS_END) { fprintf(stderr, "kernel_launch: unexpected sizes n_in %d out %d ws %zu\n", n_in, out_size, ws_size); grid = -1; return; }
        int dev = 0, cus = 0;
        if (hipGetDevice(&dev) != hipSuccess || hipDeviceGetAttribute(&cus, hipDeviceAttributeMultiprocessorCount, dev) != hipSuccess) { grid = -1; return; }
        if (hipFuncSetAttribute((const void*)fwd, hipFuncAttributeMaxDynamicSharedMemorySize, LDS_BYTES) != hipSuccess) { fprintf(stderr, "kernel_launch: hipFuncSetAttribute failed\n"); grid = -1; return; }
        int per_cu = 0;
        if (hipOccupancyMaxActiveBlocksPerMultiprocessor(&per_cu, (const void*)fwd, NWAVES * 64, LDS_BYTES) != hipSuccess || per_cu < 1) fprintf(stderr, "kernel_launch: occupancy query says %d\n", per_cu);
        (void)hipGetLastError();
        grid = cus;
    }
    if (grid < 0) return;
    (void)hipMemsetAsync((char*)d_ws + WS_CTL, 0, CTL_ZERO_BYTES, stream);
    Args a{};
    for (int i = 0; i < 24; ++i) a.in[i] = (const float*)d_in[i];
    a.out = (float*)d_out; a.ws = (unsigned char*)d_ws;
#if MK_ONE_LAUNCH
    a.ph_lo = 0; a.ph_hi = N_PHASES;
    hipLaunchKernelGGL(fwd, dim3(grid), dim3(NWAVES * 64), LDS_BYTES, stream, a);
#else
    for (int ph = 0; ph < N_PHASES; ++ph) { a.ph_lo = ph; a.ph_hi = ph + 1; hipLaunchKernelGGL(fwd, dim3(grid), dim3(NWAVES * 64), LDS_BYTES, stream, a); }
#endif
}
```

Baseline: 1.237 ms.

## Deepen prefetch, batch stores, and rebalance sample NSA and HGRN work across CUs

Result: no change. 1.216 ms (-1.8%).

```diff
diff --git a/kernel.hip b/kernel.hip
--- a/kernel.hip
+++ b/kernel.hip
@@ -125,6 +125,8 @@
 __device__ __forceinline__ float dpp_shr2(float x) { return __int_as_float(__builtin_amdgcn_update_dpp(0, __float_as_int(x), 0x112, 0xf, 0xf, false)); }
 __device__ __forceinline__ float dpp_ror1(float x) { return __int_as_float(__builtin_amdgcn_update_dpp(0, __float_as_int(x), 0x121, 0xf, 0xf, false)); }
 __device__ __forceinline__ float dpp_ror2(float x) { return __int_as_float(__builtin_amdgcn_update_dpp(0, __float_as_int(x), 0x122, 0xf, 0xf, false)); }
+__device__ __forceinline__ float dpp_shr1_or(float old, float x) { return __int_as_float(__builtin_amdgcn_update_dpp(__float_as_int(old), __float_as_int(x), 0x111, 0xf, 0xf, false)); }
+__device__ __forceinline__ float dpp_shr2_or(float old, float x) { return __int_as_float(__builtin_amdgcn_update_dpp(__float_as_int(old), __float_as_int(x), 0x112, 0xf, 0xf, false)); }
 struct EpiResNorm {
     static constexpr bool PERM = true, AFTER_DRAIN = false;
     const float* base; float* out; bf16_t* Hn; const float* gain; float* SSP; int ldc;
@@ -173,16 +175,18 @@
                 const bool rawrow = smp ? ((fr & 7) < 2) : (m == 0 && fr < 2), halorow = smp ? ((fr & 7) >= 6) : (m == 3 && fr >= 14);
                 int ridx, hidx;
                 if (!smp) { const int blk = row >> 6; ridx = blk * 2 + fr; hidx = blk * 2 + (fr - 14); } else { const int rr = row - mp; ridx = 512 + (rr >> 3) * 2 + (fr & 7); hidx = 512 + (rr >> 3) * 2 + (fr & 7) - 6; }
+                f32x4 a0s[2], bbs[2]; u32x4 gw;
 #pragma unroll
                 for (int n = 0; n < 2; ++n) { const f32x4 a0 = acc[ai][0][m][n] * rs, bb = acc[ai][1][m][n] * rs; f32x4 g;
 #pragma unroll
-                    for (int j = 0; j < 4; ++j) { const float s1 = dpp_shr1(a0[j]), s2 = dpp_shr2(a0[j]), r1 = dpp_ror1(ap[n][j]), r2 = dpp_ror2(ap[n][j]);
-                        const float a1 = fr >= 1 ? s1 : r1, a2 = fr >= 2 ? s2 : r2;
+                    for (int j = 0; j < 4; ++j) { const float r1 = dpp_ror1(ap[n][j]), r2 = dpp_ror2(ap[n][j]);
+                        const float a1 = dpp_shr1_or(r1, a0[j]), a2 = dpp_shr2_or(r2, a0[j]);
                         const float cv = cb[n][j] + w0[n][j] * a2 + w1[n][j] * a1 + w2[n][j] * a0[j]; g[j] = cv * sigm(cv) * bb[j]; }
-                    if (rawrow) { *(f32x4*)(RAW + (size_t)ridx * 2 * dff + ca + 4 * n) = a0; *(f32x4*)(RAW + ((size_t)ridx * 2 + 1) * dff + ca + 4 * n) = bb; }
-                    else { u32x2 w; w.x = cvt_pk_bf16(g[0], g[1]); w.y = cvt_pk_bf16(g[2], g[3]); *(u32x2*)(G + (size_t)row * dff + ca + 4 * n) = w; }
-                    if (halorow) *(f32x4*)(HALO + (size_t)hidx * dff + ca + 4 * n) = a0;
-                    ap[n] = a0; } } }
+                    gw[2 * n] = cvt_pk_bf16(g[0], g[1]); gw[2 * n + 1] = cvt_pk_bf16(g[2], g[3]); a0s[n] = a0; bbs[n] = bb;
+                    ap[n] = a0; }
+                if (rawrow) { float* r0p = RAW + (size_t)ridx * 2 * dff + ca; *(f32x4*)r0p = a0s[0]; *(f32x4*)(r0p + 4) = a0s[1]; *(f32x4*)(r0p + dff) = bbs[0]; *(f32x4*)(r0p + dff + 4) = bbs[1]; }
+                else *(u32x4*)(G + (size_t)row * dff + ca) = gw;
+                if (halorow) { float* hp = HALO + (size_t)hidx * dff + ca; *(f32x4*)hp = a0s[0]; *(f32x4*)(hp + 4) = a0s[1]; } } }
     }
 };
 
@@ -536,17 +540,18 @@
     {
         const bool smp = rfirst >= MP;
         float vt[4][NR];
-        bf16 zv[2][21];
-#define P2_LOAD(i_) do { const bf16* z__ = F.Z + (size_t)(rfirst + (i_)) * DINP; _Pragma("unroll") for (int q__ = 0; q__ < 20; ++q__) zv[(i_) & 1][q__] = z__[q__ * 64 + lane]; zv[(i_) & 1][20] = z__[ZGA + (lane < 24 ? lane : 0)]; } while (0)
-        P2_LOAD(0);
+        bf16 zv[4][21];
+#define P2_LOAD(i_) do { const bf16* z__ = F.Z + (size_t)(rfirst + (i_)) * DINP; _Pragma("unroll") for (int q__ = 0; q__ < 20; ++q__) zv[(i_) & 3][q__] = z__[q__ * 64 + lane]; zv[(i_) & 3][20] = z__[ZGA + (lane < 24 ? lane : 0)]; } while (0)
+        P2_LOAD(0); if (NR > 1) P2_LOAD(1 % NR); if (NR > 2) P2_LOAD(2 % NR);
+        f32x2 csr[NR];
+#pragma unroll
+        for (int i = 0; i < NR; ++i) { const int r = rfirst + i; const int p = smp ? SEQ + ((r - MP) % TS) : (r % SEQ); csr[i] = ((const f32x2*)F.ROPE)[p * 32 + (lane & 31)]; }
 #pragma unroll
         for (int i = 0; i < NR; ++i) {
-            if (i + 1 < NR) P2_LOAD(i + 1);
+            if (i + 3 < NR) P2_LOAD(i + 3);
             const int r = rfirst + i, rr = r - MP;
-            const bf16* zrow = zv[i & 1];
-            const int p = smp ? SEQ + (rr % TS) : (r % SEQ);
-            const f32x2 cs = ((const f32x2*)F.ROPE)[p * 32 + (lane & 31)];
-            const float c = cs.x, s = cs.y;
+            const bf16* zrow = zv[i & 3];
+            const float c = csr[i].x, s = csr[i].y;
 #pragma unroll
             for (int hd = 0; hd < 8; ++hd) {
                 const float x = bf2f(zrow[hd]); const float ss = wave_sum(x * x);
@@ -684,7 +689,7 @@
     bf16* dst = (j == 0 ? F.KC : F.VC) + (size_t)g * CROWS * 64;
     bf16* dstT = F.VCT + (size_t)g * 64 * CROWS;
     const bool five = wl < 64;
-    f32x4 la[2][4], lc[2][4];
+    f32x4 la[4][4], lc[4][4];
 #define CM_TILE(i_) ((i_) < 4 ? 4 * wl + (i_) : 2048 + wl)
 #define CM_LOAD(s_, tile_) do { const int r__ = (tile_) * 16 + fr, r1__ = r__ + 1 < CROWS ? r__ + 1 : r__; const float* pa__ = pb + (size_t)r__ * 128 + 8 * Q; const float* pc__ = pb + (size_t)r1__ * 128 + 64 + 8 * Q; \
         _Pragma("unroll") for (int q = 0; q < 4; ++q) { la[s_][q] = *(const f32x4*)(pa__ + 32 * (q >> 1) + 4 * (q & 1)); lc[s_][q] = *(const f32x4*)(pc__ + 32 * (q >> 1) + 4 * (q & 1)); } } while (0)
@@ -698,12 +703,10 @@
             acc = __builtin_amdgcn_mfma_f32_16x16x32_bf16(Af[0], Bw[nt][0], acc, 0, 0, 0); acc = __builtin_amdgcn_mfma_f32_16x16x32_bf16(Af[1], Bw[nt][1], acc, 0, 0, 0); \
             _Pragma("unroll") for (int rg = 0; rg < 4; ++rg) { acc[rg] = keep[rg] ? acc[rg] : 0.f; dst[(size_t)(cr0 + rg) * 64 + 16 * nt + fr] = (bf16)f2bf(acc[rg]); } \
             if (j == 1) { v2u w__; w__.x = pkbf(acc[0], acc[1]); w__.y = pkbf(acc[2], acc[3]); *(v2u*)(dstT + (size_t)(16 * nt + fr) * CROWS + cr0) = w__; } } } while (0)
-    CM_LOAD(0, CM_TILE(0));
-    CM_LOAD(1, CM_TILE(1)); CM_STEP(0, CM_TILE(0));
-    CM_LOAD(0, CM_TILE(2)); CM_STEP(1, CM_TILE(1));
-    CM_LOAD(1, CM_TILE(3)); CM_STEP(0, CM_TILE(2));
+    CM_LOAD(0, CM_TILE(0)); CM_LOAD(1, CM_TILE(1)); CM_LOAD(2, CM_TILE(2)); CM_LOAD(3, CM_TILE(3));
+    CM_STEP(0, CM_TILE(0));
     if (five) CM_LOAD(0, CM_TILE(4));
-    CM_STEP(1, CM_TILE(3));
+    CM_STEP(1, CM_TILE(1)); CM_STEP(2, CM_TILE(2)); CM_STEP(3, CM_TILE(3));
     if (five) CM_STEP(0, CM_TILE(4));
 #undef CM_TILE
 #undef CM_LOAD
@@ -773,13 +776,13 @@
     for (int it = gt; it < 16 * 8192; it += NGT) {
         const int bh = it >> 13, e = it & 8191, k = e >> 6, v = (e & 63) * 2, b = bh >> 2, h = bh & 3;
         float s0 = 0.f, s1 = 0.f;
-        float d[2][8]; unsigned uw[2][8];
-#define HS_LOAD(s_, n0_) do { _Pragma("unroll") for (int j = 0; j < 8; ++j) { const int task = (b * 64 + (n0_) + j) * 4 + h; d[s_][j] = F.DEC[(size_t)task * 128 + k]; uw[s_][j] = *(const unsigned*)((const bf16*)F.U + ((size_t)task * 128 + k) * 128 + v); } } while (0)
-#define HS_STEP(s_, n0_) do { _Pragma("unroll") for (int j = 0; j < 8; ++j) { const int task = (b * 64 + (n0_) + j) * 4 + h; *(unsigned*)(F.SP + ((size_t)task * 128 + k) * 128 + v) = pkbf(s0, s1); \
+        float d[2][16]; unsigned uw[2][16];
+#define HS_LOAD(s_, n0_) do { _Pragma("unroll") for (int j = 0; j < 16; ++j) { const int task = (b * 64 + (n0_) + j) * 4 + h; d[s_][j] = F.DEC[(size_t)task * 128 + k]; uw[s_][j] = *(const unsigned*)((const bf16*)F.U + ((size_t)task * 128 + k) * 128 + v); } } while (0)
+#define HS_STEP(s_, n0_) do { _Pragma("unroll") for (int j = 0; j < 16; ++j) { const int task = (b * 64 + (n0_) + j) * 4 + h; *(unsigned*)(F.SP + ((size_t)task * 128 + k) * 128 + v) = pkbf(s0, s1); \
         s0 = d[s_][j] * s0 + bflo(uw[s_][j]); s1 = d[s_][j] * s1 + bfhi(uw[s_][j]); } } while (0)
         HS_LOAD(0, 0);
 #pragma unroll 1
-        for (int n0 = 0; n0 < 64; n0 += 16) { HS_LOAD(1, n0 + 8); HS_STEP(0, n0); if (n0 + 16 < 64) HS_LOAD(0, n0 + 16); HS_STEP(1, n0 + 8); }
+        for (int n0 = 0; n0 < 64; n0 += 32) { HS_LOAD(1, n0 + 16); HS_STEP(0, n0); if (n0 + 32 < 64) HS_LOAD(0, n0 + 32); HS_STEP(1, n0 + 16); }
 #undef HS_LOAD
 #undef HS_STEP
         *(f32x2*)(F.out + O_HP + ((size_t)bh * 128 + k) * 128 + v) = (f32x2){s0, s1};
@@ -790,47 +793,60 @@
     const int tid = F.tid, lane = F.lane, wave = F.wave;
     const int h = task & 3, bn = task >> 2, r0 = bn * 64;
     LAS bf16* ST = (LAS bf16*)(F.lds + HC_ST); LAS float* OL = (LAS float*)(F.lds + HC_OL);
-    { unsigned w[16];
-#pragma unroll
-      for (int i = 0; i < 16; ++i) { const int e = tid + 512 * i, k = e >> 6, v = (e & 63) * 2; w[i] = *(const unsigned*)(F.SP + ((size_t)task * 128 + k) * 128 + v); }
-#pragma unroll
-      for (int i = 0; i < 16; ++i) { const int e = tid + 512 * i, k = e >> 6, v = (e & 63) * 2; ST[v * HP + k] = (bf16)(w[i] & 0xffffu); ST[(v + 1) * HP + k] = (bf16)(w[i] >> 16); } }
-    __syncthreads();
     const int fr = lane & 15, Q = lane >> 4, mt = wave >> 1;
+    unsigned w[16];
+#pragma unroll
+    for (int i = 0; i < 16; ++i) { const int e = tid + 512 * i, k = e >> 6, v = (e & 63) * 2; w[i] = *(const unsigned*)(F.SP + ((size_t)task * 128 + k) * 128 + v); }
+    bf16x8 qa[4];
+#pragma unroll
+    for (int ks = 0; ks < 4; ++ks) qa[ks] = *(const bf16x8*)(F.QI + (size_t)(r0 + 16 * mt + fr) * 512 + h * 128 + 32 * ks + 8 * Q);
+    bf16 oi[4][4];
+#pragma unroll
+    for (int q = 0; q < 4; ++q)
+#pragma unroll
+        for (int rg = 0; rg < 4; ++rg) oi[q][rg] = ((const bf16*)F.OI)[(size_t)(r0 + 16 * mt + 4 * Q + rg) * 512 + h * 128 + 16 * (4 * (wave & 1) + q) + fr];
+    bf16 gz[8][2]; const float g0 = F.hgrn_g[lane], g1 = F.hgrn_g[64 + lane];
+#pragma unroll
+    for (int i = 0; i < 8; ++i) { const bf16* z = F.Z + (size_t)(r0 + wave * 8 + i) * DINP + ZGB + h * 128; gz[i][0] = z[lane]; gz[i][1] = z[64 + lane]; }
+#pragma unroll
+    for (int i = 0; i < 16; ++i) { const int e = tid + 512 * i, k = e >> 6, v = (e & 63) * 2; ST[v * HP + k] = (bf16)(w[i] & 0xffffu); ST[(v + 1) * HP + k] = (bf16)(w[i] >> 16); }
+    __syncthreads();
 #pragma unroll
     for (int q = 0; q < 4; ++q) { const int nt = 4 * (wave & 1) + q; f32x4 acc = (f32x4){0.f, 0.f, 0.f, 0.f};
 #pragma unroll
-        for (int ks = 0; ks < 4; ++ks) { const bf16x8 a = *(const bf16x8*)(F.QI + (size_t)(r0 + 16 * mt + fr) * 512 + h * 128 + 32 * ks + 8 * Q); const bf16x8 b = *(const LAS bf16x8*)(ST + (16 * nt + fr) * HP + 32 * ks + 8 * Q);
-            acc = __builtin_amdgcn_mfma_f32_16x16x32_bf16(a, b, acc, 0, 0, 0); }
-#pragma unroll
-        for (int rg = 0; rg < 4; ++rg) { const int t = 16 * mt + 4 * Q + rg, v = 16 * nt + fr; OL[t * OLP + v] = acc[rg] + bf2f(((const bf16*)F.OI)[(size_t)(r0 + t) * 512 + h * 128 + v]); } }
-    __syncthreads();
-    { bf16 gz[8][2]; const float g0 = F.hgrn_g[lane], g1 = F.hgrn_g[64 + lane];
-#pragma unroll
-      for (int i = 0; i < 8; ++i) { const bf16* z = F.Z + (size_t)(r0 + wave * 8 + i) * DINP + ZGB + h * 128; gz[i][0] = z[lane]; gz[i][1] = z[64 + lane]; }
-#pragma unroll
-      for (int i = 0; i < 8; ++i) { const int t = wave * 8 + i; const float x0 = OL[t * OLP + lane], x1 = OL[t * OLP + 64 + lane];
+        for (int ks = 0; ks < 4; ++ks) { const bf16x8 b = *(const LAS bf16x8*)(ST + (16 * nt + fr) * HP + 32 * ks + 8 * Q);
+            acc = __builtin_amdgcn_mfma_f32_16x16x32_bf16(qa[ks], b, acc, 0, 0, 0); }
+#pragma unroll
+        for (int rg = 0; rg < 4; ++rg) { const int t = 16 * mt + 4 * Q + rg, v = 16 * nt + fr; OL[t * OLP + v] = acc[rg] + bf2f(oi[q][rg]); } }
+    __syncthreads();
+#pragma unroll
+    for (int i = 0; i < 8; ++i) { const int t = wave * 8 + i; const float x0 = OL[t * OLP + lane], x1 = OL[t * OLP + 64 + lane];
         const float rs = rsqrtf(wave_sum(x0 * x0 + x1 * x1) * (1.f / 128.f) + EPS);
         bf16* ob = F.OB + (size_t)(r0 + t) * 512 + h * 128;
         ob[lane] = (bf16)f2bf(x0 * rs * g0 * silu(bf2f(gz[i][0])));
-        ob[64 + lane] = (bf16)f2bf(x1 * rs * g1 * silu(bf2f(gz[i][1]))); } }
+        ob[64 + lane] = (bf16)f2bf(x1 * rs * g1 * silu(bf2f(gz[i][1]))); }
     __syncthreads();
 }
 __device__ __forceinline__ void hgrn_sample_task(const Frame& F, int task) {
     const int tid = F.tid, b = task >> 2, h = task & 3, v = tid & 127, kq = tid >> 7;
-    LAS float* fL = (LAS float*)F.lds; LAS float* kL = fL + 128; LAS float* qL = fL + 256; LAS float* vL = fL + 384; LAS float* red = fL + 512;
+    LAS float* L0 = (LAS float*)F.lds;
     float S[32];
     const float* s0 = F.st_hgrn + ((size_t)(b * 4 + h) * 128 + kq * 32) * 128 + v;
 #pragma unroll
     for (int i = 0; i < 32; ++i) S[i] = s0[(size_t)i * 128];
-    bf16 zf[TS], zq[TS], zi[TS];
+    bf16 zf[TS], zq[TS], zi[TS], zg0[TS], zg1[TS];
+    float hg0 = 0.f, hg1 = 0.f;
     if (tid < 128) {
 #pragma unroll
         for (int t = 0; t < TS; ++t) { const bf16* z = F.Z + (size_t)(MP + b * TS + t) * DINP + h * 128; zf[t] = z[ZFB + tid]; zq[t] = z[ZQB + tid]; zi[t] = z[ZIB + tid]; } }
+    if (tid < 64) { hg0 = F.hgrn_g[tid]; hg1 = F.hgrn_g[64 + tid];
+#pragma unroll
+        for (int t = 0; t < TS; ++t) { const bf16* z = F.Z + (size_t)(MP + b * TS + t) * DINP + h * 128; zg0[t] = z[ZGB + tid]; zg1[t] = z[ZGB + 64 + tid]; } }
     const float lbk = F.LB[h * 128 + (tid & 127)];
 #pragma unroll
     for (int t = 0; t < TS; ++t) {
-        const int r = MP + b * TS + t; const bf16* z = F.Z + (size_t)r * DINP + h * 128;
+        const int r = MP + b * TS + t;
+        LAS float* fL = L0 + (t & 1) * 1024; LAS float* kL = fL + 128; LAS float* qL = fL + 256; LAS float* vL = fL + 384; LAS float* red = fL + 512;
         if (tid < 128) { const float fz = bf2f(zf[t]);
             fL[tid] = lbk + (1.f - lbk) * sigm(fz); kL[tid] = (1.f - lbk) * sigm(-fz); qL[tid] = silu(bf2f(zq[t])); vL[tid] = bf2f(zi[t]); }
         __syncthreads();
@@ -842,10 +858,10 @@
         if (tid < 64) { const float o0 = (red[tid] + red[128 + tid]) + (red[256 + tid] + red[384 + tid]); const float o1 = (red[64 + tid] + red[192 + tid]) + (red[320 + tid] + red[448 + tid]);
             const float rs = rsqrtf(wave_sum(o0 * o0 + o1 * o1) * (1.f / 128.f) + EPS);
             bf16* ob = F.OB + (size_t)r * 512 + h * 128;
-            ob[tid] = (bf16)f2bf(o0 * rs * F.hgrn_g[tid] * silu(bf2f(z[ZGB + tid])));
-            ob[64 + tid] = (bf16)f2bf(o1 * rs * F.hgrn_g[64 + tid] * silu(bf2f(z[ZGB + 64 + tid]))); }
-        __syncthreads();
-    }
+            ob[tid] = (bf16)f2bf(o0 * rs * hg0 * silu(bf2f(zg0[t])));
+            ob[64 + tid] = (bf16)f2bf(o1 * rs * hg1 * silu(bf2f(zg1[t]))); }
+    }
+    __syncthreads();
     float* so = F.out + O_HS + ((size_t)(b * 4 + h) * 128 + kq * 32) * 128 + v;
 #pragma unroll
     for (int i = 0; i < 32; ++i) so[(size_t)i * 128] = S[i];
@@ -963,31 +979,51 @@
 }
 constexpr int SL_A = 0, SL_E = 272, SL_SC = 544, SL_SEL = 816, SL_WM = 832, SL_WL = 928, SL_WACC = 1024, SL_PW = 1024 + 6144, SL_END = SL_PW + 8 * 320;
 constexpr int SW_MX = 832, SW_LS = 960, SW_OP = 1088, SW_PT = SW_OP + 8 * 256, SW_END = SW_PT + 128;
-__device__ __forceinline__ void nsa_sample_wg(const Frame& F, const int tid, const int lane, const int wave, int r, int g, LAS float* L) {
+constexpr int SLOT_STRIDE = 4096;
+__device__ __forceinline__ void nsa_sample_topk2(const Frame& F, const int tid, int rA, int rB, int g, LAS float* L) {
+    const int slot = tid >> 8, s = tid & 255, r = slot ? rB : rA, rr = r - MP, bsm = rr / TS;
+    LAS float* Ls = L + slot * SLOT_STRIDE;
+    { const float im = F.IMPS[((size_t)rr * 2 + g) * 272 + s]; Ls[SL_SC + s] = ((s == 0) | (s == 255)) ? -3e38f : im; }
+    if (s < NPG) ((LAS int*)(Ls + SW_PT))[s] = F.ptab[bsm * NPG + s];
+    __syncthreads();
+    if (s >= 1 && s <= 254) { const float my = Ls[SL_SC + s]; int cnt = 3;
+        for (int s4 = 0; s4 < 64; ++s4) { const f32x4 o = *(LAS f32x4*)(Ls + SL_SC + 4 * s4);
+#pragma unroll
+            for (int e = 0; e < 4; ++e) cnt += ((o[e] > my) | ((o[e] == my) & (4 * s4 + e < s))) ? 1 : 0; }
+        if (cnt < 16) ((LAS int*)(Ls + SL_SEL))[cnt] = s; }
+    if (s == 0) { ((LAS int*)(Ls + SL_SEL))[0] = 0; ((LAS int*)(Ls + SL_SEL))[1] = 255; ((LAS int*)(Ls + SL_SEL))[2] = 256; }
+    __syncthreads();
+}
+__device__ __forceinline__ void nsa_sample_wg(const Frame& F, const int tid, const int lane, const int wave, int r, int g, LAS float* L, const int slot) {
     const int rr = r - MP, bsm = rr / TS, t = rr - bsm * TS;
-    const int* pt = F.ptab + bsm * NPG;
     const int fr = lane & 15, Q = lane >> 4, hq = fr & 3;
+    LAS float* Lt = L + slot * SLOT_STRIDE;
     bf16x8 qf[2];
 #pragma unroll
     for (int ks = 0; ks < 2; ++ks) qf[ks] = *(const bf16x8*)(F.QR + (size_t)r * 512 + (g * 4 + hq) * 64 + 32 * ks + 8 * Q);
     float g0 = 0.f, g1 = 0.f, g2 = 0.f, oc_ = 0.f, ow_ = 0.f;
     if (tid < 256) { const int hh = tid >> 6, d = tid & 63; const float* gp_ = F.GATES + (size_t)r * 24 + (g * 4 + hh) * 3; g0 = gp_[0]; g1 = gp_[1]; g2 = gp_[2];
         oc_ = F.OCS[(size_t)rr * 512 + (g * 4 + hh) * 64 + d]; ow_ = F.OWS[(size_t)rr * 512 + (g * 4 + hh) * 64 + d]; }
-    if (tid >= 384) ((LAS int*)(L + SW_PT))[tid - 384] = pt[tid - 384];
-    if (tid < 260) { const int s = tid; const float im = F.IMPS[((size_t)rr * 2 + g) * 272 + (s < 257 ? s : 256)];
-        L[SL_SC + s] = s >= 257 ? -3e38f : (((s == 0) | (s >= 255)) ? 1e4f : im); }
-    __syncthreads();
-    if (tid < 257) { const int s = tid; const float my = L[SL_SC + s]; int cnt = 0;
-        for (int s4 = 0; s4 < 65; ++s4) { const f32x4 o = *(LAS f32x4*)(L + SL_SC + 4 * s4);
-#pragma unroll
-            for (int e = 0; e < 4; ++e) cnt += ((o[e] > my) | ((o[e] == my) & (4 * s4 + e < s))) ? 1 : 0; }
-        if (cnt < 16) ((LAS int*)(L + SL_SEL))[cnt] = s; }
-    __syncthreads();
-    const int s0 = __builtin_amdgcn_readfirstlane(((LAS int*)(L + SL_SEL))[2 * wave]), s1 = __builtin_amdgcn_readfirstlane(((LAS int*)(L + SL_SEL))[2 * wave + 1]);
+    const int s0 = __builtin_amdgcn_readfirstlane(((LAS int*)(Lt + SL_SEL))[2 * wave]), s1 = __builtin_amdgcn_readfirstlane(((LAS int*)(Lt + SL_SEL))[2 * wave + 1]);
+    f32x4 vq[2][2][8];
+#pragma unroll
+    for (int kb = 0; kb < 1; ++kb) { const int s = kb ? s1 : s0;
+        if (s < 256) { const float* base = F.cache_slc + ((size_t)__builtin_amdgcn_readfirstlane(((LAS int*)(Lt + SW_PT))[s >> 1]) * PAGE + (s & 1) * 64) * 256 + 128 + g * 64 + 4 * fr;
+#pragma unroll
+            for (int hf = 0; hf < 2; ++hf)
+#pragma unroll
+                for (int i = 0; i < 8; ++i) vq[kb][hf][i] = *(const f32x4*)(base + (size_t)(32 * hf + (i >> 2) * 16 + 4 * Q + (i & 3)) * 256); }
+        else {
+#pragma unroll
+            for (int hf = 0; hf < 2; ++hf)
+#pragma unroll
+                for (int i = 0; i < 8; ++i) { const int kk = 32 * hf + (i >> 2) * 16 + 4 * Q + (i & 3);
+                    const v2u w2 = *(const v2u*)(F.KVS + (size_t)(MP + bsm * TS + (kk < TS ? kk : TS - 1)) * 256 + 128 + g * 64 + 4 * fr);
+                    vq[kb][hf][i] = (f32x4){bflo(w2.x), bfhi(w2.x), bflo(w2.y), bfhi(w2.y)}; } } }
     f32x4 S[2][2][2];
 #pragma unroll
     for (int kb = 0; kb < 2; ++kb) { const int s = kb ? s1 : s0;
-        if (s < 256) { const float* base = F.cache_slc + ((size_t)__builtin_amdgcn_readfirstlane(((LAS int*)(L + SW_PT))[s >> 1]) * PAGE + (s & 1) * 64) * 256 + g * 64 + 8 * Q;
+        if (s < 256) { const float* base = F.cache_slc + ((size_t)__builtin_amdgcn_readfirstlane(((LAS int*)(Lt + SW_PT))[s >> 1]) * PAGE + (s & 1) * 64) * 256 + g * 64 + 8 * Q;
 #pragma unroll
             for (int hf = 0; hf < 2; ++hf)
 #pragma unroll
@@ -1004,23 +1040,20 @@
 #pragma unroll
                     for (int rg = 0; rg < 4; ++rg) a[rg] = (32 * hf + 16 * sub + 4 * Q + rg <= t) ? a[rg] : NEG_BIG;
                     S[kb][hf][sub] = a; } } }
-    float vr[2][2][4][8];
-#pragma unroll
-    for (int kb = 0; kb < 2; ++kb) { const int s = kb ? s1 : s0;
-        if (s < 256) { const float* base = F.cache_slc + ((size_t)__builtin_amdgcn_readfirstlane(((LAS int*)(L + SW_PT))[s >> 1]) * PAGE + (s & 1) * 64) * 256 + 128 + g * 64 + fr;
+#pragma unroll
+    for (int kb = 1; kb < 2; ++kb) { const int s = kb ? s1 : s0;
+        if (s < 256) { const float* base = F.cache_slc + ((size_t)__builtin_amdgcn_readfirstlane(((LAS int*)(Lt + SW_PT))[s >> 1]) * PAGE + (s & 1) * 64) * 256 + 128 + g * 64 + 4 * fr;
 #pragma unroll
             for (int hf = 0; hf < 2; ++hf)
 #pragma unroll
-                for (int dt = 0; dt < 4; ++dt)
-#pragma unroll
-                    for (int i = 0; i < 8; ++i) vr[kb][hf][dt][i] = base[(size_t)(32 * hf + (i >> 2) * 16 + 4 * Q + (i & 3)) * 256 + 16 * dt]; }
+                for (int i = 0; i < 8; ++i) vq[kb][hf][i] = *(const f32x4*)(base + (size_t)(32 * hf + (i >> 2) * 16 + 4 * Q + (i & 3)) * 256); }
         else {
 #pragma unroll
             for (int hf = 0; hf < 2; ++hf)
 #pragma unroll
-                for (int dt = 0; dt < 4; ++dt)
-#pragma unroll
-                    for (int i = 0; i < 8; ++i) { const int kk = 32 * hf + (i >> 2) * 16 + 4 * Q + (i & 3); vr[kb][hf][dt][i] = bf2f(F.KVS[(size_t)(MP + bsm * TS + (kk < TS ? kk : TS - 1)) * 256 + 128 + g * 64 + 16 * dt + fr]); } } }
+                for (int i = 0; i < 8; ++i) { const int kk = 32 * hf + (i >> 2) * 16 + 4 * Q + (i & 3);
+                    const v2u w2 = *(const v2u*)(F.KVS + (size_t)(MP + bsm * TS + (kk < TS ? kk : TS - 1)) * 256 + 128 + g * 64 + 4 * fr);
+                    vq[kb][hf][i] = (f32x4){bflo(w2.x), bfhi(w2.x), bflo(w2.y), bfhi(w2.y)}; } } }
     { float m_ = M_INIT;
 #pragma unroll
         for (int kb = 0; kb < 2; ++kb)
@@ -1058,14 +1091,14 @@
                 for (int rg = 0; rg < 4; ++rg) p[sub][rg] = ex2(S[kb][hf][sub][rg] - Mx);
             v4u w; w.x = pkbf(p[0][0], p[0][1]); w.y = pkbf(p[0][2], p[0][3]); w.z = pkbf(p[1][0], p[1][1]); w.w = pkbf(p[1][2], p[1][3]); const bf16x8 pf = __builtin_bit_cast(bf16x8, w);
 #pragma unroll
-            for (int dt = 0; dt < 4; ++dt) { const float (&v8)[8] = vr[kb][hf][dt];
-                v4u u; u.x = pkbf(v8[0], v8[1]); u.y = pkbf(v8[2], v8[3]); u.z = pkbf(v8[4], v8[5]); u.w = pkbf(v8[6], v8[7]);
+            for (int dt = 0; dt < 4; ++dt) { const f32x4 (&v8)[8] = vq[kb][hf];
+                v4u u; u.x = pkbf(v8[0][dt], v8[1][dt]); u.y = pkbf(v8[2][dt], v8[3][dt]); u.z = pkbf(v8[4][dt], v8[5][dt]); u.w = pkbf(v8[6][dt], v8[7][dt]);
                 O[dt] = __builtin_amdgcn_mfma_f32_16x16x32_bf16(__builtin_bit_cast(bf16x8, u), pf, O[dt], 0, 0, 0); } }
     if (fr < 4) {
 #pragma unroll
         for (int dt = 0; dt < 4; ++dt)
 #pragma unroll
-            for (int rg = 0; rg < 4; ++rg) L[SW_OP + wave * 256 + (16 * dt + 4 * Q + rg) * 4 + fr] = O[dt][rg]; }
+            for (int rg = 0; rg < 4; ++rg) L[SW_OP + wave * 256 + (4 * (4 * Q + rg) + dt) * 4 + fr] = O[dt][rg]; }
     __syncthreads();
     if (tid < 256) { const int hh = tid >> 6, d = tid & 63; float M = M_INIT;
 #pragma unroll
@@ -1115,6 +1148,12 @@
                 for (int rg = 0; rg < 4; ++rg) l_ += ex2(S[st][sub][j][rg] - m_);
         l_ = qsum4(l_); mx[j] = m_; ls[j] = l_;
         if (Q == 0) { L[SC_WMX + (wave * 2 + j) * 16 + fr] = m_; L[SC_WLS + (wave * 2 + j) * 16 + fr] = l_; } }
+    const bf16* vp = F.VCT + ((size_t)g * 64 + fr) * CROWS + crb + kb0 + 4 * Q;
+    v2u vlo[4][4], vhi[4][4];
+#pragma unroll
+    for (int st = 0; st < 4; ++st)
+#pragma unroll
+        for (int dt = 0; dt < 4; ++dt) { vlo[st][dt] = *(const v2u*)(vp + (size_t)dt * 16 * CROWS + st * 32); vhi[st][dt] = *(const v2u*)(vp + (size_t)dt * 16 * CROWS + st * 32 + 16); }
     __syncthreads();
     float M[2], invl[2];
 #pragma unroll
@@ -1131,7 +1170,6 @@
     for (int j = 0; j < 2; ++j)
 #pragma unroll
         for (int dt = 0; dt < 4; ++dt) O[j][dt] = (f32x4){0.f, 0.f, 0.f, 0.f};
-    const bf16* vp = F.VCT + ((size_t)g * 64 + fr) * CROWS + crb + kb0 + 4 * Q;
 #pragma unroll
     for (int st = 0; st < 4; ++st) { bf16x8 pf[2]; float p[2][2][4];
 #pragma unroll
@@ -1149,7 +1187,7 @@
             const int s_ = (kb0 + 32 * st + 16 * sub) / 4 + Q;
             if (hsel == 0) { L[SC_A + tok * 272 + s_] = a; L[SC_E + tok * 272 + s_] = e; } }
 #pragma unroll
-        for (int dt = 0; dt < 4; ++dt) { const v2u lo = *(const v2u*)(vp + (size_t)dt * 16 * CROWS + st * 32), hi = *(const v2u*)(vp + (size_t)dt * 16 * CROWS + st * 32 + 16);
+        for (int dt = 0; dt < 4; ++dt) { const v2u lo = vlo[st][dt], hi = vhi[st][dt];
             v4u w; w.x = lo.x; w.y = lo.y; w.z = hi.x; w.w = hi.y; const bf16x8 vf = __builtin_bit_cast(bf16x8, w);
 #pragma unroll
             for (int j = 0; j < 2; ++j) O[j][dt] = __builtin_amdgcn_mfma_f32_16x16x32_bf16(vf, pf[j], O[j][dt], 0, 0, 0); } }
@@ -1216,6 +1254,14 @@
                 for (int rg = 0; rg < 4; ++rg) l_ += ex2(S[k][sub][j][rg] - m_);
         l_ = qsum4(l_);
         if (Q == 0) { L[SC_WMX + (wave * 2 + j) * 16 + fr] = m_; L[SC_WLS + (wave * 2 + j) * 16 + fr] = l_; } }
+    f32x4 vall[3][8];
+#pragma unroll
+    for (int k = 0; k < 3; ++k) { const int st = wave + 8 * k;
+        if (st < 17) {
+#pragma unroll
+            for (int i = 0; i < 8; ++i) { const int kk = (i >> 2) * 16 + 4 * Q + (i & 3);
+                if (st < 16) vall[k][i] = *(const f32x4*)(swb + (size_t)(32 * st + kk) * 256 + 128 + g * 64 + 4 * fr);
+                else { const v2u w2 = *(const v2u*)(F.KVW + (size_t)(MP + b * TS + (kk < TS ? kk : TS - 1)) * 256 + 128 + g * 64 + 4 * fr); vall[k][i] = (f32x4){bflo(w2.x), bfhi(w2.x), bflo(w2.y), bfhi(w2.y)}; } } } }
     __syncthreads();
 #pragma unroll
     for (int j = 0; j < 2; ++j) { float m_ = M_INIT;
@@ -1241,13 +1287,10 @@
 #pragma unroll
                     for (int rg = 0; rg < 4; ++rg) p[sub][rg] = ex2(S[k][sub][j][rg] - Mx[j]);
                 v4u w; w.x = pkbf(p[0][0], p[0][1]); w.y = pkbf(p[0][2], p[0][3]); w.z = pkbf(p[1][0], p[1][1]); w.w = pkbf(p[1][2], p[1][3]); pf[j] = __builtin_bit_cast(bf16x8, w); }
-#pragma unroll
-            for (int dt = 0; dt < 4; ++dt) { float v8[8];
-#pragma unroll
-                for (int i = 0; i < 8; ++i) { const int kk = (i >> 2) * 16 + 4 * Q + (i & 3);
-                    if (st < 16) v8[i] = swb[(size_t)(32 * st + kk) * 256 + 128 + g * 64 + 16 * dt + fr];
-                    else v8[i] = bf2f(F.KVW[(size_t)(MP + b * TS + (kk < TS ? kk : TS - 1)) * 256 + 128 + g * 64 + 16 * dt + fr]); }
-                v4u w; w.x = pkbf(v8[0], v8[1]); w.y = pkbf(v8[2], v8[3]); w.z = pkbf(v8[4], v8[5]); w.w = pkbf(v8[6], v8[7]); const bf16x8 vf = __builtin_bit_cast(bf16x8, w);
+            const f32x4 (&v8q)[8] = vall[k];
+#pragma unroll
+            for (int dt = 0; dt < 4; ++dt) {
+                v4u w; w.x = pkbf(v8q[0][dt], v8q[1][dt]); w.y = pkbf(v8q[2][dt], v8q[3][dt]); w.z = pkbf(v8q[4][dt], v8q[5][dt]); w.w = pkbf(v8q[6][dt], v8q[7][dt]); const bf16x8 vf = __builtin_bit_cast(bf16x8, w);
 #pragma unroll
                 for (int j = 0; j < 2; ++j) O[j][dt] = __builtin_amdgcn_mfma_f32_16x16x32_bf16(vf, pf[j], O[j][dt], 0, 0, 0); } } }
 #pragma unroll
@@ -1255,7 +1298,7 @@
 #pragma unroll
         for (int dt = 0; dt < 4; ++dt)
 #pragma unroll
-            for (int rg = 0; rg < 4; ++rg) L[SC_OP + wave * 2048 + (16 * dt + 4 * Q + rg) * 32 + 16 * j + fr] = O[j][dt][rg];
+            for (int rg = 0; rg < 4; ++rg) L[SC_OP + wave * 2048 + (4 * (4 * Q + rg) + dt) * 32 + 16 * j + fr] = O[j][dt][rg];
     __syncthreads();
 #pragma unroll
     for (int i = 0; i < 4; ++i) { const int idx = tid + 512 * i, d = idx >> 5, col = idx & 31; float o = 0.f;
@@ -1460,9 +1503,15 @@
     NW_BAR();
 }
 
-struct EpiSBranchA { float* T1; const bf16* Z; __device__ __forceinline__ void operator()(int row, int col, float v) const { T1[(size_t)row * DM + col] = sigm(bf2f(Z[(size_t)row * DINP + ZMG + col])) * v; } };
-struct EpiSBranchB { const float* T1; bf16* MB; const bf16* Z; __device__ __forceinline__ void operator()(int row, int col, float v) const { MB[(size_t)row * DM + col] = (bf16)f2bf(T1[(size_t)row * DM + col] + sigm(bf2f(Z[(size_t)row * DINP + ZMG + DM + col])) * v); } };
-struct EpiSRes { const float* base; float* out; __device__ __forceinline__ void operator()(int row, int col, float v) const { out[(size_t)row * DM + col] = base[(size_t)row * DM + col] + v; } };
+struct EpiSBranchA { float* T1; const bf16* Z;
+    __device__ __forceinline__ f32x2 pre(int row, int col) const { return (f32x2){bf2f(Z[(size_t)row * DINP + ZMG + col]), 0.f}; }
+    __device__ __forceinline__ void app(int row, int col, float v, f32x2 p) const { T1[(size_t)row * DM + col] = sigm(p.x) * v; } };
+struct EpiSBranchB { const float* T1; bf16* MB; const bf16* Z;
+    __device__ __forceinline__ f32x2 pre(int row, int col) const { return (f32x2){bf2f(Z[(size_t)row * DINP + ZMG + DM + col]), T1[(size_t)row * DM + col]}; }
+    __device__ __forceinline__ void app(int row, int col, float v, f32x2 p) const { MB[(size_t)row * DM + col] = (bf16)f2bf(p.y + sigm(p.x) * v); } };
+struct EpiSRes { const float* base; float* out;
+    __device__ __forceinline__ f32x2 pre(int row, int col) const { return (f32x2){base[(size_t)row * DM + col], 0.f}; }
+    __device__ __forceinline__ void app(int row, int col, float v, f32x2 p) const { out[(size_t)row * DM + col] = p.x + v; } };
 template <int K, class EpiS> __device__ __forceinline__ void small_gemm(const Frame& F, const bf16* A, const bf16* Bt, const EpiS& E, const int tid, const int lane, const int wave) {
     constexpr int KW = K / 8;
     static_assert(KW % 32 == 0, "small_gemm: K/8 must be a multiple of 32");
@@ -1470,6 +1519,9 @@
     const int fr = lane & 15, Q = lane >> 4;
     for (int task = F.vcu; task < 256; task += F.G) {
         const int rb = task >> 6, cb = task & 63;
+        f32x2 pre_[2];
+#pragma unroll
+        for (int i = 0; i < 2; ++i) { const int e = tid + i * NWAVES * 64; pre_[i] = E.pre(MP + 64 * rb + (e >> 4), 16 * cb + (e & 15)); }
         f32x4 acc[4];
 #pragma unroll
         for (int mt = 0; mt < 4; ++mt) acc[mt] = (f32x4){0.f, 0.f, 0.f, 0.f};
@@ -1484,10 +1536,11 @@
 #pragma unroll
             for (int rg = 0; rg < 4; ++rg) red[(wave * 64 + 16 * mt + 4 * Q + rg) * 16 + fr] = acc[mt][rg];
         __syncthreads();
-        for (int e = tid; e < 1024; e += NWAVES * 64) { float s = 0.f;
+#pragma unroll
+        for (int i = 0; i < 2; ++i) { const int e = tid + i * NWAVES * 64; float s = 0.f;
 #pragma unroll
             for (int w = 0; w < 8; ++w) s += red[w * 1024 + e];
-            E(MP + 64 * rb + (e >> 4), 16 * cb + (e & 15), s); }
+            E.app(MP + 64 * rb + (e >> 4), 16 * cb + (e & 15), s, pre_[i]); }
         __syncthreads();
     }
 }
@@ -1511,13 +1564,17 @@
         for (int nt = 0; nt < 4; ++nt)
 #pragma unroll
             for (int rg = 0; rg < 4; ++rg) red[(wave * 16 + 4 * Q + rg) * 64 + 16 * nt + fr] = acc[nt][rg];
+        float xin_[2], gin_[2];
+#pragma unroll
+        for (int i = 0; i < 2; ++i) { const int e = tid + i * NWAVES * 64, row = e >> 6, col = e & 63; const int grow = MP + 16 * rb + row, gcol = 64 * cb + col;
+            xin_[i] = F.xs[(size_t)(grow - MP) * DM + gcol]; gin_[i] = F.ffn_g[gcol]; }
         __syncthreads();
 #pragma unroll
         for (int i = 0; i < 2; ++i) { const int e = tid + i * NWAVES * 64, row = e >> 6, col = e & 63; float s = 0.f;
 #pragma unroll
             for (int w = 0; w < 8; ++w) s += red[w * 1024 + e];
             const int grow = MP + 16 * rb + row, gcol = 64 * cb + col;
-            const float x1 = F.xs[(size_t)(grow - MP) * DM + gcol] + s; F.X1[(size_t)grow * DM + gcol] = x1; F.H[(size_t)grow * DM + gcol] = (bf16)f2bf(x1 * F.ffn_g[gcol]);
+            const float x1 = xin_[i] + s; F.X1[(size_t)grow * DM + gcol] = x1; F.H[(size_t)grow * DM + gcol] = (bf16)f2bf(x1 * gin_[i]);
             const float ss = wave_sum(x1 * x1); if (lane == 0) F.SSP[(size_t)grow * 16 + cb] = ss; }
         __syncthreads();
     }
@@ -1585,16 +1642,16 @@
         } SEAM(4);
     }
     if (IN(5)) { for (int rep_ = 0; rep_ < 1 + DBL(5); ++rep_) { REFRESH();
-        { const bool late_ = MK_ONE_LAUNCH && F.G == 256 && F.vcu >= 64 && (F.vcu & 1); const int grp_ = F.vcu & 1;
+        { const bool xw_ = (F.vcu & 3) == 0; const int xi_ = F.vcu >> 2, ni_ = (F.vcu >> 2) * 3 + (F.vcu & 3) - 1;
+          const bool late_ = MK_ONE_LAUNCH && F.G == 256 && (((F.vcu & 3) == 1) || ((F.vcu & 7) == 3)); const int grp_ = F.vcu & 1;
 #pragma unroll 1
           for (int step_ = 0; step_ < 5; ++step_) {
             const int kind_ = !late_ ? (step_ == 0 ? 0 : (step_ == 1 ? 1 : (step_ == 2 ? (grp_ == 0 ? 3 : 4) : (step_ == 3 ? 2 : (grp_ == 1 ? 3 : 4)))))
                                      : (step_ == 0 ? 1 : (step_ == 1 ? 0 : (step_ == 2 ? 4 : (step_ == 3 ? 2 : 3))));
             if (kind_ == 0) {
             if (F.G == 256) {
-                if (F.vcu < 64) { REFRESH(); nsa_sample_cmp(F, F.vcu >> 1, F.vcu & 1, F.tid, F.lane, F.wave, (LAS float*)ring); REFRESH(); nsa_sample_win(F, F.vcu >> 1, F.vcu & 1, F.tid, F.lane, F.wave, (LAS float*)ring); XDONE_SIGNAL(1u); }
-                const int i_ = F.vcu - 64, nt_ = F.vcu < 64 ? 2 : (F.vcu < 128 ? 6 : 5);
-                for (int k_ = 0; k_ < nt_; ++k_) { const int task = F.vcu < 64 ? F.vcu + 64 * k_ : (k_ < 5 ? 128 + i_ + 192 * k_ : 1088 + i_); REFRESH(); if (task < 1024) hgrn_c_task(F, task); else hgrn_sample_task(F, task - 1024); }
+                if (xw_) { REFRESH(); nsa_sample_cmp(F, xi_ >> 1, xi_ & 1, F.tid, F.lane, F.wave, (LAS float*)ring); REFRESH(); nsa_sample_win(F, xi_ >> 1, xi_ & 1, F.tid, F.lane, F.wave, (LAS float*)ring); XDONE_SIGNAL(1u); }
+                if (!xw_) { for (int k_ = 0; k_ < 6; ++k_) { const int task = ni_ + 192 * k_; REFRESH(); if (task < 1024) hgrn_c_task(F, task); else hgrn_sample_task(F, task - 1024); } }
             } else {
                 for (int id = F.vcu; id < 64; id += F.G) { REFRESH(); nsa_sample_cmp(F, id >> 1, id & 1, F.tid, F.lane, F.wave, (LAS float*)ring); REFRESH(); nsa_sample_win(F, id >> 1, id & 1, F.tid, F.lane, F.wave, (LAS float*)ring); XDONE_SIGNAL(1u); }
                 for (int task = F.vcu; task < 1024 + 128; task += F.G) { REFRESH(); if (task < 1024) hgrn_c_task(F, task); else hgrn_sample_task(F, task - 1024); }
@@ -1604,7 +1661,11 @@
                     REFRESH(); nsa_wg_tile(F, F.tid, F.lane, F.wave, bg >> 1, bg & 1, kind_ == 1 ? 63 - jj : jj, ring); }
             } else if (kind_ == 3) {
                 if (MK_ONE_LAUNCH) { if (F.tid == 0) { XB_SPIN(xb_ld(&barw[CW_XDONE - CW_BAR]) < 64u, barw); __builtin_amdgcn_fence(__ATOMIC_ACQUIRE, "agent"); asm volatile("s_waitcnt vmcnt(0)" ::: "memory"); } __syncthreads(); }
-                for (int id = F.vcu; id < 2 * MS; id += F.G) { REFRESH(); nsa_sample_wg(F, F.tid, F.lane, F.wave, MP + (id >> 1), id & 1, (LAS float*)ring); }
+                if (F.G == 256) { const int rA_ = MP + (F.vcu >> 1), rB_ = MP + ((F.vcu + 256) >> 1), g_ = F.vcu & 1;
+                    REFRESH(); nsa_sample_topk2(F, F.tid, rA_, rB_, g_, (LAS float*)ring);
+                    REFRESH(); nsa_sample_wg(F, F.tid, F.lane, F.wave, rA_, g_, (LAS float*)ring, 0);
+                    REFRESH(); nsa_sample_wg(F, F.tid, F.lane, F.wave, rB_, g_, (LAS float*)ring, 1); }
+                else for (int id = F.vcu; id < 2 * MS; id += F.G) { REFRESH(); nsa_sample_topk2(F, F.tid, MP + (id >> 1), MP + (id >> 1), id & 1, (LAS float*)ring); REFRESH(); nsa_sample_wg(F, F.tid, F.lane, F.wave, MP + (id >> 1), id & 1, (LAS float*)ring, 0); }
             }
             __syncthreads(); REFRESH(); } }
         } SEAM(5);
```
